# Optimization experiments

Measured on AMD Instinct MI355X. Metric: run time of the kernel, lower is better.

## Reference

```python
"""Hybrid decoder layer: parallel head groups (Hymba-style) of an RG-LRU recurrence (Griffin) and sliding-window GQA with attention sinks (gpt-oss style) plus T5 relative bias and QK-norm, followed by a product-key expert retrieval channel mixer (PEER).

Inputs: x (BATCH, SEQ, D_MODEL) float32 plus per-layer parameters (stacked on a leading DEPTH axis) and one T5 bias table shared by all layers.
Output: (BATCH, SEQ, D_MODEL).
"""
import math
import jax, jax.numpy as jnp
from jax import lax

D_MODEL = 1024
BATCH = 8
SEQ = 2048
DEPTH = 1

D_MIX = D_MODEL
LRU_WIDTH = D_MIX // 2
LRU_BLOCKS = 8
LRU_BLOCK = LRU_WIDTH // LRU_BLOCKS
CONV_WIDTH = 4
LRU_C = 8.0
N_HEADS = 8
N_KV_HEADS = 2
GROUP = N_HEADS // N_KV_HEADS
HEAD_DIM = 64
ATTN_WIDTH = N_HEADS * HEAD_DIM
KV_WIDTH = N_KV_HEADS * HEAD_DIM
WINDOW = 128
BLOCK = 128
N_BUCKETS = 32
MAX_DISTANCE = 128
PEER_HEADS = 8
N_KEYS = 128
N_EXPERTS = N_KEYS * N_KEYS
D_QUERY = 256
D_HALF = D_QUERY // 2
TOPK = 16
PEER_CHUNK = 128
IN_COLS = 2 * LRU_WIDTH + ATTN_WIDTH + 2 * KV_WIDTH
EPS = 1e-6
NEG_INF = -1e30
SCALE = HEAD_DIM ** -0.5


def rmsnorm(x, g):
    xf = x.astype(jnp.float32)
    y = xf * lax.rsqrt(jnp.mean(xf * xf, axis=-1, keepdims=True) + EPS)
    return (y * g.astype(jnp.float32)).astype(x.dtype)


def t5_bucket(rel):
    n = jnp.maximum(rel, 0)
    max_exact = N_BUCKETS // 2
    nf = jnp.maximum(n, 1).astype(jnp.float32)
    large = max_exact + (jnp.log(nf / max_exact) / math.log(MAX_DISTANCE / max_exact)
                         * (N_BUCKETS - max_exact)).astype(jnp.int32)
    large = jnp.minimum(large, N_BUCKETS - 1)
    return jnp.where(n < max_exact, n, large)


def band_bias_and_mask(rel_bias, S):
    nb = S // BLOCK
    i = jnp.arange(BLOCK)[:, None]
    j = jnp.arange(2 * BLOCK)[None, :]
    rel = BLOCK + i - j
    bias = rel_bias.astype(jnp.float32)[t5_bucket(rel)]
    bias = jnp.transpose(bias, (2, 0, 1)).reshape(N_KV_HEADS, GROUP, BLOCK, 2 * BLOCK)
    kpos = jnp.arange(nb)[:, None, None] * BLOCK - BLOCK + j[None]
    mask = (rel >= 0)[None] & (rel < WINDOW)[None] & (kpos >= 0)
    return bias, mask


def rglru_mixer(xb, gb, conv_w, conv_b, w_gate_a, b_gate_a, w_gate_x, b_gate_x, lru_L):
    B, S, _ = xb.shape
    xp = jnp.pad(xb, ((0, 0), (CONV_WIDTH - 1, 0), (0, 0)))
    xc = conv_b
    for tap in range(CONV_WIDTH):
        xc = xc + xp[:, tap:tap + S] * conv_w[tap]
    xblk = xc.reshape(B, S, LRU_BLOCKS, LRU_BLOCK)
    r = jax.nn.sigmoid((jnp.einsum('bsni,nij->bsnj', xblk, w_gate_a) + b_gate_a)
                       .astype(jnp.float32)).reshape(B, S, LRU_WIDTH)
    ig = jax.nn.sigmoid((jnp.einsum('bsni,nij->bsnj', xblk, w_gate_x) + b_gate_x)
                        .astype(jnp.float32)).reshape(B, S, LRU_WIDTH)
    log_a = -LRU_C * r * jax.nn.softplus(-lru_L.astype(jnp.float32))
    a = jnp.exp(log_a)
    b = jnp.sqrt(-jnp.expm1(2.0 * log_a)) * (ig * xc.astype(jnp.float32))

    def combine(c1, c2):
        a1, b1 = c1
        a2, b2 = c2
        return a1 * a2, a2 * b1 + b2

    _, h = lax.associative_scan(combine, (a, b), axis=1)
    return (h * jax.nn.gelu(gb.astype(jnp.float32))).astype(xb.dtype)


def swa_mixer(q, k, v, q_norm_g, k_norm_g, sinks, pos_bias, mask):
    B, S, _ = q.shape
    nb = S // BLOCK
    qh = rmsnorm(q.reshape(B, S, N_HEADS, HEAD_DIM), q_norm_g).astype(jnp.float32)
    kh = rmsnorm(k.reshape(B, S, N_KV_HEADS, HEAD_DIM), k_norm_g).astype(jnp.float32)
    vh = v.reshape(B, S, N_KV_HEADS, HEAD_DIM).astype(jnp.float32)
    qb = qh.reshape(B, nb, BLOCK, N_KV_HEADS, GROUP, HEAD_DIM)

    def band(t):
        tp = jnp.pad(t, ((0, 0), (BLOCK, 0), (0, 0), (0, 0)))
        tp = tp.reshape(B, nb + 1, BLOCK, N_KV_HEADS, HEAD_DIM)
        return jnp.concatenate([tp[:, :-1], tp[:, 1:]], axis=2)

    kw, vw = band(kh), band(vh)
    s = jnp.einsum('bnqhgd,bnkhd->bnhgqk', qb, kw) * SCALE + pos_bias
    s = jnp.where(mask[None, :, None, None], s, NEG_INF)
    sink = sinks.astype(jnp.float32).reshape(N_KV_HEADS, GROUP)[None, None, :, :, None]
    m = jnp.maximum(jnp.max(s, axis=-1), sink)
    p = jnp.exp(s - m[..., None])
    denom = jnp.sum(p, axis=-1) + jnp.exp(sink - m)
    o = jnp.einsum('bnhgqk,bnkhd->bnqhgd', p / denom[..., None], vw)
    return o.reshape(B, S, ATTN_WIDTH).astype(q.dtype)


def peer(xn, w_query, sub_keys, expert_u, expert_v):
    B, S, D = xn.shape
    T = B * S
    xt = xn.reshape(T, D)
    q = (xt @ w_query).reshape(T, PEER_HEADS, 2, D_HALF).astype(jnp.float32)
    s = jnp.einsum('thcd,hcnd->thcn', q, sub_keys.astype(jnp.float32))
    s_top, i_top = lax.top_k(s, TOPK)
    cand = (s_top[:, :, 0, :, None] + s_top[:, :, 1, None, :]).reshape(T, PEER_HEADS, TOPK * TOPK)
    cand_idx = (i_top[:, :, 0, :, None] * N_KEYS + i_top[:, :, 1, None, :]).reshape(T, PEER_HEADS, TOPK * TOPK)
    best, pos = lax.top_k(cand, TOPK)
    idx = jnp.take_along_axis(cand_idx, pos, axis=-1)
    g = jax.nn.softmax(best, axis=-1)
    nchunks = T // PEER_CHUNK

    def chunk(args):
        xc, ic, gc = args
        u = expert_u[ic].astype(jnp.float32)
        act = jnp.einsum('chkd,cd->chk', u, xc.astype(jnp.float32))
        w = gc * jax.nn.gelu(act)
        v = expert_v[ic].astype(jnp.float32)
        return jnp.einsum('chk,chkd->cd', w, v)

    out = lax.map(chunk, (xt.reshape(nchunks, PEER_CHUNK, D),
                          idx.reshape(nchunks, PEER_CHUNK, PEER_HEADS, TOPK),
                          g.reshape(nchunks, PEER_CHUNK, PEER_HEADS, TOPK)))
    return out.reshape(B, S, D).astype(xn.dtype)


def setup_inputs(seed: int = 0) -> dict:
    key = jax.random.key(seed)
    ks = jax.random.split(key, 24)
    f32 = jnp.float32
    nrm = lambda k, shape, scale: jax.random.normal(k, shape, f32) * scale
    gain = lambda k, shape: 1.0 + 0.05 * jax.random.normal(k, shape, f32)
    u = jax.random.uniform(ks[9], (DEPTH, LRU_WIDTH), f32, minval=0.9, maxval=0.999)
    a0 = u ** (1.0 / LRU_C)
    lru_L = jnp.log(a0) - jnp.log1p(-a0)
    return {
        "x": nrm(ks[0], (BATCH, SEQ, D_MODEL), 1.0),
        "ln_mix_g": gain(ks[1], (DEPTH, D_MODEL)),
        "w_in": nrm(ks[2], (DEPTH, D_MODEL, IN_COLS), D_MODEL ** -0.5),
        "conv_w": nrm(ks[3], (DEPTH, CONV_WIDTH, LRU_WIDTH), CONV_WIDTH ** -0.5),
        "conv_b": nrm(ks[4], (DEPTH, LRU_WIDTH), 0.02),
        "w_gate_a": nrm(ks[5], (DEPTH, LRU_BLOCKS, LRU_BLOCK, LRU_BLOCK), LRU_BLOCK ** -0.5),
        "b_gate_a": nrm(ks[6], (DEPTH, LRU_BLOCKS, LRU_BLOCK), 0.02),
        "w_gate_x": nrm(ks[7], (DEPTH, LRU_BLOCKS, LRU_BLOCK, LRU_BLOCK), LRU_BLOCK ** -0.5),
        "b_gate_x": nrm(ks[8], (DEPTH, LRU_BLOCKS, LRU_BLOCK), 0.02),
        "lru_L": lru_L,
        "q_norm_g": gain(ks[10], (DEPTH, HEAD_DIM)),
        "k_norm_g": gain(ks[11], (DEPTH, HEAD_DIM)),
        "sinks": nrm(ks[12], (DEPTH, N_HEADS), 0.5),
        "lru_out_g": gain(ks[13], (DEPTH, LRU_WIDTH)),
        "attn_out_g": gain(ks[14], (DEPTH, ATTN_WIDTH)),
        "w_out": nrm(ks[15], (DEPTH, D_MIX, D_MODEL), D_MIX ** -0.5),
        "ln_ffn_g": gain(ks[16], (DEPTH, D_MODEL)),
        "w_query": nrm(ks[17], (DEPTH, D_MODEL, PEER_HEADS * D_QUERY), D_MODEL ** -0.5),
        "sub_keys": nrm(ks[18], (DEPTH, PEER_HEADS, 2, N_KEYS, D_HALF), D_HALF ** -0.5),
        "expert_u": nrm(ks[19], (DEPTH, N_EXPERTS, D_MODEL), D_MODEL ** -0.5),
        "expert_v": nrm(ks[20], (DEPTH, N_EXPERTS, D_MODEL), (PEER_HEADS * TOPK) ** -0.5),
        "rel_bias": nrm(ks[21], (N_BUCKETS, N_HEADS), 0.5),
    }


def reference(x, ln_mix_g, w_in, conv_w, conv_b, w_gate_a, b_gate_a, w_gate_x, b_gate_x,
              lru_L, q_norm_g, k_norm_g, sinks, lru_out_g, attn_out_g, w_out, ln_ffn_g,
              w_query, sub_keys, expert_u, expert_v, rel_bias):
    S = x.shape[1]
    pos_bias, mask = band_bias_and_mask(rel_bias, S)
    splits = [LRU_WIDTH, 2 * LRU_WIDTH, 2 * LRU_WIDTH + ATTN_WIDTH,
              2 * LRU_WIDTH + ATTN_WIDTH + KV_WIDTH]
    for l in range(DEPTH):
        h = rmsnorm(x, ln_mix_g[l])
        proj = h @ w_in[l]
        xb, gb, q, k, v = jnp.split(proj, splits, axis=-1)
        y_lru = rglru_mixer(xb, gb, conv_w[l], conv_b[l], w_gate_a[l], b_gate_a[l],
                            w_gate_x[l], b_gate_x[l], lru_L[l])
        y_att = swa_mixer(q, k, v, q_norm_g[l], k_norm_g[l], sinks[l], pos_bias, mask)
        mix = jnp.concatenate([rmsnorm(y_lru, lru_out_g[l]), rmsnorm(y_att, attn_out_g[l])], axis=-1)
        x = x + mix @ w_out[l]
        x = x + peer(rmsnorm(x, ln_ffn_g[l]), w_query[l], sub_keys[l], expert_u[l], expert_v[l])
    return x
```

## Files before the change

### kernel.hip

```cpp
#include <hip/hip_runtime.h>
#include <cstdio>
#include <cstdint>

#define LAS __attribute__((address_space(3)))
typedef unsigned short bf16;
typedef short bf16x8 __attribute__((ext_vector_type(8)));
typedef float f32x4 __attribute__((ext_vector_type(4)));
typedef unsigned u32x4 __attribute__((ext_vector_type(4)));
typedef unsigned u32x2 __attribute__((ext_vector_type(2)));

constexpr int D = 1024, BATCH = 8, SEQ = 2048, T = BATCH * SEQ;
constexpr int LRU_W = 512, NBLK = 8, BLK = 64;
constexpr int NH = 8, NKV = 2, HD = 64, ATT_W = 512, KV_W = 128, WIN = 128;
constexpr int PH = 8, NKEYS = 128, DQ = 256, DHALF = 128, TOPK = 16, NEXP = NKEYS * NKEYS;
constexpr int NIN = 1792, NQ = PH * DQ;
constexpr int C_XB = 0, C_GB = 512, C_Q = 1024, C_K = 1536, C_V = 1664;
constexpr float EPS = 1e-6f;

constexpr size_t MiB = 1u << 20;
constexpr size_t WS_CTL = 0, CTL_BYTES = 1 * MiB;
constexpr size_t WS_WINT = 1 * MiB;
constexpr size_t WS_WOUTT = 5 * MiB;
constexpr size_t WS_WQT = 7 * MiB;
constexpr size_t WS_SKB = 11 * MiB;
constexpr size_t WS_WGT = 11 * MiB + 512 * 1024;
constexpr size_t WS_BL = 11 * MiB + 768 * 1024;
constexpr size_t WS_SUS = 11 * MiB + 832 * 1024;
constexpr size_t WS_SVS = 11 * MiB + 896 * 1024;
constexpr size_t WS_R1 = 12 * MiB;
constexpr size_t WS_R1X = 12 * MiB + 64 * 1024;
constexpr size_t WS_R2 = 12 * MiB + 256 * 1024;
constexpr size_t WS_SSQL = 12 * MiB + 512 * 1024;
constexpr size_t WS_SSQA = 13 * MiB;
constexpr size_t WS_SSQ2 = 13 * MiB + 512 * 1024;
constexpr size_t WS_EU = 16 * MiB;
constexpr size_t WS_EV = 48 * MiB;
constexpr size_t WS_X1BF = 80 * MiB;
constexpr size_t WS_MIX = 112 * MiB;
constexpr size_t WS_IDX = 144 * MiB;
constexpr size_t WS_GW = 152 * MiB;
constexpr size_t WS_XBF = 160 * MiB;
constexpr size_t WS_PROJ = 192 * MiB;
constexpr size_t WS_Q = 160 * MiB;
constexpr size_t WS_IDX16 = 240 * MiB;
constexpr size_t WS_W = 232 * MiB;
constexpr size_t WS_PART = 160 * MiB;
constexpr size_t WS_END = 248 * MiB;

__device__ __forceinline__ unsigned f2bf(float f) { unsigned u = __builtin_bit_cast(unsigned, f); return (u + 0x7fffu + ((u >> 16) & 1u)) >> 16; }
__device__ __forceinline__ unsigned pk2(float lo, float hi) { return f2bf(lo) | (f2bf(hi) << 16); }
__device__ __forceinline__ float bf2f(unsigned short b) { return __builtin_bit_cast(float, ((unsigned)b) << 16); }
__device__ __forceinline__ float bflo(unsigned w) { return __builtin_bit_cast(float, w << 16); }
__device__ __forceinline__ float bfhi(unsigned w) { return __builtin_bit_cast(float, w & 0xffff0000u); }
__device__ __forceinline__ float wave_sum(float v) {
#pragma unroll
    for (int o = 1; o < 64; o <<= 1) v += __shfl_xor(v, o);
    return v;
}
__device__ __forceinline__ float gelu_tanh(float x) {
    const float u = 0.7978845608028654f * (x + 0.044715f * x * x * x);
    return x * __builtin_amdgcn_rcpf(1.0f + __expf(-2.0f * u));
}
__device__ __forceinline__ float sigmoidf(float z) { return __builtin_amdgcn_rcpf(1.0f + __expf(-z)); }
typedef int i32x4 __attribute__((ext_vector_type(4)));
#define DPP_I(v, ctrl) __builtin_amdgcn_update_dpp(0, (v), (ctrl), 0xf, 0xf, true)
#define DPP_F(v, ctrl) __builtin_bit_cast(float, __builtin_amdgcn_update_dpp(0, __builtin_bit_cast(int, (v)), (ctrl), 0xf, 0xf, true))
__device__ __forceinline__ int t5_bucket(int n) {
    if (n < 16) return n;
    const int th[15] = {19, 21, 24, 27, 31, 35, 40, 46, 52, 59, 67, 77, 87, 99, 113};
    int b = 16;
#pragma unroll
    for (int i = 0; i < 15; ++i) b += (n >= th[i]) ? 1 : 0;
    return b;
}

struct Ptrs {
    const float *x, *ln_mix_g, *w_in, *conv_w, *conv_b, *w_gate_a, *b_gate_a, *w_gate_x, *b_gate_x, *lru_L, *q_norm_g, *k_norm_g, *sinks, *lru_out_g, *attn_out_g, *w_out, *ln_ffn_g, *w_query, *sub_keys, *expert_u, *expert_v, *rel_bias;
    float* out; unsigned char* ws;
};

__device__ __forceinline__ float row_to_bf16(const float* src, const float* g, bf16* dst, int lane) {
    float ss = 0.f;
#pragma unroll
    for (int j = 0; j < 4; ++j) {
        f32x4 v = *(const f32x4*)(src + 4 * lane + 256 * j);
        ss += (v.x * v.x + v.y * v.y) + (v.z * v.z + v.w * v.w);
        if (g) { const f32x4 gg = *(const f32x4*)(g + 4 * lane + 256 * j); v = v * gg; }
        u32x2 o; o.x = pk2(v.x, v.y); o.y = pk2(v.z, v.w);
        *(u32x2*)(dst + 4 * lane + 256 * j) = o;
    }
    return ss;
}
constexpr float FP8_SU = 256.0f, FP8_SV = 64.0f;
__device__ __forceinline__ void row_to_fp8(const float* src, const float* g, float scale, unsigned char* dst, int lane) {
    u32x4 o;
#pragma unroll
    for (int j = 0; j < 4; ++j) {
        f32x4 v = *(const f32x4*)(src + 16 * lane + 4 * j);
        if (g) { const f32x4 gg = *(const f32x4*)(g + 16 * lane + 4 * j); v = v * gg; }
        v = v * scale;
        int w = 0; w = __builtin_amdgcn_cvt_pk_fp8_f32(v.x, v.y, w, false); w = __builtin_amdgcn_cvt_pk_fp8_f32(v.z, v.w, w, true);
        o[j] = (unsigned)w;
    }
    *(u32x4*)(dst + 16 * lane) = o;
}
__device__ __forceinline__ void expert_rows4(const Ptrs& P, int r0, int lane);
constexpr size_t SLICE_BYTES = (size_t)NEXP * 128;
__device__ __forceinline__ void row_to_fp8_sliced(const float* src, const float* g, float scale, unsigned char* base, int e, int lane) {
    u32x4 o;
#pragma unroll
    for (int j = 0; j < 4; ++j) {
        f32x4 v = *(const f32x4*)(src + 16 * lane + 4 * j) * scale;
        if (g) v = v * *(const f32x4*)(g + 16 * lane + 4 * j);
        int w = 0; w = __builtin_amdgcn_cvt_pk_fp8_f32(v.x, v.y, w, false); w = __builtin_amdgcn_cvt_pk_fp8_f32(v.z, v.w, w, true);
        o[j] = (unsigned)w;
    }
    *(u32x4*)(base + (size_t)(lane >> 3) * SLICE_BYTES + (size_t)e * 128 + 16 * (lane & 7)) = o;
}
__device__ __forceinline__ float wave_max_u(float v) {
    v = fmaxf(v, DPP_F(v, 0xB1)); v = fmaxf(v, DPP_F(v, 0x4E)); v = fmaxf(v, DPP_F(v, 0x141)); v = fmaxf(v, DPP_F(v, 0x140));
    const int i = __builtin_bit_cast(int, v);
    return fmaxf(fmaxf(__builtin_bit_cast(float, __builtin_amdgcn_readlane(i, 0)), __builtin_bit_cast(float, __builtin_amdgcn_readlane(i, 16))),
                 fmaxf(__builtin_bit_cast(float, __builtin_amdgcn_readlane(i, 32)), __builtin_bit_cast(float, __builtin_amdgcn_readlane(i, 48))));
}
struct ExpRows {
    f32x4 v[4][4]; int r0;
    __device__ __forceinline__ void load(const Ptrs& P, int r0_, int lane_) {
        r0 = r0_; int lane = lane_; asm volatile("" : "+v"(lane));
        const bool isv = r0 >= NEXP; const int e0 = isv ? r0 - NEXP : r0;
        const float* src = (isv ? P.expert_v : P.expert_u) + (size_t)e0 * D + 16 * lane;
#pragma unroll
        for (int k = 0; k < 4; ++k)
#pragma unroll
            for (int j = 0; j < 4; ++j) v[k][j] = *(const f32x4*)(src + (size_t)k * D + 4 * j);
    }
    __device__ __forceinline__ void finish(const Ptrs& P, int lane_) {
        int lane = lane_; asm volatile("" : "+v"(lane));
        const bool isv = r0 >= NEXP; const int e0 = isv ? r0 - NEXP : r0;
        unsigned char* base = P.ws + (isv ? WS_EV : WS_EU) + (size_t)(lane >> 3) * SLICE_BYTES + 16 * (lane & 7);
        f32x4 g[4];
        if (!isv) {
#pragma unroll
            for (int j = 0; j < 4; ++j) g[j] = *(const f32x4*)(P.ln_ffn_g + 16 * lane + 4 * j); }
        float* scl = (float*)(P.ws + (isv ? WS_SVS : WS_SUS));
#pragma unroll
        for (int k = 0; k < 4; ++k) { float m = 0.f;
#pragma unroll
            for (int j = 0; j < 4; ++j) { if (!isv) v[k][j] = v[k][j] * g[j]; m = fmaxf(m, fmaxf(fmaxf(fabsf(v[k][j].x), fabsf(v[k][j].y)), fmaxf(fabsf(v[k][j].z), fabsf(v[k][j].w)))); }
            m = fmaxf(wave_max_u(m), 1e-30f);
            const float inv = 127.0f * __builtin_amdgcn_rcpf(m);
            if (lane == 0) scl[e0 + k] = m * (1.0f / 127.0f);
            u32x4 o;
#pragma unroll
            for (int j = 0; j < 4; ++j) { const int q0 = (int)rintf(v[k][j].x * inv), q1 = (int)rintf(v[k][j].y * inv), q2 = (int)rintf(v[k][j].z * inv), q3 = (int)rintf(v[k][j].w * inv);
                o[j] = (unsigned)(q0 & 0xff) | ((unsigned)(q1 & 0xff) << 8) | ((unsigned)(q2 & 0xff) << 16) | ((unsigned)q3 << 24); }
            *(u32x4*)(base + (size_t)(e0 + k) * 128) = o; }
    }
};
__device__ __forceinline__ void expert_rows4(const Ptrs& P, int r0, int lane) { ExpRows A; A.load(P, r0, lane); A.finish(P, lane); }
__device__ __forceinline__ void transpose_item(const float* W, int K, int N, const float* g0, const float* g1, int gsplit, bf16* WT, LAS float* scr, int item, int lane) {
    const int nblk = N / 32, kb = item / nblk, nb = item % nblk, k0 = 64 * kb, n0 = 32 * nb;
#pragma unroll
    for (int i = 0; i < 32; ++i) { const int kk = 2 * i + (lane >> 5); const int k = k0 + kk; const float gk = (k < gsplit) ? g0[k] : g1[k - gsplit];
        scr[kk * 33 + (lane & 31)] = W[(size_t)k * N + n0 + (lane & 31)] * gk; }
    asm volatile("s_waitcnt lgkmcnt(0)" ::: "memory");
    const int c = lane & 7;
#pragma unroll
    for (int j = 0; j < 4; ++j) { const int n = (lane >> 3) + 8 * j; const LAS float* s = scr + (8 * c) * 33 + n;
        u32x4 o; o.x = pk2(s[0 * 33], s[1 * 33]); o.y = pk2(s[2 * 33], s[3 * 33]); o.z = pk2(s[4 * 33], s[5 * 33]); o.w = pk2(s[6 * 33], s[7 * 33]);
        *(u32x4*)(WT + (size_t)(n0 + n) * K + k0 + 8 * c) = o; }
    asm volatile("s_waitcnt lgkmcnt(0)" ::: "memory");
}
__device__ __forceinline__ void p0_prep(const Ptrs& P, int gw, int NGW, int lane, LAS float* scr) {
    unsigned char* ws = P.ws;
    constexpr int I_IN = (D / 64) * (NIN / 32), I_OUT = (D / 64) * (D / 32), I_Q = (D / 64) * (NQ / 32);
    for (int it = gw; it < I_IN + I_OUT + I_Q; it += NGW) {
        int r = it;
        if (r < I_IN) { transpose_item(P.w_in, D, NIN, P.ln_mix_g, P.ln_mix_g, D, (bf16*)(ws + WS_WINT), scr, r, lane); continue; } r -= I_IN;
        if (r < I_OUT) { transpose_item(P.w_out, D, D, P.lru_out_g, P.attn_out_g, LRU_W, (bf16*)(ws + WS_WOUTT), scr, r, lane); continue; } r -= I_OUT;
        transpose_item(P.w_query, D, NQ, P.ln_ffn_g, P.ln_ffn_g, D, (bf16*)(ws + WS_WQT), scr, r, lane);
    }
    for (int r0 = gw * 4; r0 < T; r0 += NGW * 4) {
        f32x4 v[4][4];
#pragma unroll
        for (int k = 0; k < 4; ++k)
#pragma unroll
            for (int j = 0; j < 4; ++j) v[k][j] = *(const f32x4*)(P.x + (size_t)(r0 + k) * D + 4 * lane + 256 * j);
#pragma unroll
        for (int k = 0; k < 4; ++k) { float ss = 0.f;
#pragma unroll
            for (int j = 0; j < 4; ++j) ss += (v[k][j].x * v[k][j].x + v[k][j].y * v[k][j].y) + (v[k][j].z * v[k][j].z + v[k][j].w * v[k][j].w);
            const float r1 = __builtin_amdgcn_rsqf(wave_sum(ss) * (1.0f / D) + EPS);
            if (lane == 0) ((float*)(ws + WS_R1X))[r0 + k] = r1;
            bf16* dst = (bf16*)(ws + WS_XBF) + (size_t)(r0 + k) * D;
#pragma unroll
            for (int j = 0; j < 4; ++j) { u32x2 o; o.x = pk2(v[k][j].x * r1, v[k][j].y * r1); o.y = pk2(v[k][j].z * r1, v[k][j].w * r1); *(u32x2*)(dst + 4 * lane + 256 * j) = o; } }
    }
    for (int e = gw; e < 256; e += NGW) (void)row_to_bf16(P.sub_keys + (size_t)e * D, nullptr, (bf16*)(ws + WS_SKB) + (size_t)e * D, lane);
    for (int e = gw * 64 + lane; e < 2 * NBLK * BLK * BLK + NH * WIN; e += NGW * 64) {
        if (e < 2 * NBLK * BLK * BLK) { const int g = e / (NBLK * BLK * BLK), r = e % (NBLK * BLK * BLK), n = r / (BLK * BLK), j = (r / BLK) % BLK, i = r % BLK;
            const float* W = g ? P.w_gate_x : P.w_gate_a;
            ((bf16*)(ws + WS_WGT))[e] = (bf16)f2bf(W[(size_t)n * BLK * BLK + i * BLK + j]); }
        else { const int q = e - 2 * NBLK * BLK * BLK, h = q / WIN, rel = q % WIN;
            ((float*)(ws + WS_BL))[q] = P.rel_bias[t5_bucket(rel) * NH + h]; }
    }
}
namespace pg8 {
typedef unsigned short bf16_t;
constexpr int BM = 256, BK = 64, HALF = 128, HTB = HALF * BK * 2  , STAGE_BYTES = 8 * HTB, NXCD = 8, WGM = 2;
__host__ __device__ __forceinline__ int lds_byte(int r, int c) { const int st = (r >> 4) * 2 + (c >> 5), rr = r & 15, cc = c & 31, ob = rr * 64 + cc * 2; return st * 1024 + (ob ^ (((ob >> 9) & 1) << 5)); }
__host__ __device__ __forceinline__ void stage_rc(int b, int& R, int& C) { const int st = b / 1024, sb = b % 1024, swz = sb ^ (((sb >> 9) & 1) << 5); R = (st >> 1) * 16 + swz / 64; C = (st & 1) * 32 + (swz % 64) / 2; }
__host__ __device__ __forceinline__ int perm32(int rho) { const int n = rho >> 4, i = rho & 15; return 8 * (i >> 2) + 4 * n + (i & 3); }
struct Unit { int pm, pn; };
struct Gemm { const bf16_t* A; const bf16_t* Bt; int M, N, K; };
struct StaticOrder {
    int nM, nN, nwg, G, c;
    __host__ __device__ void init(int M, int N, int G_, int c_) { nM = M / BM; nN = N / BM; nwg = nM * nN; G = G_; c = c_; }
    __host__ __device__ bool next(int i, Unit& u) const {
        const long L = (long)i * G + c; if (L >= nwg) return false;
        int wgid = (int)L; { const int q = nwg / NXCD, r = nwg % NXCD, xcd = wgid % NXCD, off = wgid / NXCD; wgid = (xcd < r ? xcd * (q + 1) : r * (q + 1) + (xcd - r) * q) + off; }
        const int nig = WGM * nN, gid = wgid / nig, fm = gid * WGM, gsz = (nM - fm) < WGM ? (nM - fm) : WGM;
        u.pm = fm + ((wgid % nig) % gsz); u.pn = (wgid % nig) / gsz; return true;
    }
    __device__ __forceinline__ void a_ready(const Unit&) const {}
    __device__ __forceinline__ void done(const Unit&) const {}
};
struct OneUnit {
    Unit u;
    __device__ __forceinline__ bool next(int i, Unit& o) const { if (i != 0) return false; o = u; return true; }
    __device__ __forceinline__ void a_ready(const Unit&) const {}
    __device__ __forceinline__ void done(const Unit&) const {}
};
__device__ __forceinline__ unsigned cvt_pk_bf16(float lo, float hi) { unsigned r; asm volatile("v_cvt_pk_bf16_f32 %0, %1, %2" : "=v"(r) : "v"(lo), "v"(hi)); return r; }

struct EpiRowBf16 {
    static constexpr bool PERM = true, MID = false;
    bf16_t* O; int ldc; const float* rs;
    __device__ __forceinline__ void mid(f32x4 (&)[2][2][4][2], const Unit&, int, int, int, int) const {}
    __device__ __forceinline__ void operator()(const f32x4 (&acc)[2][2][4][2], const Unit& u, int wr, int wc, int fr, int fq) const {
        const int row0 = u.pm * BM + wr * 64 + fr, col0 = u.pn * BM + wc * 32 + 8 * fq;
#pragma unroll
        for (int ai = 0; ai < 2; ++ai)
#pragma unroll
            for (int m = 0; m < 4; ++m) { const int row = row0 + ai * HALF + m * 16; const float sc = rs ? rs[row] : 1.0f; bf16_t* rowp = O + (size_t)row * ldc + col0;
#pragma unroll
                for (int bj = 0; bj < 2; ++bj) { const f32x4 v0 = acc[ai][bj][m][0] * sc, v1 = acc[ai][bj][m][1] * sc;
                    u32x4 w; w.x = cvt_pk_bf16(v0[0], v0[1]); w.y = cvt_pk_bf16(v0[2], v0[3]); w.z = cvt_pk_bf16(v1[0], v1[1]); w.w = cvt_pk_bf16(v1[2], v1[3]);
                    *(u32x4*)(rowp + bj * HALF) = w; } }
    }
};
typedef float f32x2v __attribute__((ext_vector_type(2)));
struct EpiOut {
    static constexpr bool PERM = true, MID = true;
    const bf16_t* xbf; float* x1; bf16_t* x1bf; float* ssq2; const LAS f32x2v* rsl; const LAS float* rxl;
    __device__ __forceinline__ void mid(f32x4 (&acc)[2][2][4][2], const Unit&, int wr, int, int fr, int) const {
#pragma unroll
        for (int ai = 0; ai < 2; ++ai)
#pragma unroll
            for (int m = 0; m < 4; ++m) { const float ratio = rsl[ai * HALF + wr * 64 + m * 16 + fr].x;
#pragma unroll
                for (int bj = 0; bj < 2; ++bj)
#pragma unroll
                    for (int n = 0; n < 2; ++n) acc[ai][bj][m][n] = acc[ai][bj][m][n] * ratio; }
    }
    __device__ __forceinline__ void operator()(const f32x4 (&acc)[2][2][4][2], const Unit& u, int wr, int wc, int fr, int fq) const {
        const int col0 = u.pn * BM + wc * 32 + 8 * fq;
#pragma unroll
        for (int ai = 0; ai < 2; ++ai) {
            u32x2 xw[4][2][2];
#pragma unroll
            for (int m = 0; m < 4; ++m) { const size_t off = (size_t)(u.pm * BM + ai * HALF + wr * 64 + m * 16 + fr) * D + col0;
#pragma unroll
                for (int bj = 0; bj < 2; ++bj)
#pragma unroll
                    for (int n = 0; n < 2; ++n) xw[m][bj][n] = *(const u32x2*)(xbf + off + bj * HALF + n * 4); }
#pragma unroll
            for (int m = 0; m < 4; ++m) { const int r = ai * HALF + wr * 64 + m * 16 + fr; const float ratt = rsl[r].y, rx = rxl[r]; const int row = u.pm * BM + r; const size_t off = (size_t)row * D + col0; float ss = 0.f;
#pragma unroll
                for (int bj = 0; bj < 2; ++bj)
#pragma unroll
                    for (int n = 0; n < 2; ++n) { const u32x2 w2 = xw[m][bj][n]; const f32x4 xs = (f32x4){__builtin_bit_cast(float, w2.x << 16), __builtin_bit_cast(float, w2.x & 0xffff0000u), __builtin_bit_cast(float, w2.y << 16), __builtin_bit_cast(float, w2.y & 0xffff0000u)} * rx;
                        const f32x4 o = xs + acc[ai][bj][m][n] * ratt;
                        u32x2 w; w.x = cvt_pk_bf16(o[0], o[1]); w.y = cvt_pk_bf16(o[2], o[3]); *(u32x2*)(x1bf + off + bj * HALF + n * 4) = w;
                        ss += (o[0] * o[0] + o[1] * o[1]) + (o[2] * o[2] + o[3] * o[3]); }
                ss += __shfl_xor(ss, 16); ss += __shfl_xor(ss, 32);
                if (fq == 0) ssq2[(size_t)row * 16 + u.pn * 4 + wc] = ss; }
        }
    }
};

template <class Epi, class Sched, bool ALIGN_EPI = false, bool SP2 = false>
__device__ __forceinline__ void gemm_phase(LAS unsigned char* lds, const Gemm g, const Sched& S, const Epi& E) {
    const int tid = threadIdx.x, wid = __builtin_amdgcn_readfirstlane(tid >> 6), lane = tid & 63, wr = wid >> 2, wc = wid & 3, fr = lane & 15, fq = lane >> 4;
    const int K = g.K, nt = K / BK;
    unsigned voffA[2], voffB[2];
#pragma unroll
    for (int i = 0; i < 2; ++i) { int R, C; stage_rc(tid * 16 + i * 8192, R, C); const int Rb = Epi::PERM ? ((R & ~31) + perm32(R & 31)) : R;
        voffA[i] = (unsigned)(R * K + C) * 2u; voffB[i] = (unsigned)(Rb * K + C) * 2u; }
    const size_t kstep = (size_t)(BK * 2);
    const size_t hstep = (size_t)HALF * K * 2;
    const size_t tstep = 2 * hstep;
    const unsigned ldsw = (unsigned)wid * 1024u;
    const int aoff = lds_byte(wr * 64 + fr, fq * 8), boff = lds_byte(wc * 32 + fr, fq * 8);
#define PG8_SA(b, h) (((b) * 2 + (h)) * HTB)
#define PG8_SB(b, h) ((4 + (b) * 2 + (h)) * HTB)
#define PG8_STAGE(bufoff, gbase, voff) do { _Pragma("unroll") for (int _i = 0; _i < 2; ++_i) \
        __builtin_amdgcn_global_load_lds((const unsigned*)((const char*)(gbase) + (voff)[_i]), (LAS unsigned*)(lds + (bufoff) + ldsw + _i * 8192), 16, 0, 0); } while (0)
#define PG8_LDA(dst, b, h) do { _Pragma("unroll") for (int m = 0; m < 4; ++m) _Pragma("unroll") for (int k = 0; k < 2; ++k) dst[m][k] = *(const LAS bf16x8*)(lds + PG8_SA(b, h) + aoff + m * 2048 + k * 1024); } while (0)
#define PG8_LDB(dst, b, h) do { _Pragma("unroll") for (int n = 0; n < 2; ++n) _Pragma("unroll") for (int k = 0; k < 2; ++k) dst[n][k] = *(const LAS bf16x8*)(lds + PG8_SB(b, h) + boff + n * 2048 + k * 1024); } while (0)
#define PG8_MMA(ai, bj, At, Bt) do { __builtin_amdgcn_s_setprio(1); _Pragma("unroll") for (int m = 0; m < 4; ++m) _Pragma("unroll") for (int n = 0; n < 2; ++n) _Pragma("unroll") for (int k = 0; k < 2; ++k) \
        acc[ai][bj][m][n] = __builtin_amdgcn_mfma_f32_16x16x32_bf16(Bt[n][k], At[m][k], acc[ai][bj][m][n], 0, 0, 0); __builtin_amdgcn_s_setprio(0); } while (0)
#define PG8_WAIT_V(n) asm volatile("s_waitcnt vmcnt(" #n ")" ::: "memory")
#define PG8_WAIT_L(n) asm volatile("s_waitcnt lgkmcnt(" #n ")" ::: "memory")
#define PG8_BAR __builtin_amdgcn_s_barrier()
#define PG8_SCHED __builtin_amdgcn_sched_barrier(0)
    Unit cur, nxt; int ui = 0;
    if (!S.next(0, cur)) return;
    f32x4 acc[2][2][4][2];
#pragma unroll
    for (int a = 0; a < 2; ++a)
#pragma unroll
        for (int b = 0; b < 2; ++b)
#pragma unroll
            for (int m = 0; m < 4; ++m)
#pragma unroll
                for (int n = 0; n < 2; ++n) acc[a][b][m][n] = (f32x4){0.f, 0.f, 0.f, 0.f};
    bf16x8 At[4][2], B0[2][2], B1[2][2];
    const char* cA = (const char*)g.A + (size_t)cur.pm * tstep; const char* cB = (const char*)g.Bt + (size_t)cur.pn * tstep;
    S.a_ready(cur);
    if constexpr (SP2) {
        PG8_STAGE(PG8_SB(0, 0), cB, voffB); PG8_STAGE(PG8_SB(0, 1), cB + hstep, voffB); PG8_STAGE(PG8_SA(0, 0), cA, voffA); PG8_STAGE(PG8_SA(0, 1), cA + hstep, voffA);
        if (wr == 1) PG8_BAR;
        PG8_WAIT_V(2); PG8_BAR;
        PG8_STAGE(PG8_SB(1, 0), cB + kstep, voffB); PG8_STAGE(PG8_SA(1, 0), cA + kstep, voffA); PG8_STAGE(PG8_SB(1, 1), cB + hstep + kstep, voffB);
        PG8_WAIT_V(6); PG8_BAR;
    } else {
        PG8_STAGE(PG8_SB(0, 0), cB, voffB); PG8_STAGE(PG8_SA(0, 0), cA, voffA); PG8_STAGE(PG8_SB(0, 1), cB + hstep, voffB); PG8_STAGE(PG8_SA(0, 1), cA + hstep, voffA);
        if (wr == 1) PG8_BAR;
        PG8_WAIT_V(4); PG8_BAR;
        PG8_STAGE(PG8_SB(1, 0), cB + kstep, voffB); PG8_STAGE(PG8_SA(1, 0), cA + kstep, voffA); PG8_STAGE(PG8_SB(1, 1), cB + hstep + kstep, voffB);
        PG8_WAIT_V(6); PG8_BAR;
    }
    for (;;) {
        const bool has_next = S.next(ui + 1, nxt);
        const char* nA = has_next ? (const char*)g.A + (size_t)nxt.pm * tstep : cA; const char* nB = has_next ? (const char*)g.Bt + (size_t)nxt.pn * tstep : cB;
        for (int t = 0; t < nt; t += 2) {
            const bool last = (t == nt - 2);
            const char* a1 = cA + (size_t)(t + 1) * kstep;
            const char* a2 = last ? nA : cA + (size_t)(t + 2) * kstep; const char* b2 = last ? nB : cB + (size_t)(t + 2) * kstep;
            const char* a3 = a2 + kstep; const char* b3 = b2 + kstep;
            if (last && has_next) S.a_ready(nxt);
            if (Epi::MID && t == nt / 2) { E.mid(acc, cur, wr, wc, fr, fq); PG8_WAIT_L(0); PG8_SCHED; }
            if constexpr (SP2) {
            PG8_LDB(B0, 0, 0); PG8_LDB(B1, 0, 1); PG8_SCHED; PG8_LDA(At, 0, 0); PG8_STAGE(PG8_SA(1, 1), a1 + hstep, voffA);
            PG8_WAIT_V(8); PG8_WAIT_L(0); PG8_BAR; PG8_MMA(0, 0, At, B0); PG8_MMA(0, 1, At, B1); PG8_BAR; PG8_SCHED;
            PG8_LDA(At, 0, 1); PG8_STAGE(PG8_SB(0, 0), b2, voffB); PG8_STAGE(PG8_SB(0, 1), b2 + hstep, voffB); PG8_STAGE(PG8_SA(0, 0), a2, voffA);
            PG8_WAIT_V(8); PG8_WAIT_L(0); PG8_BAR; PG8_MMA(1, 0, At, B0); PG8_MMA(1, 1, At, B1); PG8_BAR; PG8_SCHED;
            PG8_LDB(B0, 1, 0); PG8_LDB(B1, 1, 1); PG8_SCHED; PG8_LDA(At, 1, 0); PG8_STAGE(PG8_SA(0, 1), a2 + hstep, voffA);
            PG8_WAIT_V(8); PG8_WAIT_L(0); PG8_BAR; PG8_MMA(0, 0, At, B0); PG8_MMA(0, 1, At, B1); PG8_BAR; PG8_SCHED;
            PG8_LDA(At, 1, 1); PG8_STAGE(PG8_SB(1, 0), b3, voffB); PG8_STAGE(PG8_SB(1, 1), b3 + hstep, voffB); PG8_STAGE(PG8_SA(1, 0), a3, voffA);
            PG8_WAIT_V(8); PG8_WAIT_L(0); PG8_BAR; PG8_MMA(1, 0, At, B0); PG8_MMA(1, 1, At, B1); PG8_BAR; PG8_SCHED;
            } else {
            PG8_LDB(B0, 0, 0); PG8_SCHED; PG8_LDA(At, 0, 0); PG8_STAGE(PG8_SA(1, 1), a1 + hstep, voffA);
            PG8_WAIT_L(8); PG8_BAR; PG8_WAIT_L(0); PG8_MMA(0, 0, At, B0); PG8_BAR; PG8_SCHED;
            PG8_LDB(B1, 0, 1); PG8_STAGE(PG8_SB(0, 0), b2, voffB);
            PG8_BAR; PG8_WAIT_L(0); PG8_MMA(0, 1, At, B1); PG8_BAR;
            PG8_LDA(At, 0, 1); PG8_STAGE(PG8_SA(0, 0), a2, voffA);
            PG8_BAR; PG8_WAIT_L(0); PG8_MMA(1, 0, At, B0); PG8_BAR; PG8_SCHED;
            PG8_STAGE(PG8_SB(0, 1), b2 + hstep, voffB);
            PG8_WAIT_V(6); PG8_BAR; PG8_MMA(1, 1, At, B1); PG8_BAR;
            PG8_LDB(B0, 1, 0); PG8_SCHED; PG8_LDA(At, 1, 0); PG8_STAGE(PG8_SA(0, 1), a2 + hstep, voffA);
            PG8_WAIT_L(8); PG8_BAR; PG8_WAIT_L(0); PG8_MMA(0, 0, At, B0); PG8_BAR; PG8_SCHED;
            PG8_LDB(B1, 1, 1); PG8_STAGE(PG8_SB(1, 0), b3, voffB);
            PG8_BAR; PG8_WAIT_L(0); PG8_MMA(0, 1, At, B1); PG8_BAR;
            PG8_LDA(At, 1, 1); PG8_STAGE(PG8_SA(1, 0), a3, voffA);
            PG8_BAR; PG8_WAIT_L(0); PG8_MMA(1, 0, At, B0); PG8_BAR; PG8_SCHED;
            PG8_STAGE(PG8_SB(1, 1), b3 + hstep, voffB);
            PG8_WAIT_V(6); PG8_BAR; PG8_MMA(1, 1, At, B1); PG8_BAR;
            }
        }
        if constexpr (ALIGN_EPI) { if (wr == 0) PG8_BAR; }
        E(acc, cur, wr, wc, fr, fq); S.done(cur);
        if (!has_next) break;
#pragma unroll
        for (int a = 0; a < 2; ++a)
#pragma unroll
            for (int b = 0; b < 2; ++b)
#pragma unroll
                for (int m = 0; m < 4; ++m)
#pragma unroll
                    for (int n = 0; n < 2; ++n) acc[a][b][m][n] = (f32x4){0.f, 0.f, 0.f, 0.f};
        cur = nxt; cA = nA; cB = nB; ++ui;
        if constexpr (ALIGN_EPI) { if (wr == 1) PG8_BAR; }
    }
    PG8_WAIT_V(0);
    if constexpr (!ALIGN_EPI) { if (wr == 0) PG8_BAR; }
    PG8_BAR;
#undef PG8_SA
#undef PG8_SB
#undef PG8_STAGE
#undef PG8_LDA
#undef PG8_LDB
#undef PG8_MMA
#undef PG8_WAIT_V
#undef PG8_WAIT_L
#undef PG8_BAR
#undef PG8_SCHED
}
}

#define XB_TMO      128
#define XB_XCNT(j)  (256  + 64 * (j))
#define XB_XSUB(j)  (1280 + 64 * (j))
#define XB_XGEN(j)  (2304 + 64 * (j))
#define XB_TOP      3328
#define XB_TOPGEN   3392
#define XCD_BAR_WORDS 3456
#define XB_SPIN_CAP (1u << 18)
__device__ __forceinline__ unsigned xb_ld(unsigned* p)              { return __hip_atomic_load(p, __ATOMIC_RELAXED, __HIP_MEMORY_SCOPE_AGENT); }
__device__ __forceinline__ unsigned xb_add(unsigned* p, unsigned v) { return __hip_atomic_fetch_add(p, v, __ATOMIC_RELAXED, __HIP_MEMORY_SCOPE_AGENT); }
__device__ __forceinline__ unsigned xb_xcc_id() { return (unsigned)__builtin_amdgcn_s_getreg((3 << 11) | 20) & 0xFu; }
#define XB_SPIN(cond, bar) do { unsigned _sp = 0; while (cond) { __builtin_amdgcn_s_sleep(1); \
    if ((++_sp & 255u) == 0u) { if (xb_ld(&(bar)[XB_TMO])) break; if (_sp > XB_SPIN_CAP) { atomicAdd(&(bar)[XB_TMO], 1u); break; } } } } while (0)
struct XcdBarrier { unsigned* bar; unsigned x; volatile LAS unsigned* st; };
__device__ __forceinline__ XcdBarrier xcd_barrier_post(unsigned* bar, volatile LAS unsigned* st) {
    XcdBarrier b; b.bar = bar; b.x = xb_xcc_id(); b.st = st;
    if (threadIdx.x == 0) (void)xb_add(&bar[XB_XCNT(b.x)], 1u);
    return b;
}
__device__ __forceinline__ void xcd_barrier_complete(unsigned* bar, unsigned x, unsigned& nloc, unsigned& nx) {
    const unsigned G = gridDim.x * gridDim.y * gridDim.z;
    unsigned sum, cnt, mine, sp = 0u;
    for (;;) {
        sum = 0u; cnt = 0u; mine = 0u;
#pragma unroll
        for (unsigned j = 0; j < 16; ++j) { const unsigned c = xb_ld(&bar[XB_XCNT(j)]); sum += c; cnt += (c > 0u) ? 1u : 0u; mine = (j == x) ? c : mine; }
        if (sum == G) break;
        __builtin_amdgcn_s_sleep(1);
        if ((++sp & 255u) == 0u) { if (xb_ld(&bar[XB_TMO])) break; if (sp > XB_SPIN_CAP) { atomicAdd(&bar[XB_TMO], 1u); break; } }
    }
    nloc = mine > 0u ? mine : 1u; nx = cnt > 0u ? cnt : 1u;
}
__device__ __forceinline__ void xcd_barrier(const XcdBarrier& b) {
    asm volatile("s_waitcnt vmcnt(0)" ::: "memory");
    __syncthreads();
    if (threadIdx.x == 0) {
        unsigned* bar = b.bar;
        __builtin_amdgcn_s_waitcnt(0);
        unsigned nloc = b.st[0], nx = b.st[1];
        if (nloc == 0u) { xcd_barrier_complete(bar, b.x, nloc, nx); b.st[0] = nloc; b.st[1] = nx; }
        const unsigned old = xb_add(&bar[XB_XSUB(b.x)], 1u);
        const unsigned gen = old / nloc;
        if (old + 1u == (gen + 1u) * nloc) {
            __builtin_amdgcn_fence(__ATOMIC_RELEASE, "agent");
            asm volatile("s_waitcnt vmcnt(0)" ::: "memory");
            const unsigned og = xb_add(&bar[XB_TOP], 1u);
            const unsigned tg = og / nx;
            if (og + 1u == (tg + 1u) * nx) xb_add(&bar[XB_TOPGEN], 1u);
            else XB_SPIN(xb_ld(&bar[XB_TOPGEN]) == tg, bar);
            __builtin_amdgcn_fence(__ATOMIC_ACQUIRE, "agent");
            xb_add(&bar[XB_XGEN(b.x)], 1u);
            asm volatile("s_waitcnt vmcnt(0)" ::: "memory");
        } else {
            XB_SPIN(xb_ld(&bar[XB_XGEN(b.x)]) == gen, bar);
            __builtin_amdgcn_fence(__ATOMIC_ACQUIRE, "agent");
            asm volatile("s_waitcnt vmcnt(0)" ::: "memory");
        }
    }
    __syncthreads();
}

constexpr int NWAVES = 8;
constexpr int RING_BYTES = 131072, MISC_OFF = RING_BYTES, RS_OFF = RING_BYTES + 512, LDS_BYTES = 147456;
constexpr int CW_BAR = 4096;
constexpr int CW_ATTQ = 64;

__device__ __forceinline__ float dpp_add(float v, float o) { return v + o; }
__device__ __forceinline__ float row16_sum(float v) {
    v += DPP_F(v, 0xB1); v += DPP_F(v, 0x4E); v += DPP_F(v, 0x141); v += DPP_F(v, 0x140); return v;
}
__device__ __forceinline__ float wave_sum_u(float v) {
    v = row16_sum(v);
    const int i = __builtin_bit_cast(int, v);
    return (__builtin_bit_cast(float, __builtin_amdgcn_readlane(i, 0)) + __builtin_bit_cast(float, __builtin_amdgcn_readlane(i, 16))) +
           (__builtin_bit_cast(float, __builtin_amdgcn_readlane(i, 32)) + __builtin_bit_cast(float, __builtin_amdgcn_readlane(i, 48)));
}
typedef __bf16 bf16x2_t __attribute__((ext_vector_type(2)));
__device__ __forceinline__ float dot2(unsigned a, unsigned b, float acc) { return __builtin_amdgcn_fdot2_f32_bf16(__builtin_bit_cast(bf16x2_t, a), __builtin_bit_cast(bf16x2_t, b), acc, false); }

__device__ __forceinline__ void unpack8(const u32x4 w, float (&f)[8]) {
#pragma unroll
    for (int i = 0; i < 4; ++i) { f[2 * i] = bflo(w[i]); f[2 * i + 1] = bfhi(w[i]); }
}
typedef float f32x2 __attribute__((ext_vector_type(2)));
constexpr int CW_QU = 8192, CW_QV = 8192 + 512;
template <int M> __device__ __forceinline__ float xor_lane(float v) {
    if (M < 32) return __builtin_bit_cast(float, __builtin_amdgcn_ds_swizzle(__builtin_bit_cast(int, v), (M << 10) | 0x1f));
    return __shfl_xor(v, M);
}
__device__ __forceinline__ float fsel(int m, float a, float b) { return __builtin_bit_cast(float, (__builtin_bit_cast(int, a) & m) | (__builtin_bit_cast(int, b) & ~m)); }
__device__ __forceinline__ void fp8x16_to_f32(const u32x4 w, float (&f)[16]) {
#pragma unroll
    for (int q = 0; q < 4; ++q) { const f32x2 lo = __builtin_amdgcn_cvt_pk_f32_fp8((int)w[q], false), hi = __builtin_amdgcn_cvt_pk_f32_fp8((int)w[q], true);
        f[4 * q] = lo.x; f[4 * q + 1] = lo.y; f[4 * q + 2] = hi.x; f[4 * q + 3] = hi.y; }
}
template <int WHICH> struct SliceTok {
    u32x4 vv[16]; f32x2 o; float r0, r1, wsc; int t, ia, ib, wd;
    __device__ __forceinline__ void idx(const Ptrs& P, int t_, int lane) { const unsigned short* ip = (const unsigned short*)(P.ws + WS_IDX16) + (size_t)t_ * 128; ia = ip[(unsigned)lane]; ib = ip[(unsigned)(64 + lane)]; }
    __device__ __forceinline__ void load(const Ptrs& P, int t_, int j, int lane) {
        t = t_;
        const unsigned char* ws = P.ws;
        const int sl = lane >> 3, p = lane & 7;
        const unsigned char* TAB = ws + (WHICH ? WS_EV : WS_EU) + (size_t)j * SLICE_BYTES;
        const int baddr = 4 * sl;
        if (WHICH == 1) { wd = ((const int*)(ws + WS_W))[(unsigned)(t * 32 + (lane & 31))]; wsc = ((const float*)(ws + WS_R1))[t];
            const int col = 128 * j + 16 * p + 8 * ((lane >> 5) & 1) + 4 * ((lane >> 4) & 1) + 2 * ((lane >> 3) & 1); { const unsigned xw = *(const unsigned*)((const bf16*)(ws + WS_X1BF) + (size_t)t * D + (unsigned)col); o = (f32x2){bflo(xw), bfhi(xw)}; } }
#pragma unroll
        for (int i = 0; i < 16; ++i) { const int e = __builtin_amdgcn_ds_bpermute(baddr + 32 * (i & 7), (i < 8) ? ia : ib); vv[i] = *(const u32x4*)(TAB + (unsigned)(e * 128 + 16 * p)); }
    }
    __device__ __forceinline__ void compute(int lane, const LAS unsigned char* xqp, float sx) {
        const int sl = lane >> 3;
        const int baddr = 4 * sl;
        if (WHICH == 0) {
            const i32x4 xq = *(const LAS i32x4*)xqp;
            int d[16];
#pragma unroll
            for (int i = 0; i < 16; ++i) { int a = 0;
#pragma unroll
                for (int q = 0; q < 4; ++q) a = __builtin_amdgcn_sdot4((int)vv[i][q], xq[q], a, false);
                d[i] = a; }
#pragma unroll
            for (int st = 0; st < 3; ++st) { const int M = 1 << st, n = 8 >> st; const int hm = (lane & M) ? -1 : 0;
#pragma unroll
                for (int i = 0; i < 8; ++i) if (i < n) { const int keep = (d[n + i] & hm) | (d[i] & ~hm), send = (d[i] & hm) | (d[n + i] & ~hm);
                    d[i] = keep + ((st == 0) ? DPP_I(send, 0xB1) : (st == 1) ? DPP_I(send, 0x4E) : __builtin_amdgcn_ds_swizzle(send, (4 << 10) | 0x1f)); } }
            r0 = (float)d[0] * sx; r1 = (float)d[1] * sx;
            (void)baddr;
        } else {
            int wq[4];
#pragma unroll
            for (int b = 0; b < 4; ++b) wq[b] = __builtin_amdgcn_ds_bpermute(16 * sl + 4 * b, wd);
            int acc[16];
#pragma unroll
            for (int c = 0; c < 16; ++c) acc[c] = 0;
#pragma unroll
            for (int b = 0; b < 4; ++b)
#pragma unroll
                for (int q = 0; q < 4; ++q) { const unsigned r0_ = vv[4 * b][q], r1_ = vv[4 * b + 1][q], r2_ = vv[4 * b + 2][q], r3_ = vv[4 * b + 3][q];
                    const unsigned t01l = __builtin_amdgcn_perm(r1_, r0_, 0x05010400u), t01h = __builtin_amdgcn_perm(r1_, r0_, 0x07030602u);
                    const unsigned t23l = __builtin_amdgcn_perm(r3_, r2_, 0x05010400u), t23h = __builtin_amdgcn_perm(r3_, r2_, 0x07030602u);
                    const unsigned c0 = __builtin_amdgcn_perm(t23l, t01l, 0x05040100u), c1 = __builtin_amdgcn_perm(t23l, t01l, 0x07060302u);
                    const unsigned c2 = __builtin_amdgcn_perm(t23h, t01h, 0x05040100u), c3 = __builtin_amdgcn_perm(t23h, t01h, 0x07060302u);
                    acc[4 * q] = __builtin_amdgcn_sdot4((int)c0, wq[b], acc[4 * q], false); acc[4 * q + 1] = __builtin_amdgcn_sdot4((int)c1, wq[b], acc[4 * q + 1], false);
                    acc[4 * q + 2] = __builtin_amdgcn_sdot4((int)c2, wq[b], acc[4 * q + 2], false); acc[4 * q + 3] = __builtin_amdgcn_sdot4((int)c3, wq[b], acc[4 * q + 3], false); }
#pragma unroll
            for (int st = 0; st < 3; ++st) { const int M = 32 >> st, n = 8 >> st; const int hm = (lane & M) ? -1 : 0;
#pragma unroll
                for (int i = 0; i < 8; ++i) if (i < n) { const int keep = (acc[n + i] & hm) | (acc[i] & ~hm), send = (acc[i] & hm) | (acc[n + i] & ~hm);
                    acc[i] = keep + ((st == 0) ? __shfl_xor(send, 32) : (st == 1) ? __builtin_amdgcn_ds_swizzle(send, (16 << 10) | 0x1f) : __builtin_amdgcn_ds_swizzle(send, (8 << 10) | 0x1f)); } }
            r0 = (float)acc[0] * wsc; r1 = (float)acc[1] * wsc;
        }
    }
    __device__ __forceinline__ void store(const Ptrs& P, int j, int lane) {
        const int sl = lane >> 3, p = lane & 7;
        if (WHICH == 0) { const int i0 = 8 * (lane & 1) + 4 * ((lane >> 1) & 1) + 2 * ((lane >> 2) & 1);
            float* pp = (float*)(P.ws + WS_PART) + ((size_t)j * T + t) * 128;
            pp[(unsigned)(8 * i0 + sl)] = r0; pp[(unsigned)(8 * i0 + 8 + sl)] = r1; }
        else { const int col = 128 * j + 16 * p + 8 * ((lane >> 5) & 1) + 4 * ((lane >> 4) & 1) + 2 * ((lane >> 3) & 1);
            f32x2 q = o; q.x += r0; q.y += r1; *(f32x2*)(P.out + (size_t)t * D + (unsigned)col) = q; }
    }
};
template <int WHICH> __device__ __forceinline__ void p6_sliced(const Ptrs& P, LAS unsigned char* lds, volatile LAS unsigned* MISC, unsigned* ctl, int tid, int lane, int wave) {
    const int my = (int)(xb_xcc_id() & 7u);
    LAS unsigned char* XQ = lds + wave * 1024;
    LAS float* SX = (LAS float*)(lds + 8192 + wave * 32);
    for (int off = 0; off < 8; ++off) {
        const int j = (my + off) & 7;
        unsigned* head = ctl + (WHICH ? CW_QV : CW_QU) + 64 * j;
        for (;;) {
            if (tid == 0) MISC[1] = atomicAdd(head, 1u);
            __syncthreads();
            const int blk = (int)MISC[1];
            __syncthreads();
            if (blk >= T / 64) break;
            const int t0 = blk * 64 + wave * 8;
            int la = lane; asm volatile("" : "+v"(la));
            SliceTok<WHICH> A, B;
            A.idx(P, t0, la); B.idx(P, t0 + 1, la);
            A.load(P, t0, j, la);
            if (WHICH == 0) {
                const bf16* xb = (const bf16*)(P.ws + WS_X1BF) + (size_t)(t0 + (la >> 3)) * D + (unsigned)(128 * j + 16 * (la & 7));
                const u32x4 xw0 = *(const u32x4*)xb, xw1 = *(const u32x4*)(xb + 8);
                float xf[16]; { float t8[8]; unpack8(xw0, t8);
#pragma unroll
                    for (int i = 0; i < 8; ++i) xf[i] = t8[i];
                    unpack8(xw1, t8);
#pragma unroll
                    for (int i = 0; i < 8; ++i) xf[8 + i] = t8[i]; }
                float mx = 0.f;
#pragma unroll
                for (int i = 0; i < 16; ++i) mx = fmaxf(mx, fabsf(xf[i]));
                mx = fmaxf(mx, DPP_F(mx, 0xB1)); mx = fmaxf(mx, DPP_F(mx, 0x4E)); mx = fmaxf(mx, DPP_F(mx, 0x141));
                mx = fmaxf(mx, 1e-30f);
                const float xinv = 127.0f * __builtin_amdgcn_rcpf(mx);
                i32x4 xq;
#pragma unroll
                for (int q = 0; q < 4; ++q) { const int q0 = (int)rintf(xf[4 * q] * xinv), q1 = (int)rintf(xf[4 * q + 1] * xinv), q2 = (int)rintf(xf[4 * q + 2] * xinv), q3 = (int)rintf(xf[4 * q + 3] * xinv);
                    xq[q] = (int)((unsigned)(q0 & 0xff) | ((unsigned)(q1 & 0xff) << 8) | ((unsigned)(q2 & 0xff) << 16) | ((unsigned)q3 << 24)); }
                *(LAS i32x4*)(XQ + 16 * la) = xq;
                if ((la & 7) == 0) SX[la >> 3] = mx * (1.0f / 127.0f);
            }
            const LAS unsigned char* xqp = XQ + 16 * (la & 7);
#pragma unroll
            for (int n = 0; n < 8; n += 2) {
                B.load(P, t0 + n + 1, j, la);
                if (n + 2 < 8) A.idx(P, t0 + n + 2, la);
                A.compute(la, xqp + 128 * n, (WHICH == 0) ? SX[n] : 0.f); A.store(P, j, la);
                if (n + 2 < 8) { A.load(P, t0 + n + 2, j, la); B.idx(P, t0 + n + 3, la); }
                B.compute(la, xqp + 128 * (n + 1), (WHICH == 0) ? SX[n + 1] : 0.f); B.store(P, j, la);
            }
        }
    }
}

__device__ __forceinline__ void p6_v2(const Ptrs& P, volatile LAS unsigned* MISC, unsigned* ctl, int tid, int lane, int wave) {
    const int my = (int)(xb_xcc_id() & 7u);
    const unsigned char* ws = P.ws;
    constexpr int PD = 6;
    for (int off = 0; off < 8; ++off) {
        const int j = (my + off) & 7;
        unsigned* head = ctl + CW_QV + 64 * j;
        const unsigned char* TAB = ws + WS_EV + (size_t)j * SLICE_BYTES;
        for (;;) {
            if (tid == 0) MISC[1] = atomicAdd(head, 1u);
            __syncthreads();
            const int blk = (int)MISC[1];
            __syncthreads();
            if (blk >= T / 64) break;
            int la = lane; asm volatile("" : "+v"(la));
            const int t = blk * 64 + wave * 8 + (la >> 3);
            const unsigned pb = 16u * (unsigned)(la & 7);
            const unsigned char* idp = ws + WS_IDX16 + (unsigned)(t * 256);
            const unsigned char* wp = ws + WS_W + (unsigned)(t * 128);
            u32x4 ids[16];
#pragma unroll
            for (int c = 0; c < 16; ++c) ids[c] = *(const u32x4*)(idp + 16 * c);
            u32x4 vv[PD + 1][4];
#define P6V_ISSUE(q_) do { _Pragma("unroll") for (int e_ = 0; e_ < 4; ++e_) { const int k_ = 4 * (q_) + e_; const unsigned word = ids[k_ >> 3][(k_ & 7) >> 1]; \
                const unsigned ex = (k_ & 1) ? (word >> 16) : (word & 0xffffu); vv[(q_) % (PD + 1)][e_] = *(const u32x4*)(TAB + (ex * 128u + pb)); } } while (0)
#pragma unroll
            for (int q = 0; q < PD; ++q) P6V_ISSUE(q);
            const u32x4 xr0 = *(const u32x4*)((const bf16*)(ws + WS_X1BF) + (size_t)t * D + (unsigned)(128 * j) + pb), xr1 = *(const u32x4*)((const bf16*)(ws + WS_X1BF) + (size_t)t * D + (unsigned)(128 * j) + pb + 8);
            const float wsc = ((const float*)(ws + WS_R1))[t];
            u32x4 wq[8];
#pragma unroll
            for (int c = 0; c < 8; ++c) wq[c] = *(const u32x4*)(wp + 16 * c);
            int acc[16];
#pragma unroll
            for (int c = 0; c < 16; ++c) acc[c] = 0;
#pragma unroll
            for (int q = 0; q < 32; ++q) {
                if (q + PD < 32) P6V_ISSUE(q + PD);
                const int wv = (int)wq[q >> 2][q & 3];
#pragma unroll
                for (int d = 0; d < 4; ++d) { const unsigned r0_ = vv[q % (PD + 1)][0][d], r1_ = vv[q % (PD + 1)][1][d], r2_ = vv[q % (PD + 1)][2][d], r3_ = vv[q % (PD + 1)][3][d];
                    const unsigned t01l = __builtin_amdgcn_perm(r1_, r0_, 0x05010400u), t01h = __builtin_amdgcn_perm(r1_, r0_, 0x07030602u);
                    const unsigned t23l = __builtin_amdgcn_perm(r3_, r2_, 0x05010400u), t23h = __builtin_amdgcn_perm(r3_, r2_, 0x07030602u);
                    const unsigned c0 = __builtin_amdgcn_perm(t23l, t01l, 0x05040100u), c1 = __builtin_amdgcn_perm(t23l, t01l, 0x07060302u);
                    const unsigned c2 = __builtin_amdgcn_perm(t23h, t01h, 0x05040100u), c3 = __builtin_amdgcn_perm(t23h, t01h, 0x07060302u);
                    acc[4 * d] = __builtin_amdgcn_sdot4((int)c0, wv, acc[4 * d], false); acc[4 * d + 1] = __builtin_amdgcn_sdot4((int)c1, wv, acc[4 * d + 1], false);
                    acc[4 * d + 2] = __builtin_amdgcn_sdot4((int)c2, wv, acc[4 * d + 2], false); acc[4 * d + 3] = __builtin_amdgcn_sdot4((int)c3, wv, acc[4 * d + 3], false); }
            }
#undef P6V_ISSUE
            float xf[16]; { float t8[8]; unpack8(xr0, t8);
#pragma unroll
                for (int i = 0; i < 8; ++i) xf[i] = t8[i];
                unpack8(xr1, t8);
#pragma unroll
                for (int i = 0; i < 8; ++i) xf[8 + i] = t8[i]; }
            float* op = P.out + (size_t)t * D + (unsigned)(128 * j) + pb;
#pragma unroll
            for (int c4 = 0; c4 < 4; ++c4) *(f32x4*)(op + 4 * c4) = (f32x4){xf[4 * c4] + (float)acc[4 * c4] * wsc, xf[4 * c4 + 1] + (float)acc[4 * c4 + 1] * wsc, xf[4 * c4 + 2] + (float)acc[4 * c4 + 2] * wsc, xf[4 * c4 + 3] + (float)acc[4 * c4 + 3] * wsc};
        }
    }
}

__device__ __forceinline__ void p6_v3(const Ptrs& P, LAS unsigned char* lds, int bx, int lane, int wave) {
    const unsigned char* ws = P.ws;
    constexpr int NB = 8;
    const int j = bx & 7, wi = (bx >> 3) * 8 + wave, T0 = wi * 64;
    const unsigned char* TAB = ws + WS_EV + (size_t)j * SLICE_BYTES;
    LAS unsigned char* buf = lds + wave * 6144;
    int la = lane; asm volatile("" : "+v"(la));
    const int g = la >> 3;
    const unsigned pb = 16u * (unsigned)(la & 7);
#define V3_FETCH(b_, r0_, r1_, r2_) do { const unsigned char* ip_ = ws + WS_IDX16 + (unsigned)((T0 + 8 * (b_)) * 256) + 16u * (unsigned)la; r0_ = *(const u32x4*)ip_; r1_ = *(const u32x4*)(ip_ + 1024); \
        r2_ = *(const u32x4*)(ws + WS_W + (unsigned)((T0 + 8 * (b_)) * 128) + 16u * (unsigned)la); } while (0)
#define V3_PARK(b_, r0_, r1_, r2_) do { LAS unsigned char* d_ = buf + ((b_) & 1) * 3072; *(LAS u32x4*)(d_ + 16 * la) = r0_; *(LAS u32x4*)(d_ + 1024 + 16 * la) = r1_; *(LAS u32x4*)(d_ + 2048 + 16 * la) = r2_; } while (0)
    u32x4 f0, f1, f2;
    V3_FETCH(0, f0, f1, f2); V3_PARK(0, f0, f1, f2);
    u32x4 V00, V01, V02, V03, V10, V11, V12, V13, V20, V21, V22, V23, V30, V31, V32, V33, V40, V41, V42, V43, V50, V51, V52, V53, V60, V61, V62, V63, V70, V71, V72, V73;
#define V3_ISSUE(S_, bsel_, tq_) do { const u32x2 e2_ = *(const LAS u32x2*)(buf + (bsel_) * 3072 + g * 256 + 8 * (tq_)); \
        V##S_##0 = *(const u32x4*)(TAB + ((e2_.x & 0xffffu) * 128u + pb)); V##S_##1 = *(const u32x4*)(TAB + ((e2_.x >> 16) * 128u + pb)); \
        V##S_##2 = *(const u32x4*)(TAB + ((e2_.y & 0xffffu) * 128u + pb)); V##S_##3 = *(const u32x4*)(TAB + ((e2_.y >> 16) * 128u + pb)); } while (0)
#define V3_MAC(S_, q_) do { const int wv = *(const LAS int*)(buf + bs * 3072 + 2048 + g * 128 + 4 * (q_)); \
        _Pragma("unroll") for (int d = 0; d < 4; ++d) { const unsigned r0_ = V##S_##0[d], r1_ = V##S_##1[d], r2_ = V##S_##2[d], r3_ = V##S_##3[d]; \
            const unsigned t01l = __builtin_amdgcn_perm(r1_, r0_, 0x05010400u), t01h = __builtin_amdgcn_perm(r1_, r0_, 0x07030602u); \
            const unsigned t23l = __builtin_amdgcn_perm(r3_, r2_, 0x05010400u), t23h = __builtin_amdgcn_perm(r3_, r2_, 0x07030602u); \
            const unsigned c0 = __builtin_amdgcn_perm(t23l, t01l, 0x05040100u), c1 = __builtin_amdgcn_perm(t23l, t01l, 0x07060302u); \
            const unsigned c2 = __builtin_amdgcn_perm(t23h, t01h, 0x05040100u), c3 = __builtin_amdgcn_perm(t23h, t01h, 0x07060302u); \
            acc[4 * d] = __builtin_amdgcn_sdot4((int)c0, wv, acc[4 * d], false); acc[4 * d + 1] = __builtin_amdgcn_sdot4((int)c1, wv, acc[4 * d + 1], false); \
            acc[4 * d + 2] = __builtin_amdgcn_sdot4((int)c2, wv, acc[4 * d + 2], false); acc[4 * d + 3] = __builtin_amdgcn_sdot4((int)c3, wv, acc[4 * d + 3], false); } } while (0)
    V3_ISSUE(0, 0, 0);
    V3_ISSUE(1, 0, 1);
    V3_ISSUE(2, 0, 2);
    V3_ISSUE(3, 0, 3);
    V3_ISSUE(4, 0, 4);
    V3_ISSUE(5, 0, 5);
#pragma unroll 1
    for (int b = 0; b < NB; ++b) {
        int acc[16];
#pragma unroll
        for (int c = 0; c < 16; ++c) acc[c] = 0;
        const int bs = b & 1, t = T0 + 8 * b + g;
        const bf16* xrp = (const bf16*)(ws + WS_X1BF) + (size_t)t * D + (unsigned)(128 * j) + pb;
        const u32x4 xr0 = *(const u32x4*)xrp, xr1 = *(const u32x4*)(xrp + 8);
        const float wsc = ((const float*)(ws + WS_R1))[t];
        V3_FETCH((b + 1) & 7, f0, f1, f2);
        V3_ISSUE(6, bs, 6); V3_MAC(0, 0);
        V3_ISSUE(7, bs, 7); V3_MAC(1, 1);
        V3_ISSUE(0, bs, 8); V3_MAC(2, 2);
        V3_ISSUE(1, bs, 9); V3_MAC(3, 3);
        V3_ISSUE(2, bs, 10); V3_MAC(4, 4);
        V3_ISSUE(3, bs, 11); V3_MAC(5, 5);
        V3_ISSUE(4, bs, 12); V3_MAC(6, 6);
        V3_ISSUE(5, bs, 13); V3_MAC(7, 7);
        V3_PARK(b + 1, f0, f1, f2);
        V3_ISSUE(6, bs, 14); V3_MAC(0, 8);
        V3_ISSUE(7, bs, 15); V3_MAC(1, 9);
        V3_ISSUE(0, bs, 16); V3_MAC(2, 10);
        V3_ISSUE(1, bs, 17); V3_MAC(3, 11);
        V3_ISSUE(2, bs, 18); V3_MAC(4, 12);
        V3_ISSUE(3, bs, 19); V3_MAC(5, 13);
        V3_ISSUE(4, bs, 20); V3_MAC(6, 14);
        V3_ISSUE(5, bs, 21); V3_MAC(7, 15);
        V3_ISSUE(6, bs, 22); V3_MAC(0, 16);
        V3_ISSUE(7, bs, 23); V3_MAC(1, 17);
        V3_ISSUE(0, bs, 24); V3_MAC(2, 18);
        V3_ISSUE(1, bs, 25); V3_MAC(3, 19);
        V3_ISSUE(2, bs, 26); V3_MAC(4, 20);
        V3_ISSUE(3, bs, 27); V3_MAC(5, 21);
        V3_ISSUE(4, bs, 28); V3_MAC(6, 22);
        V3_ISSUE(5, bs, 29); V3_MAC(7, 23);
        V3_ISSUE(6, bs, 30); V3_MAC(0, 24);
        V3_ISSUE(7, bs, 31); V3_MAC(1, 25);
        V3_ISSUE(0, bs ^ 1, 0); V3_MAC(2, 26);
        V3_ISSUE(1, bs ^ 1, 1); V3_MAC(3, 27);
        V3_ISSUE(2, bs ^ 1, 2); V3_MAC(4, 28);
        V3_ISSUE(3, bs ^ 1, 3); V3_MAC(5, 29);
        V3_ISSUE(4, bs ^ 1, 4); V3_MAC(6, 30);
        V3_ISSUE(5, bs ^ 1, 5); V3_MAC(7, 31);
        float xf[16]; { float t8[8]; unpack8(xr0, t8);
#pragma unroll
            for (int i = 0; i < 8; ++i) xf[i] = t8[i];
            unpack8(xr1, t8);
#pragma unroll
            for (int i = 0; i < 8; ++i) xf[8 + i] = t8[i]; }
        float* op = P.out + (size_t)t * D + (unsigned)(128 * j) + pb;
#pragma unroll
        for (int c4 = 0; c4 < 4; ++c4) { *(f32x4*)(op + 4 * c4) = (f32x4){xf[4 * c4] + (float)acc[4 * c4] * wsc, xf[4 * c4 + 1] + (float)acc[4 * c4 + 1] * wsc, xf[4 * c4 + 2] + (float)acc[4 * c4 + 2] * wsc, xf[4 * c4 + 3] + (float)acc[4 * c4 + 3] * wsc};
        }
    }
#undef V3_MAC
#undef V3_FETCH
#undef V3_PARK
#undef V3_ISSUE
}

__device__ __forceinline__ void p6_u3(const Ptrs& P, LAS unsigned char* lds, int bx, int lane, int wave) {
    const unsigned char* ws = P.ws;
    constexpr int NB = 8;
    const int j = bx & 7, wi = (bx >> 3) * 8 + wave, T0 = wi * 64;
    const unsigned char* TAB = ws + WS_EU + (size_t)j * SLICE_BYTES;
    LAS unsigned char* buf = lds + wave * 8192;
    int la = lane; asm volatile("" : "+v"(la));
    const int sl = la >> 3, pc = la & 7;
    const unsigned pb = 16u * (unsigned)pc;
    const int i0 = 8 * (la & 1) + 4 * ((la >> 1) & 1) + 2 * ((la >> 2) & 1);
#define U3_FETCH(b_) do { const unsigned char* ip_ = ws + WS_IDX16 + (unsigned)((T0 + 8 * (b_)) * 256) + 16u * (unsigned)la; f0 = *(const u32x4*)ip_; f1 = *(const u32x4*)(ip_ + 1024); \
        const bf16* xb_ = (const bf16*)(ws + WS_X1BF) + (size_t)(T0 + 8 * (b_) + (la >> 3)) * D + (unsigned)(128 * j + 16 * (la & 7)); x0 = *(const u32x4*)xb_; x1 = *(const u32x4*)(xb_ + 8); } while (0)
#define U3_PARK(b_) do { LAS unsigned char* d_ = buf + ((b_) & 1) * 4096; *(LAS u32x4*)(d_ + 16 * la) = f0; *(LAS u32x4*)(d_ + 1024 + 16 * la) = f1; \
        float xf[16]; { float t8[8]; unpack8(x0, t8); _Pragma("unroll") for (int i = 0; i < 8; ++i) xf[i] = t8[i]; unpack8(x1, t8); _Pragma("unroll") for (int i = 0; i < 8; ++i) xf[8 + i] = t8[i]; } \
        float mx = 0.f; _Pragma("unroll") for (int i = 0; i < 16; ++i) mx = fmaxf(mx, fabsf(xf[i])); \
        mx = fmaxf(mx, DPP_F(mx, 0xB1)); mx = fmaxf(mx, DPP_F(mx, 0x4E)); mx = fmaxf(mx, DPP_F(mx, 0x141)); mx = fmaxf(mx, 1e-30f); \
        const float xinv = 127.0f * __builtin_amdgcn_rcpf(mx); i32x4 xq_; \
        _Pragma("unroll") for (int q = 0; q < 4; ++q) { const int q0 = (int)rintf(xf[4 * q] * xinv), q1 = (int)rintf(xf[4 * q + 1] * xinv), q2 = (int)rintf(xf[4 * q + 2] * xinv), q3 = (int)rintf(xf[4 * q + 3] * xinv); \
            xq_[q] = (int)((unsigned)(q0 & 0xff) | ((unsigned)(q1 & 0xff) << 8) | ((unsigned)(q2 & 0xff) << 16) | ((unsigned)q3 << 24)); } \
        *(LAS i32x4*)(d_ + 2048 + 16 * la) = xq_; if ((la & 7) == 0) *(LAS float*)(d_ + 3072 + 4 * (la >> 3)) = mx * (1.0f / 127.0f); } while (0)
    u32x4 f0, f1, x0, x1;
    u32x4 A0, A1, A2, A3, A4, A5, A6, A7, A8, A9, A10, A11, A12, A13, A14, A15;
    u32x4 B0, B1, B2, B3, B4, B5, B6, B7, B8, B9, B10, B11, B12, B13, B14, B15;
    U3_FETCH(0); U3_PARK(0);
    { const LAS unsigned char* ip_ = buf + (0) * 4096 + 0 * 256 + 32 * sl; const u32x4 e0_ = *(const LAS u32x4*)ip_, e1_ = *(const LAS u32x4*)(ip_ + 16);
        A0 = *(const u32x4*)(TAB + ((e0_[0] & 0xffffu) * 128u + pb));
        A1 = *(const u32x4*)(TAB + ((e0_[0] >> 16) * 128u + pb));
        A2 = *(const u32x4*)(TAB + ((e0_[1] & 0xffffu) * 128u + pb));
        A3 = *(const u32x4*)(TAB + ((e0_[1] >> 16) * 128u + pb));
        A4 = *(const u32x4*)(TAB + ((e0_[2] & 0xffffu) * 128u + pb));
        A5 = *(const u32x4*)(TAB + ((e0_[2] >> 16) * 128u + pb));
        A6 = *(const u32x4*)(TAB + ((e0_[3] & 0xffffu) * 128u + pb));
        A7 = *(const u32x4*)(TAB + ((e0_[3] >> 16) * 128u + pb));
        A8 = *(const u32x4*)(TAB + ((e1_[0] & 0xffffu) * 128u + pb));
        A9 = *(const u32x4*)(TAB + ((e1_[0] >> 16) * 128u + pb));
        A10 = *(const u32x4*)(TAB + ((e1_[1] & 0xffffu) * 128u + pb));
        A11 = *(const u32x4*)(TAB + ((e1_[1] >> 16) * 128u + pb));
        A12 = *(const u32x4*)(TAB + ((e1_[2] & 0xffffu) * 128u + pb));
        A13 = *(const u32x4*)(TAB + ((e1_[2] >> 16) * 128u + pb));
        A14 = *(const u32x4*)(TAB + ((e1_[3] & 0xffffu) * 128u + pb));
        A15 = *(const u32x4*)(TAB + ((e1_[3] >> 16) * 128u + pb));
    }
#pragma unroll 1
    for (int b = 0; b < NB; ++b) {
        const int bs = b & 1;
        U3_FETCH((b + 1) & 7);
        { const LAS unsigned char* ip_ = buf + (bs) * 4096 + 1 * 256 + 32 * sl; const u32x4 e0_ = *(const LAS u32x4*)ip_, e1_ = *(const LAS u32x4*)(ip_ + 16);
            B0 = *(const u32x4*)(TAB + ((e0_[0] & 0xffffu) * 128u + pb));
            B1 = *(const u32x4*)(TAB + ((e0_[0] >> 16) * 128u + pb));
            B2 = *(const u32x4*)(TAB + ((e0_[1] & 0xffffu) * 128u + pb));
            B3 = *(const u32x4*)(TAB + ((e0_[1] >> 16) * 128u + pb));
            B4 = *(const u32x4*)(TAB + ((e0_[2] & 0xffffu) * 128u + pb));
            B5 = *(const u32x4*)(TAB + ((e0_[2] >> 16) * 128u + pb));
            B6 = *(const u32x4*)(TAB + ((e0_[3] & 0xffffu) * 128u + pb));
            B7 = *(const u32x4*)(TAB + ((e0_[3] >> 16) * 128u + pb));
            B8 = *(const u32x4*)(TAB + ((e1_[0] & 0xffffu) * 128u + pb));
            B9 = *(const u32x4*)(TAB + ((e1_[0] >> 16) * 128u + pb));
            B10 = *(const u32x4*)(TAB + ((e1_[1] & 0xffffu) * 128u + pb));
            B11 = *(const u32x4*)(TAB + ((e1_[1] >> 16) * 128u + pb));
            B12 = *(const u32x4*)(TAB + ((e1_[2] & 0xffffu) * 128u + pb));
            B13 = *(const u32x4*)(TAB + ((e1_[2] >> 16) * 128u + pb));
            B14 = *(const u32x4*)(TAB + ((e1_[3] & 0xffffu) * 128u + pb));
            B15 = *(const u32x4*)(TAB + ((e1_[3] >> 16) * 128u + pb));
        }
        { const i32x4 xq = *(const LAS i32x4*)(buf + bs * 4096 + 2048 + 0 * 128 + 16 * pc); const float sx = *(const LAS float*)(buf + bs * 4096 + 3072 + 4 * 0);
            int d[16];
            d[0] = __builtin_amdgcn_sdot4((int)A0[3], xq[3], __builtin_amdgcn_sdot4((int)A0[2], xq[2], __builtin_amdgcn_sdot4((int)A0[1], xq[1], __builtin_amdgcn_sdot4((int)A0[0], xq[0], 0, false), false), false), false);
            d[1] = __builtin_amdgcn_sdot4((int)A1[3], xq[3], __builtin_amdgcn_sdot4((int)A1[2], xq[2], __builtin_amdgcn_sdot4((int)A1[1], xq[1], __builtin_amdgcn_sdot4((int)A1[0], xq[0], 0, false), false), false), false);
            d[2] = __builtin_amdgcn_sdot4((int)A2[3], xq[3], __builtin_amdgcn_sdot4((int)A2[2], xq[2], __builtin_amdgcn_sdot4((int)A2[1], xq[1], __builtin_amdgcn_sdot4((int)A2[0], xq[0], 0, false), false), false), false);
            d[3] = __builtin_amdgcn_sdot4((int)A3[3], xq[3], __builtin_amdgcn_sdot4((int)A3[2], xq[2], __builtin_amdgcn_sdot4((int)A3[1], xq[1], __builtin_amdgcn_sdot4((int)A3[0], xq[0], 0, false), false), false), false);
            d[4] = __builtin_amdgcn_sdot4((int)A4[3], xq[3], __builtin_amdgcn_sdot4((int)A4[2], xq[2], __builtin_amdgcn_sdot4((int)A4[1], xq[1], __builtin_amdgcn_sdot4((int)A4[0], xq[0], 0, false), false), false), false);
            d[5] = __builtin_amdgcn_sdot4((int)A5[3], xq[3], __builtin_amdgcn_sdot4((int)A5[2], xq[2], __builtin_amdgcn_sdot4((int)A5[1], xq[1], __builtin_amdgcn_sdot4((int)A5[0], xq[0], 0, false), false), false), false);
            d[6] = __builtin_amdgcn_sdot4((int)A6[3], xq[3], __builtin_amdgcn_sdot4((int)A6[2], xq[2], __builtin_amdgcn_sdot4((int)A6[1], xq[1], __builtin_amdgcn_sdot4((int)A6[0], xq[0], 0, false), false), false), false);
            d[7] = __builtin_amdgcn_sdot4((int)A7[3], xq[3], __builtin_amdgcn_sdot4((int)A7[2], xq[2], __builtin_amdgcn_sdot4((int)A7[1], xq[1], __builtin_amdgcn_sdot4((int)A7[0], xq[0], 0, false), false), false), false);
            d[8] = __builtin_amdgcn_sdot4((int)A8[3], xq[3], __builtin_amdgcn_sdot4((int)A8[2], xq[2], __builtin_amdgcn_sdot4((int)A8[1], xq[1], __builtin_amdgcn_sdot4((int)A8[0], xq[0], 0, false), false), false), false);
            d[9] = __builtin_amdgcn_sdot4((int)A9[3], xq[3], __builtin_amdgcn_sdot4((int)A9[2], xq[2], __builtin_amdgcn_sdot4((int)A9[1], xq[1], __builtin_amdgcn_sdot4((int)A9[0], xq[0], 0, false), false), false), false);
            d[10] = __builtin_amdgcn_sdot4((int)A10[3], xq[3], __builtin_amdgcn_sdot4((int)A10[2], xq[2], __builtin_amdgcn_sdot4((int)A10[1], xq[1], __builtin_amdgcn_sdot4((int)A10[0], xq[0], 0, false), false), false), false);
            d[11] = __builtin_amdgcn_sdot4((int)A11[3], xq[3], __builtin_amdgcn_sdot4((int)A11[2], xq[2], __builtin_amdgcn_sdot4((int)A11[1], xq[1], __builtin_amdgcn_sdot4((int)A11[0], xq[0], 0, false), false), false), false);
            d[12] = __builtin_amdgcn_sdot4((int)A12[3], xq[3], __builtin_amdgcn_sdot4((int)A12[2], xq[2], __builtin_amdgcn_sdot4((int)A12[1], xq[1], __builtin_amdgcn_sdot4((int)A12[0], xq[0], 0, false), false), false), false);
            d[13] = __builtin_amdgcn_sdot4((int)A13[3], xq[3], __builtin_amdgcn_sdot4((int)A13[2], xq[2], __builtin_amdgcn_sdot4((int)A13[1], xq[1], __builtin_amdgcn_sdot4((int)A13[0], xq[0], 0, false), false), false), false);
            d[14] = __builtin_amdgcn_sdot4((int)A14[3], xq[3], __builtin_amdgcn_sdot4((int)A14[2], xq[2], __builtin_amdgcn_sdot4((int)A14[1], xq[1], __builtin_amdgcn_sdot4((int)A14[0], xq[0], 0, false), false), false), false);
            d[15] = __builtin_amdgcn_sdot4((int)A15[3], xq[3], __builtin_amdgcn_sdot4((int)A15[2], xq[2], __builtin_amdgcn_sdot4((int)A15[1], xq[1], __builtin_amdgcn_sdot4((int)A15[0], xq[0], 0, false), false), false), false);
            _Pragma("unroll") for (int st = 0; st < 3; ++st) { const int M = 1 << st, nn = 8 >> st; const int hm = (la & M) ? -1 : 0;
                _Pragma("unroll") for (int i = 0; i < 8; ++i) if (i < nn) { const int keep = (d[nn + i] & hm) | (d[i] & ~hm), send = (d[i] & hm) | (d[nn + i] & ~hm);
                    d[i] = keep + ((st == 0) ? DPP_I(send, 0xB1) : (st == 1) ? DPP_I(send, 0x4E) : __builtin_amdgcn_ds_swizzle(send, (4 << 10) | 0x1f)); } }
            float* pp = (float*)(P.ws + WS_PART) + ((size_t)j * T + (unsigned)(T0 + 8 * b + 0)) * 128;
            *(f32x2*)(pp + (unsigned)(16 * sl + i0)) = (f32x2){(float)d[0] * sx, (float)d[1] * sx}; }
        { const LAS unsigned char* ip_ = buf + (bs) * 4096 + 2 * 256 + 32 * sl; const u32x4 e0_ = *(const LAS u32x4*)ip_, e1_ = *(const LAS u32x4*)(ip_ + 16);
            A0 = *(const u32x4*)(TAB + ((e0_[0] & 0xffffu) * 128u + pb));
            A1 = *(const u32x4*)(TAB + ((e0_[0] >> 16) * 128u + pb));
            A2 = *(const u32x4*)(TAB + ((e0_[1] & 0xffffu) * 128u + pb));
            A3 = *(const u32x4*)(TAB + ((e0_[1] >> 16) * 128u + pb));
            A4 = *(const u32x4*)(TAB + ((e0_[2] & 0xffffu) * 128u + pb));
            A5 = *(const u32x4*)(TAB + ((e0_[2] >> 16) * 128u + pb));
            A6 = *(const u32x4*)(TAB + ((e0_[3] & 0xffffu) * 128u + pb));
            A7 = *(const u32x4*)(TAB + ((e0_[3] >> 16) * 128u + pb));
            A8 = *(const u32x4*)(TAB + ((e1_[0] & 0xffffu) * 128u + pb));
            A9 = *(const u32x4*)(TAB + ((e1_[0] >> 16) * 128u + pb));
            A10 = *(const u32x4*)(TAB + ((e1_[1] & 0xffffu) * 128u + pb));
            A11 = *(const u32x4*)(TAB + ((e1_[1] >> 16) * 128u + pb));
            A12 = *(const u32x4*)(TAB + ((e1_[2] & 0xffffu) * 128u + pb));
            A13 = *(const u32x4*)(TAB + ((e1_[2] >> 16) * 128u + pb));
            A14 = *(const u32x4*)(TAB + ((e1_[3] & 0xffffu) * 128u + pb));
            A15 = *(const u32x4*)(TAB + ((e1_[3] >> 16) * 128u + pb));
        }
        { const i32x4 xq = *(const LAS i32x4*)(buf + bs * 4096 + 2048 + 1 * 128 + 16 * pc); const float sx = *(const LAS float*)(buf + bs * 4096 + 3072 + 4 * 1);
            int d[16];
            d[0] = __builtin_amdgcn_sdot4((int)B0[3], xq[3], __builtin_amdgcn_sdot4((int)B0[2], xq[2], __builtin_amdgcn_sdot4((int)B0[1], xq[1], __builtin_amdgcn_sdot4((int)B0[0], xq[0], 0, false), false), false), false);
            d[1] = __builtin_amdgcn_sdot4((int)B1[3], xq[3], __builtin_amdgcn_sdot4((int)B1[2], xq[2], __builtin_amdgcn_sdot4((int)B1[1], xq[1], __builtin_amdgcn_sdot4((int)B1[0], xq[0], 0, false), false), false), false);
            d[2] = __builtin_amdgcn_sdot4((int)B2[3], xq[3], __builtin_amdgcn_sdot4((int)B2[2], xq[2], __builtin_amdgcn_sdot4((int)B2[1], xq[1], __builtin_amdgcn_sdot4((int)B2[0], xq[0], 0, false), false), false), false);
            d[3] = __builtin_amdgcn_sdot4((int)B3[3], xq[3], __builtin_amdgcn_sdot4((int)B3[2], xq[2], __builtin_amdgcn_sdot4((int)B3[1], xq[1], __builtin_amdgcn_sdot4((int)B3[0], xq[0], 0, false), false), false), false);
            d[4] = __builtin_amdgcn_sdot4((int)B4[3], xq[3], __builtin_amdgcn_sdot4((int)B4[2], xq[2], __builtin_amdgcn_sdot4((int)B4[1], xq[1], __builtin_amdgcn_sdot4((int)B4[0], xq[0], 0, false), false), false), false);
            d[5] = __builtin_amdgcn_sdot4((int)B5[3], xq[3], __builtin_amdgcn_sdot4((int)B5[2], xq[2], __builtin_amdgcn_sdot4((int)B5[1], xq[1], __builtin_amdgcn_sdot4((int)B5[0], xq[0], 0, false), false), false), false);
            d[6] = __builtin_amdgcn_sdot4((int)B6[3], xq[3], __builtin_amdgcn_sdot4((int)B6[2], xq[2], __builtin_amdgcn_sdot4((int)B6[1], xq[1], __builtin_amdgcn_sdot4((int)B6[0], xq[0], 0, false), false), false), false);
            d[7] = __builtin_amdgcn_sdot4((int)B7[3], xq[3], __builtin_amdgcn_sdot4((int)B7[2], xq[2], __builtin_amdgcn_sdot4((int)B7[1], xq[1], __builtin_amdgcn_sdot4((int)B7[0], xq[0], 0, false), false), false), false);
            d[8] = __builtin_amdgcn_sdot4((int)B8[3], xq[3], __builtin_amdgcn_sdot4((int)B8[2], xq[2], __builtin_amdgcn_sdot4((int)B8[1], xq[1], __builtin_amdgcn_sdot4((int)B8[0], xq[0], 0, false), false), false), false);
            d[9] = __builtin_amdgcn_sdot4((int)B9[3], xq[3], __builtin_amdgcn_sdot4((int)B9[2], xq[2], __builtin_amdgcn_sdot4((int)B9[1], xq[1], __builtin_amdgcn_sdot4((int)B9[0], xq[0], 0, false), false), false), false);
            d[10] = __builtin_amdgcn_sdot4((int)B10[3], xq[3], __builtin_amdgcn_sdot4((int)B10[2], xq[2], __builtin_amdgcn_sdot4((int)B10[1], xq[1], __builtin_amdgcn_sdot4((int)B10[0], xq[0], 0, false), false), false), false);
            d[11] = __builtin_amdgcn_sdot4((int)B11[3], xq[3], __builtin_amdgcn_sdot4((int)B11[2], xq[2], __builtin_amdgcn_sdot4((int)B11[1], xq[1], __builtin_amdgcn_sdot4((int)B11[0], xq[0], 0, false), false), false), false);
            d[12] = __builtin_amdgcn_sdot4((int)B12[3], xq[3], __builtin_amdgcn_sdot4((int)B12[2], xq[2], __builtin_amdgcn_sdot4((int)B12[1], xq[1], __builtin_amdgcn_sdot4((int)B12[0], xq[0], 0, false), false), false), false);
            d[13] = __builtin_amdgcn_sdot4((int)B13[3], xq[3], __builtin_amdgcn_sdot4((int)B13[2], xq[2], __builtin_amdgcn_sdot4((int)B13[1], xq[1], __builtin_amdgcn_sdot4((int)B13[0], xq[0], 0, false), false), false), false);
            d[14] = __builtin_amdgcn_sdot4((int)B14[3], xq[3], __builtin_amdgcn_sdot4((int)B14[2], xq[2], __builtin_amdgcn_sdot4((int)B14[1], xq[1], __builtin_amdgcn_sdot4((int)B14[0], xq[0], 0, false), false), false), false);
            d[15] = __builtin_amdgcn_sdot4((int)B15[3], xq[3], __builtin_amdgcn_sdot4((int)B15[2], xq[2], __builtin_amdgcn_sdot4((int)B15[1], xq[1], __builtin_amdgcn_sdot4((int)B15[0], xq[0], 0, false), false), false), false);
            _Pragma("unroll") for (int st = 0; st < 3; ++st) { const int M = 1 << st, nn = 8 >> st; const int hm = (la & M) ? -1 : 0;
                _Pragma("unroll") for (int i = 0; i < 8; ++i) if (i < nn) { const int keep = (d[nn + i] & hm) | (d[i] & ~hm), send = (d[i] & hm) | (d[nn + i] & ~hm);
                    d[i] = keep + ((st == 0) ? DPP_I(send, 0xB1) : (st == 1) ? DPP_I(send, 0x4E) : __builtin_amdgcn_ds_swizzle(send, (4 << 10) | 0x1f)); } }
            float* pp = (float*)(P.ws + WS_PART) + ((size_t)j * T + (unsigned)(T0 + 8 * b + 1)) * 128;
            *(f32x2*)(pp + (unsigned)(16 * sl + i0)) = (f32x2){(float)d[0] * sx, (float)d[1] * sx}; }
        U3_PARK(b + 1);
        { const LAS unsigned char* ip_ = buf + (bs) * 4096 + 3 * 256 + 32 * sl; const u32x4 e0_ = *(const LAS u32x4*)ip_, e1_ = *(const LAS u32x4*)(ip_ + 16);
            B0 = *(const u32x4*)(TAB + ((e0_[0] & 0xffffu) * 128u + pb));
            B1 = *(const u32x4*)(TAB + ((e0_[0] >> 16) * 128u + pb));
            B2 = *(const u32x4*)(TAB + ((e0_[1] & 0xffffu) * 128u + pb));
            B3 = *(const u32x4*)(TAB + ((e0_[1] >> 16) * 128u + pb));
            B4 = *(const u32x4*)(TAB + ((e0_[2] & 0xffffu) * 128u + pb));
            B5 = *(const u32x4*)(TAB + ((e0_[2] >> 16) * 128u + pb));
            B6 = *(const u32x4*)(TAB + ((e0_[3] & 0xffffu) * 128u + pb));
            B7 = *(const u32x4*)(TAB + ((e0_[3] >> 16) * 128u + pb));
            B8 = *(const u32x4*)(TAB + ((e1_[0] & 0xffffu) * 128u + pb));
            B9 = *(const u32x4*)(TAB + ((e1_[0] >> 16) * 128u + pb));
            B10 = *(const u32x4*)(TAB + ((e1_[1] & 0xffffu) * 128u + pb));
            B11 = *(const u32x4*)(TAB + ((e1_[1] >> 16) * 128u + pb));
            B12 = *(const u32x4*)(TAB + ((e1_[2] & 0xffffu) * 128u + pb));
            B13 = *(const u32x4*)(TAB + ((e1_[2] >> 16) * 128u + pb));
            B14 = *(const u32x4*)(TAB + ((e1_[3] & 0xffffu) * 128u + pb));
            B15 = *(const u32x4*)(TAB + ((e1_[3] >> 16) * 128u + pb));
        }
        { const i32x4 xq = *(const LAS i32x4*)(buf + bs * 4096 + 2048 + 2 * 128 + 16 * pc); const float sx = *(const LAS float*)(buf + bs * 4096 + 3072 + 4 * 2);
            int d[16];
            d[0] = __builtin_amdgcn_sdot4((int)A0[3], xq[3], __builtin_amdgcn_sdot4((int)A0[2], xq[2], __builtin_amdgcn_sdot4((int)A0[1], xq[1], __builtin_amdgcn_sdot4((int)A0[0], xq[0], 0, false), false), false), false);
            d[1] = __builtin_amdgcn_sdot4((int)A1[3], xq[3], __builtin_amdgcn_sdot4((int)A1[2], xq[2], __builtin_amdgcn_sdot4((int)A1[1], xq[1], __builtin_amdgcn_sdot4((int)A1[0], xq[0], 0, false), false), false), false);
            d[2] = __builtin_amdgcn_sdot4((int)A2[3], xq[3], __builtin_amdgcn_sdot4((int)A2[2], xq[2], __builtin_amdgcn_sdot4((int)A2[1], xq[1], __builtin_amdgcn_sdot4((int)A2[0], xq[0], 0, false), false), false), false);
            d[3] = __builtin_amdgcn_sdot4((int)A3[3], xq[3], __builtin_amdgcn_sdot4((int)A3[2], xq[2], __builtin_amdgcn_sdot4((int)A3[1], xq[1], __builtin_amdgcn_sdot4((int)A3[0], xq[0], 0, false), false), false), false);
            d[4] = __builtin_amdgcn_sdot4((int)A4[3], xq[3], __builtin_amdgcn_sdot4((int)A4[2], xq[2], __builtin_amdgcn_sdot4((int)A4[1], xq[1], __builtin_amdgcn_sdot4((int)A4[0], xq[0], 0, false), false), false), false);
            d[5] = __builtin_amdgcn_sdot4((int)A5[3], xq[3], __builtin_amdgcn_sdot4((int)A5[2], xq[2], __builtin_amdgcn_sdot4((int)A5[1], xq[1], __builtin_amdgcn_sdot4((int)A5[0], xq[0], 0, false), false), false), false);
            d[6] = __builtin_amdgcn_sdot4((int)A6[3], xq[3], __builtin_amdgcn_sdot4((int)A6[2], xq[2], __builtin_amdgcn_sdot4((int)A6[1], xq[1], __builtin_amdgcn_sdot4((int)A6[0], xq[0], 0, false), false), false), false);
            d[7] = __builtin_amdgcn_sdot4((int)A7[3], xq[3], __builtin_amdgcn_sdot4((int)A7[2], xq[2], __builtin_amdgcn_sdot4((int)A7[1], xq[1], __builtin_amdgcn_sdot4((int)A7[0], xq[0], 0, false), false), false), false);
            d[8] = __builtin_amdgcn_sdot4((int)A8[3], xq[3], __builtin_amdgcn_sdot4((int)A8[2], xq[2], __builtin_amdgcn_sdot4((int)A8[1], xq[1], __builtin_amdgcn_sdot4((int)A8[0], xq[0], 0, false), false), false), false);
            d[9] = __builtin_amdgcn_sdot4((int)A9[3], xq[3], __builtin_amdgcn_sdot4((int)A9[2], xq[2], __builtin_amdgcn_sdot4((int)A9[1], xq[1], __builtin_amdgcn_sdot4((int)A9[0], xq[0], 0, false), false), false), false);
            d[10] = __builtin_amdgcn_sdot4((int)A10[3], xq[3], __builtin_amdgcn_sdot4((int)A10[2], xq[2], __builtin_amdgcn_sdot4((int)A10[1], xq[1], __builtin_amdgcn_sdot4((int)A10[0], xq[0], 0, false), false), false), false);
            d[11] = __builtin_amdgcn_sdot4((int)A11[3], xq[3], __builtin_amdgcn_sdot4((int)A11[2], xq[2], __builtin_amdgcn_sdot4((int)A11[1], xq[1], __builtin_amdgcn_sdot4((int)A11[0], xq[0], 0, false), false), false), false);
            d[12] = __builtin_amdgcn_sdot4((int)A12[3], xq[3], __builtin_amdgcn_sdot4((int)A12[2], xq[2], __builtin_amdgcn_sdot4((int)A12[1], xq[1], __builtin_amdgcn_sdot4((int)A12[0], xq[0], 0, false), false), false), false);
            d[13] = __builtin_amdgcn_sdot4((int)A13[3], xq[3], __builtin_amdgcn_sdot4((int)A13[2], xq[2], __builtin_amdgcn_sdot4((int)A13[1], xq[1], __builtin_amdgcn_sdot4((int)A13[0], xq[0], 0, false), false), false), false);
            d[14] = __builtin_amdgcn_sdot4((int)A14[3], xq[3], __builtin_amdgcn_sdot4((int)A14[2], xq[2], __builtin_amdgcn_sdot4((int)A14[1], xq[1], __builtin_amdgcn_sdot4((int)A14[0], xq[0], 0, false), false), false), false);
            d[15] = __builtin_amdgcn_sdot4((int)A15[3], xq[3], __builtin_amdgcn_sdot4((int)A15[2], xq[2], __builtin_amdgcn_sdot4((int)A15[1], xq[1], __builtin_amdgcn_sdot4((int)A15[0], xq[0], 0, false), false), false), false);
            _Pragma("unroll") for (int st = 0; st < 3; ++st) { const int M = 1 << st, nn = 8 >> st; const int hm = (la & M) ? -1 : 0;
                _Pragma("unroll") for (int i = 0; i < 8; ++i) if (i < nn) { const int keep = (d[nn + i] & hm) | (d[i] & ~hm), send = (d[i] & hm) | (d[nn + i] & ~hm);
                    d[i] = keep + ((st == 0) ? DPP_I(send, 0xB1) : (st == 1) ? DPP_I(send, 0x4E) : __builtin_amdgcn_ds_swizzle(send, (4 << 10) | 0x1f)); } }
            float* pp = (float*)(P.ws + WS_PART) + ((size_t)j * T + (unsigned)(T0 + 8 * b + 2)) * 128;
            *(f32x2*)(pp + (unsigned)(16 * sl + i0)) = (f32x2){(float)d[0] * sx, (float)d[1] * sx}; }
        { const LAS unsigned char* ip_ = buf + (bs) * 4096 + 4 * 256 + 32 * sl; const u32x4 e0_ = *(const LAS u32x4*)ip_, e1_ = *(const LAS u32x4*)(ip_ + 16);
            A0 = *(const u32x4*)(TAB + ((e0_[0] & 0xffffu) * 128u + pb));
            A1 = *(const u32x4*)(TAB + ((e0_[0] >> 16) * 128u + pb));
            A2 = *(const u32x4*)(TAB + ((e0_[1] & 0xffffu) * 128u + pb));
            A3 = *(const u32x4*)(TAB + ((e0_[1] >> 16) * 128u + pb));
            A4 = *(const u32x4*)(TAB + ((e0_[2] & 0xffffu) * 128u + pb));
            A5 = *(const u32x4*)(TAB + ((e0_[2] >> 16) * 128u + pb));
            A6 = *(const u32x4*)(TAB + ((e0_[3] & 0xffffu) * 128u + pb));
            A7 = *(const u32x4*)(TAB + ((e0_[3] >> 16) * 128u + pb));
            A8 = *(const u32x4*)(TAB + ((e1_[0] & 0xffffu) * 128u + pb));
            A9 = *(const u32x4*)(TAB + ((e1_[0] >> 16) * 128u + pb));
            A10 = *(const u32x4*)(TAB + ((e1_[1] & 0xffffu) * 128u + pb));
            A11 = *(const u32x4*)(TAB + ((e1_[1] >> 16) * 128u + pb));
            A12 = *(const u32x4*)(TAB + ((e1_[2] & 0xffffu) * 128u + pb));
            A13 = *(const u32x4*)(TAB + ((e1_[2] >> 16) * 128u + pb));
            A14 = *(const u32x4*)(TAB + ((e1_[3] & 0xffffu) * 128u + pb));
            A15 = *(const u32x4*)(TAB + ((e1_[3] >> 16) * 128u + pb));
        }
        { const i32x4 xq = *(const LAS i32x4*)(buf + bs * 4096 + 2048 + 3 * 128 + 16 * pc); const float sx = *(const LAS float*)(buf + bs * 4096 + 3072 + 4 * 3);
            int d[16];
            d[0] = __builtin_amdgcn_sdot4((int)B0[3], xq[3], __builtin_amdgcn_sdot4((int)B0[2], xq[2], __builtin_amdgcn_sdot4((int)B0[1], xq[1], __builtin_amdgcn_sdot4((int)B0[0], xq[0], 0, false), false), false), false);
            d[1] = __builtin_amdgcn_sdot4((int)B1[3], xq[3], __builtin_amdgcn_sdot4((int)B1[2], xq[2], __builtin_amdgcn_sdot4((int)B1[1], xq[1], __builtin_amdgcn_sdot4((int)B1[0], xq[0], 0, false), false), false), false);
            d[2] = __builtin_amdgcn_sdot4((int)B2[3], xq[3], __builtin_amdgcn_sdot4((int)B2[2], xq[2], __builtin_amdgcn_sdot4((int)B2[1], xq[1], __builtin_amdgcn_sdot4((int)B2[0], xq[0], 0, false), false), false), false);
            d[3] = __builtin_amdgcn_sdot4((int)B3[3], xq[3], __builtin_amdgcn_sdot4((int)B3[2], xq[2], __builtin_amdgcn_sdot4((int)B3[1], xq[1], __builtin_amdgcn_sdot4((int)B3[0], xq[0], 0, false), false), false), false);
            d[4] = __builtin_amdgcn_sdot4((int)B4[3], xq[3], __builtin_amdgcn_sdot4((int)B4[2], xq[2], __builtin_amdgcn_sdot4((int)B4[1], xq[1], __builtin_amdgcn_sdot4((int)B4[0], xq[0], 0, false), false), false), false);
            d[5] = __builtin_amdgcn_sdot4((int)B5[3], xq[3], __builtin_amdgcn_sdot4((int)B5[2], xq[2], __builtin_amdgcn_sdot4((int)B5[1], xq[1], __builtin_amdgcn_sdot4((int)B5[0], xq[0], 0, false), false), false), false);
            d[6] = __builtin_amdgcn_sdot4((int)B6[3], xq[3], __builtin_amdgcn_sdot4((int)B6[2], xq[2], __builtin_amdgcn_sdot4((int)B6[1], xq[1], __builtin_amdgcn_sdot4((int)B6[0], xq[0], 0, false), false), false), false);
            d[7] = __builtin_amdgcn_sdot4((int)B7[3], xq[3], __builtin_amdgcn_sdot4((int)B7[2], xq[2], __builtin_amdgcn_sdot4((int)B7[1], xq[1], __builtin_amdgcn_sdot4((int)B7[0], xq[0], 0, false), false), false), false);
            d[8] = __builtin_amdgcn_sdot4((int)B8[3], xq[3], __builtin_amdgcn_sdot4((int)B8[2], xq[2], __builtin_amdgcn_sdot4((int)B8[1], xq[1], __builtin_amdgcn_sdot4((int)B8[0], xq[0], 0, false), false), false), false);
            d[9] = __builtin_amdgcn_sdot4((int)B9[3], xq[3], __builtin_amdgcn_sdot4((int)B9[2], xq[2], __builtin_amdgcn_sdot4((int)B9[1], xq[1], __builtin_amdgcn_sdot4((int)B9[0], xq[0], 0, false), false), false), false);
            d[10] = __builtin_amdgcn_sdot4((int)B10[3], xq[3], __builtin_amdgcn_sdot4((int)B10[2], xq[2], __builtin_amdgcn_sdot4((int)B10[1], xq[1], __builtin_amdgcn_sdot4((int)B10[0], xq[0], 0, false), false), false), false);
            d[11] = __builtin_amdgcn_sdot4((int)B11[3], xq[3], __builtin_amdgcn_sdot4((int)B11[2], xq[2], __builtin_amdgcn_sdot4((int)B11[1], xq[1], __builtin_amdgcn_sdot4((int)B11[0], xq[0], 0, false), false), false), false);
            d[12] = __builtin_amdgcn_sdot4((int)B12[3], xq[3], __builtin_amdgcn_sdot4((int)B12[2], xq[2], __builtin_amdgcn_sdot4((int)B12[1], xq[1], __builtin_amdgcn_sdot4((int)B12[0], xq[0], 0, false), false), false), false);
            d[13] = __builtin_amdgcn_sdot4((int)B13[3], xq[3], __builtin_amdgcn_sdot4((int)B13[2], xq[2], __builtin_amdgcn_sdot4((int)B13[1], xq[1], __builtin_amdgcn_sdot4((int)B13[0], xq[0], 0, false), false), false), false);
            d[14] = __builtin_amdgcn_sdot4((int)B14[3], xq[3], __builtin_amdgcn_sdot4((int)B14[2], xq[2], __builtin_amdgcn_sdot4((int)B14[1], xq[1], __builtin_amdgcn_sdot4((int)B14[0], xq[0], 0, false), false), false), false);
            d[15] = __builtin_amdgcn_sdot4((int)B15[3], xq[3], __builtin_amdgcn_sdot4((int)B15[2], xq[2], __builtin_amdgcn_sdot4((int)B15[1], xq[1], __builtin_amdgcn_sdot4((int)B15[0], xq[0], 0, false), false), false), false);
            _Pragma("unroll") for (int st = 0; st < 3; ++st) { const int M = 1 << st, nn = 8 >> st; const int hm = (la & M) ? -1 : 0;
                _Pragma("unroll") for (int i = 0; i < 8; ++i) if (i < nn) { const int keep = (d[nn + i] & hm) | (d[i] & ~hm), send = (d[i] & hm) | (d[nn + i] & ~hm);
                    d[i] = keep + ((st == 0) ? DPP_I(send, 0xB1) : (st == 1) ? DPP_I(send, 0x4E) : __builtin_amdgcn_ds_swizzle(send, (4 << 10) | 0x1f)); } }
            float* pp = (float*)(P.ws + WS_PART) + ((size_t)j * T + (unsigned)(T0 + 8 * b + 3)) * 128;
            *(f32x2*)(pp + (unsigned)(16 * sl + i0)) = (f32x2){(float)d[0] * sx, (float)d[1] * sx}; }
        { const LAS unsigned char* ip_ = buf + (bs) * 4096 + 5 * 256 + 32 * sl; const u32x4 e0_ = *(const LAS u32x4*)ip_, e1_ = *(const LAS u32x4*)(ip_ + 16);
            B0 = *(const u32x4*)(TAB + ((e0_[0] & 0xffffu) * 128u + pb));
            B1 = *(const u32x4*)(TAB + ((e0_[0] >> 16) * 128u + pb));
            B2 = *(const u32x4*)(TAB + ((e0_[1] & 0xffffu) * 128u + pb));
            B3 = *(const u32x4*)(TAB + ((e0_[1] >> 16) * 128u + pb));
            B4 = *(const u32x4*)(TAB + ((e0_[2] & 0xffffu) * 128u + pb));
            B5 = *(const u32x4*)(TAB + ((e0_[2] >> 16) * 128u + pb));
            B6 = *(const u32x4*)(TAB + ((e0_[3] & 0xffffu) * 128u + pb));
            B7 = *(const u32x4*)(TAB + ((e0_[3] >> 16) * 128u + pb));
            B8 = *(const u32x4*)(TAB + ((e1_[0] & 0xffffu) * 128u + pb));
            B9 = *(const u32x4*)(TAB + ((e1_[0] >> 16) * 128u + pb));
            B10 = *(const u32x4*)(TAB + ((e1_[1] & 0xffffu) * 128u + pb));
            B11 = *(const u32x4*)(TAB + ((e1_[1] >> 16) * 128u + pb));
            B12 = *(const u32x4*)(TAB + ((e1_[2] & 0xffffu) * 128u + pb));
            B13 = *(const u32x4*)(TAB + ((e1_[2] >> 16) * 128u + pb));
            B14 = *(const u32x4*)(TAB + ((e1_[3] & 0xffffu) * 128u + pb));
            B15 = *(const u32x4*)(TAB + ((e1_[3] >> 16) * 128u + pb));
        }
        { const i32x4 xq = *(const LAS i32x4*)(buf + bs * 4096 + 2048 + 4 * 128 + 16 * pc); const float sx = *(const LAS float*)(buf + bs * 4096 + 3072 + 4 * 4);
            int d[16];
            d[0] = __builtin_amdgcn_sdot4((int)A0[3], xq[3], __builtin_amdgcn_sdot4((int)A0[2], xq[2], __builtin_amdgcn_sdot4((int)A0[1], xq[1], __builtin_amdgcn_sdot4((int)A0[0], xq[0], 0, false), false), false), false);
            d[1] = __builtin_amdgcn_sdot4((int)A1[3], xq[3], __builtin_amdgcn_sdot4((int)A1[2], xq[2], __builtin_amdgcn_sdot4((int)A1[1], xq[1], __builtin_amdgcn_sdot4((int)A1[0], xq[0], 0, false), false), false), false);
            d[2] = __builtin_amdgcn_sdot4((int)A2[3], xq[3], __builtin_amdgcn_sdot4((int)A2[2], xq[2], __builtin_amdgcn_sdot4((int)A2[1], xq[1], __builtin_amdgcn_sdot4((int)A2[0], xq[0], 0, false), false), false), false);
            d[3] = __builtin_amdgcn_sdot4((int)A3[3], xq[3], __builtin_amdgcn_sdot4((int)A3[2], xq[2], __builtin_amdgcn_sdot4((int)A3[1], xq[1], __builtin_amdgcn_sdot4((int)A3[0], xq[0], 0, false), false), false), false);
            d[4] = __builtin_amdgcn_sdot4((int)A4[3], xq[3], __builtin_amdgcn_sdot4((int)A4[2], xq[2], __builtin_amdgcn_sdot4((int)A4[1], xq[1], __builtin_amdgcn_sdot4((int)A4[0], xq[0], 0, false), false), false), false);
            d[5] = __builtin_amdgcn_sdot4((int)A5[3], xq[3], __builtin_amdgcn_sdot4((int)A5[2], xq[2], __builtin_amdgcn_sdot4((int)A5[1], xq[1], __builtin_amdgcn_sdot4((int)A5[0], xq[0], 0, false), false), false), false);
            d[6] = __builtin_amdgcn_sdot4((int)A6[3], xq[3], __builtin_amdgcn_sdot4((int)A6[2], xq[2], __builtin_amdgcn_sdot4((int)A6[1], xq[1], __builtin_amdgcn_sdot4((int)A6[0], xq[0], 0, false), false), false), false);
            d[7] = __builtin_amdgcn_sdot4((int)A7[3], xq[3], __builtin_amdgcn_sdot4((int)A7[2], xq[2], __builtin_amdgcn_sdot4((int)A7[1], xq[1], __builtin_amdgcn_sdot4((int)A7[0], xq[0], 0, false), false), false), false);
            d[8] = __builtin_amdgcn_sdot4((int)A8[3], xq[3], __builtin_amdgcn_sdot4((int)A8[2], xq[2], __builtin_amdgcn_sdot4((int)A8[1], xq[1], __builtin_amdgcn_sdot4((int)A8[0], xq[0], 0, false), false), false), false);
            d[9] = __builtin_amdgcn_sdot4((int)A9[3], xq[3], __builtin_amdgcn_sdot4((int)A9[2], xq[2], __builtin_amdgcn_sdot4((int)A9[1], xq[1], __builtin_amdgcn_sdot4((int)A9[0], xq[0], 0, false), false), false), false);
            d[10] = __builtin_amdgcn_sdot4((int)A10[3], xq[3], __builtin_amdgcn_sdot4((int)A10[2], xq[2], __builtin_amdgcn_sdot4((int)A10[1], xq[1], __builtin_amdgcn_sdot4((int)A10[0], xq[0], 0, false), false), false), false);
            d[11] = __builtin_amdgcn_sdot4((int)A11[3], xq[3], __builtin_amdgcn_sdot4((int)A11[2], xq[2], __builtin_amdgcn_sdot4((int)A11[1], xq[1], __builtin_amdgcn_sdot4((int)A11[0], xq[0], 0, false), false), false), false);
            d[12] = __builtin_amdgcn_sdot4((int)A12[3], xq[3], __builtin_amdgcn_sdot4((int)A12[2], xq[2], __builtin_amdgcn_sdot4((int)A12[1], xq[1], __builtin_amdgcn_sdot4((int)A12[0], xq[0], 0, false), false), false), false);
            d[13] = __builtin_amdgcn_sdot4((int)A13[3], xq[3], __builtin_amdgcn_sdot4((int)A13[2], xq[2], __builtin_amdgcn_sdot4((int)A13[1], xq[1], __builtin_amdgcn_sdot4((int)A13[0], xq[0], 0, false), false), false), false);
            d[14] = __builtin_amdgcn_sdot4((int)A14[3], xq[3], __builtin_amdgcn_sdot4((int)A14[2], xq[2], __builtin_amdgcn_sdot4((int)A14[1], xq[1], __builtin_amdgcn_sdot4((int)A14[0], xq[0], 0, false), false), false), false);
            d[15] = __builtin_amdgcn_sdot4((int)A15[3], xq[3], __builtin_amdgcn_sdot4((int)A15[2], xq[2], __builtin_amdgcn_sdot4((int)A15[1], xq[1], __builtin_amdgcn_sdot4((int)A15[0], xq[0], 0, false), false), false), false);
            _Pragma("unroll") for (int st = 0; st < 3; ++st) { const int M = 1 << st, nn = 8 >> st; const int hm = (la & M) ? -1 : 0;
                _Pragma("unroll") for (int i = 0; i < 8; ++i) if (i < nn) { const int keep = (d[nn + i] & hm) | (d[i] & ~hm), send = (d[i] & hm) | (d[nn + i] & ~hm);
                    d[i] = keep + ((st == 0) ? DPP_I(send, 0xB1) : (st == 1) ? DPP_I(send, 0x4E) : __builtin_amdgcn_ds_swizzle(send, (4 << 10) | 0x1f)); } }
            float* pp = (float*)(P.ws + WS_PART) + ((size_t)j * T + (unsigned)(T0 + 8 * b + 4)) * 128;
            *(f32x2*)(pp + (unsigned)(16 * sl + i0)) = (f32x2){(float)d[0] * sx, (float)d[1] * sx}; }
        { const LAS unsigned char* ip_ = buf + (bs) * 4096 + 6 * 256 + 32 * sl; const u32x4 e0_ = *(const LAS u32x4*)ip_, e1_ = *(const LAS u32x4*)(ip_ + 16);
            A0 = *(const u32x4*)(TAB + ((e0_[0] & 0xffffu) * 128u + pb));
            A1 = *(const u32x4*)(TAB + ((e0_[0] >> 16) * 128u + pb));
            A2 = *(const u32x4*)(TAB + ((e0_[1] & 0xffffu) * 128u + pb));
            A3 = *(const u32x4*)(TAB + ((e0_[1] >> 16) * 128u + pb));
            A4 = *(const u32x4*)(TAB + ((e0_[2] & 0xffffu) * 128u + pb));
            A5 = *(const u32x4*)(TAB + ((e0_[2] >> 16) * 128u + pb));
            A6 = *(const u32x4*)(TAB + ((e0_[3] & 0xffffu) * 128u + pb));
            A7 = *(const u32x4*)(TAB + ((e0_[3] >> 16) * 128u + pb));
            A8 = *(const u32x4*)(TAB + ((e1_[0] & 0xffffu) * 128u + pb));
            A9 = *(const u32x4*)(TAB + ((e1_[0] >> 16) * 128u + pb));
            A10 = *(const u32x4*)(TAB + ((e1_[1] & 0xffffu) * 128u + pb));
            A11 = *(const u32x4*)(TAB + ((e1_[1] >> 16) * 128u + pb));
            A12 = *(const u32x4*)(TAB + ((e1_[2] & 0xffffu) * 128u + pb));
            A13 = *(const u32x4*)(TAB + ((e1_[2] >> 16) * 128u + pb));
            A14 = *(const u32x4*)(TAB + ((e1_[3] & 0xffffu) * 128u + pb));
            A15 = *(const u32x4*)(TAB + ((e1_[3] >> 16) * 128u + pb));
        }
        { const i32x4 xq = *(const LAS i32x4*)(buf + bs * 4096 + 2048 + 5 * 128 + 16 * pc); const float sx = *(const LAS float*)(buf + bs * 4096 + 3072 + 4 * 5);
            int d[16];
            d[0] = __builtin_amdgcn_sdot4((int)B0[3], xq[3], __builtin_amdgcn_sdot4((int)B0[2], xq[2], __builtin_amdgcn_sdot4((int)B0[1], xq[1], __builtin_amdgcn_sdot4((int)B0[0], xq[0], 0, false), false), false), false);
            d[1] = __builtin_amdgcn_sdot4((int)B1[3], xq[3], __builtin_amdgcn_sdot4((int)B1[2], xq[2], __builtin_amdgcn_sdot4((int)B1[1], xq[1], __builtin_amdgcn_sdot4((int)B1[0], xq[0], 0, false), false), false), false);
            d[2] = __builtin_amdgcn_sdot4((int)B2[3], xq[3], __builtin_amdgcn_sdot4((int)B2[2], xq[2], __builtin_amdgcn_sdot4((int)B2[1], xq[1], __builtin_amdgcn_sdot4((int)B2[0], xq[0], 0, false), false), false), false);
            d[3] = __builtin_amdgcn_sdot4((int)B3[3], xq[3], __builtin_amdgcn_sdot4((int)B3[2], xq[2], __builtin_amdgcn_sdot4((int)B3[1], xq[1], __builtin_amdgcn_sdot4((int)B3[0], xq[0], 0, false), false), false), false);
            d[4] = __builtin_amdgcn_sdot4((int)B4[3], xq[3], __builtin_amdgcn_sdot4((int)B4[2], xq[2], __builtin_amdgcn_sdot4((int)B4[1], xq[1], __builtin_amdgcn_sdot4((int)B4[0], xq[0], 0, false), false), false), false);
            d[5] = __builtin_amdgcn_sdot4((int)B5[3], xq[3], __builtin_amdgcn_sdot4((int)B5[2], xq[2], __builtin_amdgcn_sdot4((int)B5[1], xq[1], __builtin_amdgcn_sdot4((int)B5[0], xq[0], 0, false), false), false), false);
            d[6] = __builtin_amdgcn_sdot4((int)B6[3], xq[3], __builtin_amdgcn_sdot4((int)B6[2], xq[2], __builtin_amdgcn_sdot4((int)B6[1], xq[1], __builtin_amdgcn_sdot4((int)B6[0], xq[0], 0, false), false), false), false);
            d[7] = __builtin_amdgcn_sdot4((int)B7[3], xq[3], __builtin_amdgcn_sdot4((int)B7[2], xq[2], __builtin_amdgcn_sdot4((int)B7[1], xq[1], __builtin_amdgcn_sdot4((int)B7[0], xq[0], 0, false), false), false), false);
            d[8] = __builtin_amdgcn_sdot4((int)B8[3], xq[3], __builtin_amdgcn_sdot4((int)B8[2], xq[2], __builtin_amdgcn_sdot4((int)B8[1], xq[1], __builtin_amdgcn_sdot4((int)B8[0], xq[0], 0, false), false), false), false);
            d[9] = __builtin_amdgcn_sdot4((int)B9[3], xq[3], __builtin_amdgcn_sdot4((int)B9[2], xq[2], __builtin_amdgcn_sdot4((int)B9[1], xq[1], __builtin_amdgcn_sdot4((int)B9[0], xq[0], 0, false), false), false), false);
            d[10] = __builtin_amdgcn_sdot4((int)B10[3], xq[3], __builtin_amdgcn_sdot4((int)B10[2], xq[2], __builtin_amdgcn_sdot4((int)B10[1], xq[1], __builtin_amdgcn_sdot4((int)B10[0], xq[0], 0, false), false), false), false);
            d[11] = __builtin_amdgcn_sdot4((int)B11[3], xq[3], __builtin_amdgcn_sdot4((int)B11[2], xq[2], __builtin_amdgcn_sdot4((int)B11[1], xq[1], __builtin_amdgcn_sdot4((int)B11[0], xq[0], 0, false), false), false), false);
            d[12] = __builtin_amdgcn_sdot4((int)B12[3], xq[3], __builtin_amdgcn_sdot4((int)B12[2], xq[2], __builtin_amdgcn_sdot4((int)B12[1], xq[1], __builtin_amdgcn_sdot4((int)B12[0], xq[0], 0, false), false), false), false);
            d[13] = __builtin_amdgcn_sdot4((int)B13[3], xq[3], __builtin_amdgcn_sdot4((int)B13[2], xq[2], __builtin_amdgcn_sdot4((int)B13[1], xq[1], __builtin_amdgcn_sdot4((int)B13[0], xq[0], 0, false), false), false), false);
            d[14] = __builtin_amdgcn_sdot4((int)B14[3], xq[3], __builtin_amdgcn_sdot4((int)B14[2], xq[2], __builtin_amdgcn_sdot4((int)B14[1], xq[1], __builtin_amdgcn_sdot4((int)B14[0], xq[0], 0, false), false), false), false);
            d[15] = __builtin_amdgcn_sdot4((int)B15[3], xq[3], __builtin_amdgcn_sdot4((int)B15[2], xq[2], __builtin_amdgcn_sdot4((int)B15[1], xq[1], __builtin_amdgcn_sdot4((int)B15[0], xq[0], 0, false), false), false), false);
            _Pragma("unroll") for (int st = 0; st < 3; ++st) { const int M = 1 << st, nn = 8 >> st; const int hm = (la & M) ? -1 : 0;
                _Pragma("unroll") for (int i = 0; i < 8; ++i) if (i < nn) { const int keep = (d[nn + i] & hm) | (d[i] & ~hm), send = (d[i] & hm) | (d[nn + i] & ~hm);
                    d[i] = keep + ((st == 0) ? DPP_I(send, 0xB1) : (st == 1) ? DPP_I(send, 0x4E) : __builtin_amdgcn_ds_swizzle(send, (4 << 10) | 0x1f)); } }
            float* pp = (float*)(P.ws + WS_PART) + ((size_t)j * T + (unsigned)(T0 + 8 * b + 5)) * 128;
            *(f32x2*)(pp + (unsigned)(16 * sl + i0)) = (f32x2){(float)d[0] * sx, (float)d[1] * sx}; }
        { const LAS unsigned char* ip_ = buf + (bs) * 4096 + 7 * 256 + 32 * sl; const u32x4 e0_ = *(const LAS u32x4*)ip_, e1_ = *(const LAS u32x4*)(ip_ + 16);
            B0 = *(const u32x4*)(TAB + ((e0_[0] & 0xffffu) * 128u + pb));
            B1 = *(const u32x4*)(TAB + ((e0_[0] >> 16) * 128u + pb));
            B2 = *(const u32x4*)(TAB + ((e0_[1] & 0xffffu) * 128u + pb));
            B3 = *(const u32x4*)(TAB + ((e0_[1] >> 16) * 128u + pb));
            B4 = *(const u32x4*)(TAB + ((e0_[2] & 0xffffu) * 128u + pb));
            B5 = *(const u32x4*)(TAB + ((e0_[2] >> 16) * 128u + pb));
            B6 = *(const u32x4*)(TAB + ((e0_[3] & 0xffffu) * 128u + pb));
            B7 = *(const u32x4*)(TAB + ((e0_[3] >> 16) * 128u + pb));
            B8 = *(const u32x4*)(TAB + ((e1_[0] & 0xffffu) * 128u + pb));
            B9 = *(const u32x4*)(TAB + ((e1_[0] >> 16) * 128u + pb));
            B10 = *(const u32x4*)(TAB + ((e1_[1] & 0xffffu) * 128u + pb));
            B11 = *(const u32x4*)(TAB + ((e1_[1] >> 16) * 128u + pb));
            B12 = *(const u32x4*)(TAB + ((e1_[2] & 0xffffu) * 128u + pb));
            B13 = *(const u32x4*)(TAB + ((e1_[2] >> 16) * 128u + pb));
            B14 = *(const u32x4*)(TAB + ((e1_[3] & 0xffffu) * 128u + pb));
            B15 = *(const u32x4*)(TAB + ((e1_[3] >> 16) * 128u + pb));
        }
        { const i32x4 xq = *(const LAS i32x4*)(buf + bs * 4096 + 2048 + 6 * 128 + 16 * pc); const float sx = *(const LAS float*)(buf + bs * 4096 + 3072 + 4 * 6);
            int d[16];
            d[0] = __builtin_amdgcn_sdot4((int)A0[3], xq[3], __builtin_amdgcn_sdot4((int)A0[2], xq[2], __builtin_amdgcn_sdot4((int)A0[1], xq[1], __builtin_amdgcn_sdot4((int)A0[0], xq[0], 0, false), false), false), false);
            d[1] = __builtin_amdgcn_sdot4((int)A1[3], xq[3], __builtin_amdgcn_sdot4((int)A1[2], xq[2], __builtin_amdgcn_sdot4((int)A1[1], xq[1], __builtin_amdgcn_sdot4((int)A1[0], xq[0], 0, false), false), false), false);
            d[2] = __builtin_amdgcn_sdot4((int)A2[3], xq[3], __builtin_amdgcn_sdot4((int)A2[2], xq[2], __builtin_amdgcn_sdot4((int)A2[1], xq[1], __builtin_amdgcn_sdot4((int)A2[0], xq[0], 0, false), false), false), false);
            d[3] = __builtin_amdgcn_sdot4((int)A3[3], xq[3], __builtin_amdgcn_sdot4((int)A3[2], xq[2], __builtin_amdgcn_sdot4((int)A3[1], xq[1], __builtin_amdgcn_sdot4((int)A3[0], xq[0], 0, false), false), false), false);
            d[4] = __builtin_amdgcn_sdot4((int)A4[3], xq[3], __builtin_amdgcn_sdot4((int)A4[2], xq[2], __builtin_amdgcn_sdot4((int)A4[1], xq[1], __builtin_amdgcn_sdot4((int)A4[0], xq[0], 0, false), false), false), false);
            d[5] = __builtin_amdgcn_sdot4((int)A5[3], xq[3], __builtin_amdgcn_sdot4((int)A5[2], xq[2], __builtin_amdgcn_sdot4((int)A5[1], xq[1], __builtin_amdgcn_sdot4((int)A5[0], xq[0], 0, false), false), false), false);
            d[6] = __builtin_amdgcn_sdot4((int)A6[3], xq[3], __builtin_amdgcn_sdot4((int)A6[2], xq[2], __builtin_amdgcn_sdot4((int)A6[1], xq[1], __builtin_amdgcn_sdot4((int)A6[0], xq[0], 0, false), false), false), false);
            d[7] = __builtin_amdgcn_sdot4((int)A7[3], xq[3], __builtin_amdgcn_sdot4((int)A7[2], xq[2], __builtin_amdgcn_sdot4((int)A7[1], xq[1], __builtin_amdgcn_sdot4((int)A7[0], xq[0], 0, false), false), false), false);
            d[8] = __builtin_amdgcn_sdot4((int)A8[3], xq[3], __builtin_amdgcn_sdot4((int)A8[2], xq[2], __builtin_amdgcn_sdot4((int)A8[1], xq[1], __builtin_amdgcn_sdot4((int)A8[0], xq[0], 0, false), false), false), false);
            d[9] = __builtin_amdgcn_sdot4((int)A9[3], xq[3], __builtin_amdgcn_sdot4((int)A9[2], xq[2], __builtin_amdgcn_sdot4((int)A9[1], xq[1], __builtin_amdgcn_sdot4((int)A9[0], xq[0], 0, false), false), false), false);
            d[10] = __builtin_amdgcn_sdot4((int)A10[3], xq[3], __builtin_amdgcn_sdot4((int)A10[2], xq[2], __builtin_amdgcn_sdot4((int)A10[1], xq[1], __builtin_amdgcn_sdot4((int)A10[0], xq[0], 0, false), false), false), false);
            d[11] = __builtin_amdgcn_sdot4((int)A11[3], xq[3], __builtin_amdgcn_sdot4((int)A11[2], xq[2], __builtin_amdgcn_sdot4((int)A11[1], xq[1], __builtin_amdgcn_sdot4((int)A11[0], xq[0], 0, false), false), false), false);
            d[12] = __builtin_amdgcn_sdot4((int)A12[3], xq[3], __builtin_amdgcn_sdot4((int)A12[2], xq[2], __builtin_amdgcn_sdot4((int)A12[1], xq[1], __builtin_amdgcn_sdot4((int)A12[0], xq[0], 0, false), false), false), false);
            d[13] = __builtin_amdgcn_sdot4((int)A13[3], xq[3], __builtin_amdgcn_sdot4((int)A13[2], xq[2], __builtin_amdgcn_sdot4((int)A13[1], xq[1], __builtin_amdgcn_sdot4((int)A13[0], xq[0], 0, false), false), false), false);
            d[14] = __builtin_amdgcn_sdot4((int)A14[3], xq[3], __builtin_amdgcn_sdot4((int)A14[2], xq[2], __builtin_amdgcn_sdot4((int)A14[1], xq[1], __builtin_amdgcn_sdot4((int)A14[0], xq[0], 0, false), false), false), false);
            d[15] = __builtin_amdgcn_sdot4((int)A15[3], xq[3], __builtin_amdgcn_sdot4((int)A15[2], xq[2], __builtin_amdgcn_sdot4((int)A15[1], xq[1], __builtin_amdgcn_sdot4((int)A15[0], xq[0], 0, false), false), false), false);
            _Pragma("unroll") for (int st = 0; st < 3; ++st) { const int M = 1 << st, nn = 8 >> st; const int hm = (la & M) ? -1 : 0;
                _Pragma("unroll") for (int i = 0; i < 8; ++i) if (i < nn) { const int keep = (d[nn + i] & hm) | (d[i] & ~hm), send = (d[i] & hm) | (d[nn + i] & ~hm);
                    d[i] = keep + ((st == 0) ? DPP_I(send, 0xB1) : (st == 1) ? DPP_I(send, 0x4E) : __builtin_amdgcn_ds_swizzle(send, (4 << 10) | 0x1f)); } }
            float* pp = (float*)(P.ws + WS_PART) + ((size_t)j * T + (unsigned)(T0 + 8 * b + 6)) * 128;
            *(f32x2*)(pp + (unsigned)(16 * sl + i0)) = (f32x2){(float)d[0] * sx, (float)d[1] * sx}; }
        { const LAS unsigned char* ip_ = buf + (bs ^ 1) * 4096 + 0 * 256 + 32 * sl; const u32x4 e0_ = *(const LAS u32x4*)ip_, e1_ = *(const LAS u32x4*)(ip_ + 16);
            A0 = *(const u32x4*)(TAB + ((e0_[0] & 0xffffu) * 128u + pb));
            A1 = *(const u32x4*)(TAB + ((e0_[0] >> 16) * 128u + pb));
            A2 = *(const u32x4*)(TAB + ((e0_[1] & 0xffffu) * 128u + pb));
            A3 = *(const u32x4*)(TAB + ((e0_[1] >> 16) * 128u + pb));
            A4 = *(const u32x4*)(TAB + ((e0_[2] & 0xffffu) * 128u + pb));
            A5 = *(const u32x4*)(TAB + ((e0_[2] >> 16) * 128u + pb));
            A6 = *(const u32x4*)(TAB + ((e0_[3] & 0xffffu) * 128u + pb));
            A7 = *(const u32x4*)(TAB + ((e0_[3] >> 16) * 128u + pb));
            A8 = *(const u32x4*)(TAB + ((e1_[0] & 0xffffu) * 128u + pb));
            A9 = *(const u32x4*)(TAB + ((e1_[0] >> 16) * 128u + pb));
            A10 = *(const u32x4*)(TAB + ((e1_[1] & 0xffffu) * 128u + pb));
            A11 = *(const u32x4*)(TAB + ((e1_[1] >> 16) * 128u + pb));
            A12 = *(const u32x4*)(TAB + ((e1_[2] & 0xffffu) * 128u + pb));
            A13 = *(const u32x4*)(TAB + ((e1_[2] >> 16) * 128u + pb));
            A14 = *(const u32x4*)(TAB + ((e1_[3] & 0xffffu) * 128u + pb));
            A15 = *(const u32x4*)(TAB + ((e1_[3] >> 16) * 128u + pb));
        }
        { const i32x4 xq = *(const LAS i32x4*)(buf + bs * 4096 + 2048 + 7 * 128 + 16 * pc); const float sx = *(const LAS float*)(buf + bs * 4096 + 3072 + 4 * 7);
            int d[16];
            d[0] = __builtin_amdgcn_sdot4((int)B0[3], xq[3], __builtin_amdgcn_sdot4((int)B0[2], xq[2], __builtin_amdgcn_sdot4((int)B0[1], xq[1], __builtin_amdgcn_sdot4((int)B0[0], xq[0], 0, false), false), false), false);
            d[1] = __builtin_amdgcn_sdot4((int)B1[3], xq[3], __builtin_amdgcn_sdot4((int)B1[2], xq[2], __builtin_amdgcn_sdot4((int)B1[1], xq[1], __builtin_amdgcn_sdot4((int)B1[0], xq[0], 0, false), false), false), false);
            d[2] = __builtin_amdgcn_sdot4((int)B2[3], xq[3], __builtin_amdgcn_sdot4((int)B2[2], xq[2], __builtin_amdgcn_sdot4((int)B2[1], xq[1], __builtin_amdgcn_sdot4((int)B2[0], xq[0], 0, false), false), false), false);
            d[3] = __builtin_amdgcn_sdot4((int)B3[3], xq[3], __builtin_amdgcn_sdot4((int)B3[2], xq[2], __builtin_amdgcn_sdot4((int)B3[1], xq[1], __builtin_amdgcn_sdot4((int)B3[0], xq[0], 0, false), false), false), false);
            d[4] = __builtin_amdgcn_sdot4((int)B4[3], xq[3], __builtin_amdgcn_sdot4((int)B4[2], xq[2], __builtin_amdgcn_sdot4((int)B4[1], xq[1], __builtin_amdgcn_sdot4((int)B4[0], xq[0], 0, false), false), false), false);
            d[5] = __builtin_amdgcn_sdot4((int)B5[3], xq[3], __builtin_amdgcn_sdot4((int)B5[2], xq[2], __builtin_amdgcn_sdot4((int)B5[1], xq[1], __builtin_amdgcn_sdot4((int)B5[0], xq[0], 0, false), false), false), false);
            d[6] = __builtin_amdgcn_sdot4((int)B6[3], xq[3], __builtin_amdgcn_sdot4((int)B6[2], xq[2], __builtin_amdgcn_sdot4((int)B6[1], xq[1], __builtin_amdgcn_sdot4((int)B6[0], xq[0], 0, false), false), false), false);
            d[7] = __builtin_amdgcn_sdot4((int)B7[3], xq[3], __builtin_amdgcn_sdot4((int)B7[2], xq[2], __builtin_amdgcn_sdot4((int)B7[1], xq[1], __builtin_amdgcn_sdot4((int)B7[0], xq[0], 0, false), false), false), false);
            d[8] = __builtin_amdgcn_sdot4((int)B8[3], xq[3], __builtin_amdgcn_sdot4((int)B8[2], xq[2], __builtin_amdgcn_sdot4((int)B8[1], xq[1], __builtin_amdgcn_sdot4((int)B8[0], xq[0], 0, false), false), false), false);
            d[9] = __builtin_amdgcn_sdot4((int)B9[3], xq[3], __builtin_amdgcn_sdot4((int)B9[2], xq[2], __builtin_amdgcn_sdot4((int)B9[1], xq[1], __builtin_amdgcn_sdot4((int)B9[0], xq[0], 0, false), false), false), false);
            d[10] = __builtin_amdgcn_sdot4((int)B10[3], xq[3], __builtin_amdgcn_sdot4((int)B10[2], xq[2], __builtin_amdgcn_sdot4((int)B10[1], xq[1], __builtin_amdgcn_sdot4((int)B10[0], xq[0], 0, false), false), false), false);
            d[11] = __builtin_amdgcn_sdot4((int)B11[3], xq[3], __builtin_amdgcn_sdot4((int)B11[2], xq[2], __builtin_amdgcn_sdot4((int)B11[1], xq[1], __builtin_amdgcn_sdot4((int)B11[0], xq[0], 0, false), false), false), false);
            d[12] = __builtin_amdgcn_sdot4((int)B12[3], xq[3], __builtin_amdgcn_sdot4((int)B12[2], xq[2], __builtin_amdgcn_sdot4((int)B12[1], xq[1], __builtin_amdgcn_sdot4((int)B12[0], xq[0], 0, false), false), false), false);
            d[13] = __builtin_amdgcn_sdot4((int)B13[3], xq[3], __builtin_amdgcn_sdot4((int)B13[2], xq[2], __builtin_amdgcn_sdot4((int)B13[1], xq[1], __builtin_amdgcn_sdot4((int)B13[0], xq[0], 0, false), false), false), false);
            d[14] = __builtin_amdgcn_sdot4((int)B14[3], xq[3], __builtin_amdgcn_sdot4((int)B14[2], xq[2], __builtin_amdgcn_sdot4((int)B14[1], xq[1], __builtin_amdgcn_sdot4((int)B14[0], xq[0], 0, false), false), false), false);
            d[15] = __builtin_amdgcn_sdot4((int)B15[3], xq[3], __builtin_amdgcn_sdot4((int)B15[2], xq[2], __builtin_amdgcn_sdot4((int)B15[1], xq[1], __builtin_amdgcn_sdot4((int)B15[0], xq[0], 0, false), false), false), false);
            _Pragma("unroll") for (int st = 0; st < 3; ++st) { const int M = 1 << st, nn = 8 >> st; const int hm = (la & M) ? -1 : 0;
                _Pragma("unroll") for (int i = 0; i < 8; ++i) if (i < nn) { const int keep = (d[nn + i] & hm) | (d[i] & ~hm), send = (d[i] & hm) | (d[nn + i] & ~hm);
                    d[i] = keep + ((st == 0) ? DPP_I(send, 0xB1) : (st == 1) ? DPP_I(send, 0x4E) : __builtin_amdgcn_ds_swizzle(send, (4 << 10) | 0x1f)); } }
            float* pp = (float*)(P.ws + WS_PART) + ((size_t)j * T + (unsigned)(T0 + 8 * b + 7)) * 128;
            *(f32x2*)(pp + (unsigned)(16 * sl + i0)) = (f32x2){(float)d[0] * sx, (float)d[1] * sx}; }
    }
#undef U3_FETCH
#undef U3_PARK
}
__device__ __forceinline__ void p6_combine(const Ptrs& P, int gtid, int nthreads) {
    const unsigned char* ws = P.ws;
    for (int i = gtid; i < T * 128 / 4; i += nthreads) {
        const int t = i >> 5;
        f32x4 a = *(const f32x4*)((const float*)(ws + WS_PART) + (size_t)i * 4);
#pragma unroll
        for (int j = 1; j < 8; ++j) a += *(const f32x4*)((const float*)(ws + WS_PART) + ((size_t)j * T * 128) + (size_t)i * 4);
        const float r2u = ((const float*)(ws + WS_R2))[t];
        const f32x4 g = *(const f32x4*)((const float*)(ws + WS_GW) + (size_t)i * 4);
        const u32x2 e2 = *(const u32x2*)((const unsigned short*)(ws + WS_IDX16) + (size_t)i * 4); const int4 ei = make_int4((int)(e2.x & 0xffffu), (int)(e2.x >> 16), (int)(e2.y & 0xffffu), (int)(e2.y >> 16));
        const float* sus = (const float*)(ws + WS_SUS); const float* svs = (const float*)(ws + WS_SVS);
        f32x4 w; w.x = svs[ei.x] * g.x * gelu_tanh(r2u * sus[ei.x] * a.x); w.y = svs[ei.y] * g.y * gelu_tanh(r2u * sus[ei.y] * a.y); w.z = svs[ei.z] * g.z * gelu_tanh(r2u * sus[ei.z] * a.z); w.w = svs[ei.w] * g.w * gelu_tanh(r2u * sus[ei.w] * a.w);
        float mx = fmaxf(fmaxf(fabsf(w.x), fabsf(w.y)), fmaxf(fabsf(w.z), fabsf(w.w)));
        mx = fmaxf(mx, DPP_F(mx, 0xB1)); mx = fmaxf(mx, DPP_F(mx, 0x4E)); mx = fmaxf(mx, DPP_F(mx, 0x141)); mx = fmaxf(mx, DPP_F(mx, 0x140)); mx = fmaxf(mx, xor_lane<16>(mx));
        mx = fmaxf(mx, 1e-30f);
        const float inv = 127.0f * __builtin_amdgcn_rcpf(mx);
        const int m = i & 31;
        ((unsigned*)(P.ws + WS_W))[i] = (unsigned)((int)rintf(w.x * inv) & 0xff) | ((unsigned)((int)rintf(w.y * inv) & 0xff) << 8) | ((unsigned)((int)rintf(w.z * inv) & 0xff) << 16) | ((unsigned)(int)rintf(w.w * inv) << 24);
        if (m == 0) ((float*)(P.ws + WS_R1))[t] = mx * (1.0f / 127.0f);
    }
}

typedef float f32x16 __attribute__((ext_vector_type(16)));
#define MFMA32(a, b, c) __builtin_amdgcn_mfma_f32_32x32x16_bf16((a), (b), (c), 0, 0, 0)
__device__ __forceinline__ int crow(int reg, int h) { return (reg & 3) + 8 * (reg >> 2) + 4 * h; }
__device__ __forceinline__ unsigned pkbf(float lo, float hi) { const bf16x2_t v = {(__bf16)lo, (__bf16)hi}; return __builtin_bit_cast(unsigned, v); }

constexpr int KL_STRIDE = 72, VT_STRIDE = 196;
constexpr int KL_OFF = 0, VT_OFF = 192 * KL_STRIDE * 2, BIASL_OFF = VT_OFF + 64 * VT_STRIDE * 2;
__device__ __forceinline__ void attn_item(const Ptrs& P, LAS unsigned char* lds, int item, int tid, int lane, int wave) {
    const unsigned char* ws = P.ws;
    const bf16* proj = (const bf16*)(ws + WS_PROJ);
    const int kvh = item & 1, qb = (item >> 1) & 31, b = item >> 6;
    const int tb = b * SEQ, p0 = qb * 64;
    LAS bf16* KL = (LAS bf16*)(lds + KL_OFF); LAS bf16* VT = (LAS bf16*)(lds + VT_OFF); LAS float* BIASL = (LAS float*)(lds + BIASL_OFF);
#pragma unroll
    for (int i = 0; i < 3; ++i) {
        const int p = tid + 512 * i, key = p >> 3, ch = p & 7, kpos = p0 - 128 + key;
        u32x4 kw = (u32x4){0u, 0u, 0u, 0u}, vw = (u32x4){0u, 0u, 0u, 0u};
        if (kpos >= 0) { const bf16* src = proj + (size_t)(tb + kpos) * NIN + kvh * HD + 8 * ch; kw = *(const u32x4*)(src + C_K); vw = *(const u32x4*)(src + C_V); }
        float kf[8]; unpack8(kw, kf);
        float ss = 0.f;
#pragma unroll
        for (int j = 0; j < 8; ++j) ss += kf[j] * kf[j];
        ss += DPP_F(ss, 0xB1); ss += DPP_F(ss, 0x4E); ss += DPP_F(ss, 0x141);
        const float rinv = __builtin_amdgcn_rsqf(ss * (1.0f / HD) + EPS);
        const f32x4 g0 = *(const f32x4*)(P.k_norm_g + 8 * ch), g1 = *(const f32x4*)(P.k_norm_g + 8 * ch + 4);
        u32x4 o; o.x = pkbf(kf[0] * rinv * g0.x, kf[1] * rinv * g0.y); o.y = pkbf(kf[2] * rinv * g0.z, kf[3] * rinv * g0.w);
        o.z = pkbf(kf[4] * rinv * g1.x, kf[5] * rinv * g1.y); o.w = pkbf(kf[6] * rinv * g1.z, kf[7] * rinv * g1.w);
        *(LAS u32x4*)(KL + key * KL_STRIDE + 8 * ch) = o;
#pragma unroll
        for (int j = 0; j < 4; ++j) { VT[(8 * ch + 2 * j) * VT_STRIDE + key] = (bf16)(vw[j] & 0xffffu); VT[(8 * ch + 2 * j + 1) * VT_STRIDE + key] = (bf16)(vw[j] >> 16); }
    }
    for (int e = tid; e < 4 * 192; e += 512) { const int gg = e / 192, rel = e % 192 - 32;
        BIASL[e] = (rel >= 0 && rel < WIN) ? ((const float*)(ws + WS_BL))[(kvh * 4 + gg) * WIN + rel] : -1.0e30f; }
    __syncthreads();
    const int g = wave >> 1, a = wave & 1, head = kvh * 4 + g, q = lane & 31, hh = lane >> 5;
    const int tq = tb + p0 + 32 * a + q;
    bf16x8 Bq[4];
    {
        float qf[4][8]; float ss = 0.f;
#pragma unroll
        for (int s = 0; s < 4; ++s) { const u32x4 w = *(const u32x4*)(proj + (size_t)tq * NIN + C_Q + head * HD + 16 * s + 8 * hh); unpack8(w, qf[s]);
#pragma unroll
            for (int j = 0; j < 8; ++j) ss += qf[s][j] * qf[s][j]; }
        ss += __shfl_xor(ss, 32);
        const float rinv = 0.125f * __builtin_amdgcn_rsqf(ss * (1.0f / HD) + EPS);
#pragma unroll
        for (int s = 0; s < 4; ++s) { const f32x4 g0 = *(const f32x4*)(P.q_norm_g + 16 * s + 8 * hh), g1 = *(const f32x4*)(P.q_norm_g + 16 * s + 8 * hh + 4);
            u32x4 o; o.x = pkbf(qf[s][0] * rinv * g0.x, qf[s][1] * rinv * g0.y); o.y = pkbf(qf[s][2] * rinv * g0.z, qf[s][3] * rinv * g0.w);
            o.z = pkbf(qf[s][4] * rinv * g1.x, qf[s][5] * rinv * g1.y); o.w = pkbf(qf[s][6] * rinv * g1.z, qf[s][7] * rinv * g1.w);
            Bq[s] = __builtin_bit_cast(bf16x8, o); }
    }
    f32x16 sc[5];
#pragma unroll
    for (int c = 0; c < 5; ++c) {
#pragma unroll
        for (int r = 0; r < 16; ++r) sc[c][r] = 0.f;
#pragma unroll
        for (int s = 0; s < 4; ++s) { const bf16x8 A = *(const LAS bf16x8*)(KL + (32 * (a + c) + q) * KL_STRIDE + 16 * s + 8 * hh); sc[c] = MFMA32(A, Bq[s], sc[c]); }
    }
    const float sink = P.sinks[head];
    float m = sink;
    const LAS float* bias_base = BIASL + g * 192 + q + 160 - 4 * hh;
    const int kneg = p0 - 128 + 32 * a + 4 * hh;
#pragma unroll
    for (int c = 0; c < 5; ++c)
#pragma unroll
        for (int r = 0; r < 16; ++r) { const int kw0 = 32 * c + (r & 3) + 8 * (r >> 2);
            const float bv = bias_base[-kw0];
            float v = sc[c][r] + bv; v = (kneg + kw0 >= 0) ? v : -1.0e30f; sc[c][r] = v; m = fmaxf(m, v); }
    m = fmaxf(m, __shfl_xor(m, 32));
    float l = 0.f;
#pragma unroll
    for (int c = 0; c < 5; ++c)
#pragma unroll
        for (int r = 0; r < 16; ++r) { const float p = __expf(sc[c][r] - m); sc[c][r] = p; l += p; }
    l += __shfl_xor(l, 32);
    const float inv = 1.0f / (l + __expf(sink - m));
    f32x16 oacc[2];
#pragma unroll
    for (int dt = 0; dt < 2; ++dt)
#pragma unroll
        for (int r = 0; r < 16; ++r) oacc[dt][r] = 0.f;
#pragma unroll
    for (int c = 0; c < 5; ++c)
#pragma unroll
        for (int s2 = 0; s2 < 2; ++s2) {
            u32x4 pw; pw.x = pkbf(sc[c][8 * s2 + 0], sc[c][8 * s2 + 1]); pw.y = pkbf(sc[c][8 * s2 + 2], sc[c][8 * s2 + 3]); pw.z = pkbf(sc[c][8 * s2 + 4], sc[c][8 * s2 + 5]); pw.w = pkbf(sc[c][8 * s2 + 6], sc[c][8 * s2 + 7]);
            const bf16x8 Pb = __builtin_bit_cast(bf16x8, pw);
            const int kb = 32 * (a + c) + 16 * s2 + 4 * hh;
#pragma unroll
            for (int dt = 0; dt < 2; ++dt) { const LAS bf16* vr = VT + (32 * dt + q) * VT_STRIDE + kb;
                const u32x2 lo = *(const LAS u32x2*)vr, hi = *(const LAS u32x2*)(vr + 8);
                const bf16x8 Av = __builtin_bit_cast(bf16x8, (u32x4){lo.x, lo.y, hi.x, hi.y});
                oacc[dt] = MFMA32(Av, Pb, oacc[dt]); }
        }
    float ss = 0.f;
    bf16* orow = (bf16*)(ws + WS_MIX) + (size_t)tq * D + LRU_W + head * HD + 4 * hh;
#pragma unroll
    for (int dt = 0; dt < 2; ++dt)
#pragma unroll
        for (int r4 = 0; r4 < 4; ++r4) { const float o0 = oacc[dt][4 * r4] * inv, o1 = oacc[dt][4 * r4 + 1] * inv, o2 = oacc[dt][4 * r4 + 2] * inv, o3 = oacc[dt][4 * r4 + 3] * inv;
            ss += (o0 * o0 + o1 * o1) + (o2 * o2 + o3 * o3);
            u32x2 w; w.x = pkbf(o0, o1); w.y = pkbf(o2, o3); *(u32x2*)(orow + 32 * dt + 8 * r4) = w; }
    ss += __shfl_xor(ss, 32);
    if (hh == 0) ((float*)(ws + WS_SSQA))[(size_t)tq * 8 + head] = ss;
    __syncthreads();
}

__device__ __forceinline__ void bar4(volatile LAS unsigned* cnt, unsigned& target, int lane) {
    asm volatile("s_waitcnt vmcnt(0) lgkmcnt(0)" ::: "memory");
    target += 4u;
    if (lane == 0) (void)__hip_atomic_fetch_add((LAS unsigned*)cnt, 1u, __ATOMIC_RELAXED, __HIP_MEMORY_SCOPE_WORKGROUP);
    while (*cnt < target) __builtin_amdgcn_s_sleep(1);
    asm volatile("" ::: "memory");
}
__device__ __forceinline__ void attn_item4(const Ptrs& P, LAS unsigned char* lds, int item, int tid, int lane, int wave, volatile LAS unsigned* bcnt, unsigned& btgt) {
    const unsigned char* ws = P.ws;
    const bf16* proj = (const bf16*)(ws + WS_PROJ);
    const int kvh = item & 1, qb = (item >> 1) & 31, b = item >> 6;
    const int tb = b * SEQ, p0 = qb * 64;
    LAS bf16* KL = (LAS bf16*)(lds + KL_OFF); LAS bf16* VT = (LAS bf16*)(lds + VT_OFF); LAS float* BIASL = (LAS float*)(lds + BIASL_OFF);
#pragma unroll
    for (int i = 0; i < 6; ++i) {
        const int p = tid + 256 * i, key = p >> 3, ch = p & 7, kpos = p0 - 128 + key;
        u32x4 kw = (u32x4){0u, 0u, 0u, 0u}, vw = (u32x4){0u, 0u, 0u, 0u};
        if (kpos >= 0) { const bf16* src = proj + (size_t)(tb + kpos) * NIN + kvh * HD + 8 * ch; kw = *(const u32x4*)(src + C_K); vw = *(const u32x4*)(src + C_V); }
        float kf[8]; unpack8(kw, kf);
        float ss = 0.f;
#pragma unroll
        for (int j = 0; j < 8; ++j) ss += kf[j] * kf[j];
        ss += DPP_F(ss, 0xB1); ss += DPP_F(ss, 0x4E); ss += DPP_F(ss, 0x141);
        const float rinv = __builtin_amdgcn_rsqf(ss * (1.0f / HD) + EPS);
        const f32x4 g0 = *(const f32x4*)(P.k_norm_g + 8 * ch), g1 = *(const f32x4*)(P.k_norm_g + 8 * ch + 4);
        u32x4 o; o.x = pkbf(kf[0] * rinv * g0.x, kf[1] * rinv * g0.y); o.y = pkbf(kf[2] * rinv * g0.z, kf[3] * rinv * g0.w);
        o.z = pkbf(kf[4] * rinv * g1.x, kf[5] * rinv * g1.y); o.w = pkbf(kf[6] * rinv * g1.z, kf[7] * rinv * g1.w);
        *(LAS u32x4*)(KL + key * KL_STRIDE + 8 * ch) = o;
#pragma unroll
        for (int j = 0; j < 4; ++j) { VT[(8 * ch + 2 * j) * VT_STRIDE + key] = (bf16)(vw[j] & 0xffffu); VT[(8 * ch + 2 * j + 1) * VT_STRIDE + key] = (bf16)(vw[j] >> 16); }
    }
    for (int e = tid; e < 4 * 192; e += 256) { const int gg = e / 192, rel = e % 192 - 32;
        BIASL[e] = (rel >= 0 && rel < WIN) ? ((const float*)(ws + WS_BL))[(kvh * 4 + gg) * WIN + rel] : -1.0e30f; }
    bar4(bcnt, btgt, lane);
#pragma unroll 1
// ... 259 lines not shown
    for (int item = bx; item < BATCH * 8 * 4; item += G) {
        const int q = item & 3, seg = (item >> 2) & 7, b = item >> 5;
        { const int c = tid, n = c >> 6, j = c & 63, hs = 2 * seg + (q >> 1); const float* agg = (const float*)(ws + WS_AGG16) + (size_t)((b * NBLK + n) * 16) * 128;
            float h = 0.f;
            for (int sp = 0; sp < hs; ++sp) h = agg[sp * 128 + j] * h + agg[sp * 128 + 64 + j];
            CAR[c] = h; }
        __syncthreads();
        const f32x4 c0 = *(const LAS f32x4*)(CAR + 8 * lane), c1 = *(const LAS f32x4*)(CAR + 8 * lane + 4);
        const float car[8] = {c0.x, c0.y, c0.z, c0.w, c1.x, c1.y, c1.z, c1.w};
        const int tok0 = b * SEQ + seg * 256 + q * 64 + wave * 8;
        u32x4 H0[8], H1[8], G4[8];
#pragma unroll
        for (int i = 0; i < 8; ++i) { const size_t tok = (size_t)(tok0 + i);
            const unsigned* hl = (const unsigned*)(ws + WS_HLAC) + tok * LRU_W + 8 * lane;
            H0[i] = *(const u32x4*)hl; H1[i] = *(const u32x4*)(hl + 4);
            G4[i] = *(const u32x4*)((const bf16*)(ws + WS_PROJ) + tok * NIN + C_GB + 8 * lane); }
#pragma unroll
        for (int i = 0; i < 8; ++i) { const size_t tok = (size_t)(tok0 + i);
            const u32x4 h0 = H0[i], h1 = H1[i];
            float gf[8]; unpack8(G4[i], gf);
            const unsigned hw[8] = {h0.x, h0.y, h0.z, h0.w, h1.x, h1.y, h1.z, h1.w};
            float y[8], ss = 0.f;
#pragma unroll
            for (int k = 0; k < 8; ++k) { y[k] = (bflo(hw[k]) + bfhi(hw[k]) * car[k]) * gelu_tanh(gf[k]); ss += y[k] * y[k]; }
            u32x4 o; o.x = pkbf(y[0], y[1]); o.y = pkbf(y[2], y[3]); o.z = pkbf(y[4], y[5]); o.w = pkbf(y[6], y[7]);
            *(u32x4*)((bf16*)(ws + WS_MIX) + tok * D + 8 * lane) = o;
            ss += DPP_F(ss, 0xB1); ss += DPP_F(ss, 0x4E); ss += DPP_F(ss, 0x141);
            if ((lane & 7) == 0) ((float*)(ws + WS_SSQL))[tok * 8 + (lane >> 3)] = ss; }
        __syncthreads();
    }
}

template <int N> __device__ __forceinline__ void bitonic_sort_desc(int (&v)[N]) {
#pragma unroll
    for (int k = 2; k <= N; k <<= 1)
#pragma unroll
        for (int j = k >> 1; j > 0; j >>= 1)
#pragma unroll
            for (int i = 0; i < N; ++i) { const int l = i ^ j; if (l > i) { const bool desc = ((i & k) == 0); const int hi = max(v[i], v[l]), lo = min(v[i], v[l]); v[i] = desc ? hi : lo; v[l] = desc ? lo : hi; } }
}
__device__ __forceinline__ void sort16_desc(int (&a)[16]) {
#define CE(i, j) { const int hi_ = max(a[i], a[j]), lo_ = min(a[i], a[j]); a[i] = hi_; a[j] = lo_; }
    CE(0,13) CE(1,12) CE(2,15) CE(3,14) CE(4,8) CE(5,6) CE(7,11) CE(9,10) CE(0,5) CE(1,7) CE(2,9) CE(3,4) CE(6,13) CE(8,14) CE(10,15) CE(11,12) CE(0,1) CE(2,3) CE(4,5) CE(6,8) CE(7,9) CE(10,11) CE(12,13) CE(14,15) CE(0,2) CE(1,3) CE(4,10) CE(5,11) CE(6,7) CE(8,9) CE(12,14) CE(13,15) CE(1,2) CE(3,12) CE(4,6) CE(5,7) CE(8,10) CE(9,11) CE(13,14) CE(1,4) CE(2,6) CE(5,8) CE(7,10) CE(9,13) CE(11,14) CE(2,4) CE(3,6) CE(9,12) CE(11,13) CE(3,5) CE(6,8) CE(7,9) CE(10,12) CE(3,4) CE(5,6) CE(7,8) CE(9,10) CE(11,12) CE(6,7) CE(8,9)
#undef CE
}
__device__ __forceinline__ void merge_top16(int (&a)[16], const int (&b)[16]) {
#pragma unroll
    for (int i = 0; i < 16; ++i) a[i] = max(a[i], b[15 - i]);
#pragma unroll
    for (int j = 8; j > 0; j >>= 1)
#pragma unroll
        for (int i = 0; i < 16; ++i) { const int l = i ^ j; if (l > i) { const int hi = max(a[i], a[l]), lo = min(a[i], a[l]); a[i] = hi; a[l] = lo; } }
}
__device__ __forceinline__ int f2key(unsigned bits) { const int b = (int)bits; return b ^ ((b >> 31) & 0x7fffffff); }
struct CandTab { int i[64], j[64], n; constexpr CandTab() : i{}, j{}, n(0) { for (int a = 0; a < 16; ++a) for (int b = 0; b < 16; ++b) if ((a + 1) * (b + 1) <= 16) { i[n] = a; j[n] = b; ++n; } } };
constexpr int SKL_STRIDE = 136;
constexpr int SKL_BYTES = 256 * SKL_STRIDE * 2;
__device__ __forceinline__ void p5_topk(const Ptrs& P, LAS unsigned char* lds, const pg8::StaticOrder& S, int tid, int lane, int wave, int gw, int NGW) {
    const unsigned char* ws = P.ws;
    constexpr CandTab CT;
    static_assert(CT.n <= 64, "candidate table");
    const bf16* Q = (const bf16*)(ws + WS_Q); const bf16* SK = (const bf16*)(ws + WS_SKB);
    LAS bf16* SKL = (LAS bf16*)lds;
    LAS unsigned char* ib = lds + SKL_BYTES + (wave * 64 + lane) * 32;
    const int tl = lane & 31, hh = lane >> 5;
    const bool conv = wave >= 4;
    const int NCW = NGW / 2;
    int cvn = (gw >> 3) * 4 + (wave & 3);
#pragma unroll 1
    for (int round = 0; ; ++round) {
        pg8::Unit u; if (!S.next(round, u)) break;
        const int h = u.pn;
#pragma unroll
        for (int i = 0; i < 8; ++i) { const int p = tid + 512 * i, row = p >> 4, ch = p & 15;
            const u32x4 w = *(const u32x4*)(SK + ((size_t)(h * 2) * NKEYS + row) * DHALF + 8 * ch); *(LAS u32x4*)(SKL + row * SKL_STRIDE + 8 * ch) = w; }
        __syncthreads();
        if (conv) {
            constexpr int NGRP = 2 * NEXP / 4;
            ExpRows EA, EB;
            EA.load(P, 4 * min(cvn, NGRP - 1), lane); EB.load(P, 4 * min(cvn + NCW, NGRP - 1), lane);
            EA.finish(P, lane); EA.load(P, 4 * min(cvn + 2 * NCW, NGRP - 1), lane);
            EB.finish(P, lane); EB.load(P, 4 * min(cvn + 3 * NCW, NGRP - 1), lane);
            EA.finish(P, lane); EB.finish(P, lane);
            cvn += 4 * NCW;
        } else
#pragma unroll 1
        for (int sub = 0; sub < 2; ++sub) {
        const int tg = u.pm * 8 + wave + 4 * sub;
        const int t = tg * 32 + tl;
        float r2;
        { const float* sp = (const float*)(ws + WS_SSQ2) + (size_t)t * 16; const f32x4 s0 = *(const f32x4*)sp, s1 = *(const f32x4*)(sp + 4), s2 = *(const f32x4*)(sp + 8), s3 = *(const f32x4*)(sp + 12);
            const float ss = (((s0.x + s0.y) + (s0.z + s0.w)) + ((s1.x + s1.y) + (s1.z + s1.w))) + (((s2.x + s2.y) + (s2.z + s2.w)) + ((s3.x + s3.y) + (s3.z + s3.w)));
            r2 = __builtin_amdgcn_rsqf(ss * (1.0f / D) + EPS); if (h == 0 && hh == 0) ((float*)(ws + WS_R2))[t] = r2; }
        int KS[2][16];
#pragma unroll
        for (int c = 0; c < 2; ++c) {
            f32x16 acc[4];
#pragma unroll
            for (int kt = 0; kt < 4; ++kt)
#pragma unroll
                for (int r = 0; r < 16; ++r) acc[kt][r] = 0.f;
            int hq2 = hh; asm volatile("" : "+v"(hq2));
            const bf16* qrow = Q + (unsigned)(t * NQ + h * DQ + c * DHALF + 8 * hq2);
            bf16x8 Bf[8];
#pragma unroll
            for (int s = 0; s < 8; ++s) Bf[s] = *(const bf16x8*)(qrow + 16 * s);
            const LAS bf16* krow = SKL + (c * NKEYS + tl) * SKL_STRIDE + 8 * hh;
#pragma unroll
            for (int s = 0; s < 8; ++s)
#pragma unroll
                for (int kt = 0; kt < 4; ++kt) { const bf16x8 Af = *(const LAS bf16x8*)(krow + kt * 32 * SKL_STRIDE + 16 * s); acc[kt] = MFMA32(Af, Bf[s], acc[kt]); }
            int kk[4][16];
#pragma unroll
            for (int kt = 0; kt < 4; ++kt) {
#pragma unroll
                for (int r = 0; r < 16; ++r) { const float av = acc[kt][r];
                    kk[kt][r] = f2key((__float_as_uint(av) & ~0x7Fu) | (unsigned)(32 * kt + crow(r, hh))); }
                sort16_desc(kk[kt]); }
            merge_top16(kk[0], kk[1]); merge_top16(kk[2], kk[3]); merge_top16(kk[0], kk[2]);
            int pp[16];
#pragma unroll
            for (int i = 0; i < 16; ++i) pp[i] = __shfl_xor(kk[0][i], 32);
            merge_top16(kk[0], pp);
#pragma unroll
            for (int i = 0; i < 16; ++i) KS[c][i] = kk[0][i];
        }
        float fa[16], fb[16];
        { unsigned wa[4], wb[4];
#pragma unroll
            for (int i = 0; i < 4; ++i) { wa[i] = 0u; wb[i] = 0u; }
#pragma unroll
            for (int i = 0; i < 16; ++i) { const unsigned ua = (unsigned)f2key((unsigned)KS[0][i]), ub = (unsigned)f2key((unsigned)KS[1][i]);
                fa[i] = __builtin_bit_cast(float, ua & ~0x7Fu); fb[i] = __builtin_bit_cast(float, ub & ~0x7Fu);
                wa[i >> 2] |= (ua & 0x7Fu) << (8 * (i & 3)); wb[i >> 2] |= (ub & 0x7Fu) << (8 * (i & 3)); }
            *(LAS u32x4*)ib = (u32x4){wa[0], wa[1], wa[2], wa[3]}; *(LAS u32x4*)(ib + 16) = (u32x4){wb[0], wb[1], wb[2], wb[3]}; }
        int cv[4][16];
#pragma unroll
        for (int q = 0; q < 64; ++q) {
            if (q < CT.n) { const float sum = fa[CT.i[q]] + fb[CT.j[q]]; cv[q >> 4][q & 15] = f2key((__builtin_bit_cast(unsigned, sum) & ~0xFFu) | (unsigned)(CT.i[q] * 16 + CT.j[q])); }
            else cv[q >> 4][q & 15] = (int)0x80000000;
        }
#pragma unroll
        for (int gq = 0; gq < 4; ++gq) sort16_desc(cv[gq]);
        merge_top16(cv[0], cv[1]); merge_top16(cv[2], cv[3]); merge_top16(cv[0], cv[2]);
        asm volatile("s_waitcnt lgkmcnt(0)" ::: "memory");
        int ex[16]; float gv[16]; float den = 0.f; float v0 = 0.f;
#pragma unroll
        for (int k = 0; k < 16; ++k) { const unsigned ub = (unsigned)f2key((unsigned)cv[0][k]); const float val = __builtin_bit_cast(float, ub & ~0xFFu); const unsigned ij = ub & 0xFFu;
            if (k == 0) v0 = val;
            const int n1 = ib[ij >> 4], n2 = ib[16 + (ij & 15u)];
            ex[k] = n1 * NKEYS + n2; gv[k] = __expf(r2 * (val - v0)); den += gv[k]; }
        const float rden = 1.0f / den;
        int hq = hh; asm volatile("" : "+v"(hq));
        float* gp = (float*)(ws + WS_GW) + (unsigned)(t * 128 + h * 16 + 8 * hq);
        int e8[8]; float g8[8];
#pragma unroll
        for (int k = 0; k < 8; ++k) { const int msk = -hh;
            e8[k] = (ex[8 + k] & msk) | (ex[k] & ~msk);
            g8[k] = __builtin_bit_cast(float, (__builtin_bit_cast(int, gv[8 + k]) & msk) | (__builtin_bit_cast(int, gv[k]) & ~msk)) * rden; }
        *(u32x4*)((unsigned short*)(ws + WS_IDX16) + (unsigned)(t * 128 + h * 16 + 8 * hq)) = (u32x4){(unsigned)e8[0] | ((unsigned)e8[1] << 16), (unsigned)e8[2] | ((unsigned)e8[3] << 16), (unsigned)e8[4] | ((unsigned)e8[5] << 16), (unsigned)e8[6] | ((unsigned)e8[7] << 16)};
        *(f32x4*)gp = (f32x4){g8[0], g8[1], g8[2], g8[3]}; *(f32x4*)(gp + 4) = (f32x4){g8[4], g8[5], g8[6], g8[7]};
        }
        __syncthreads();
    }
    if (conv) for (; cvn < 2 * NEXP / 4; cvn += NCW) expert_rows4(P, 4 * cvn, lane);
}

struct Args { Ptrs P; int ph_lo, ph_hi, li, pad; };
constexpr int NPH = 9;
__global__ void __launch_bounds__(NWAVES * 64, 2) fwd(Args a) {
    extern __shared__ __attribute__((aligned(16))) unsigned char lds_raw[];
    LAS unsigned char* lds = (LAS unsigned char*)lds_raw;
    volatile LAS unsigned* MISC = (volatile LAS unsigned*)(lds + MISC_OFF);
    const Ptrs& P = a.P;
    unsigned char* ws = P.ws;
    const int tid = threadIdx.x, lane = tid & 63, wave = __builtin_amdgcn_readfirstlane(tid >> 6);
    const int G = gridDim.x, bx = blockIdx.x, vcu = (G % 8 == 0) ? (bx % 8) * (G / 8) + bx / 8 : bx;
    if (tid < 32) MISC[tid] = 0u;
    __syncthreads();
    unsigned* ctl = (unsigned*)(ws + WS_CTL);
    XcdBarrier bar = xcd_barrier_post(ctl + CW_BAR + a.li * XCD_BAR_WORDS, MISC + 8);
    const int lo = a.ph_lo, hi = a.ph_hi;
#define IN(k) (lo <= (k) && (k) < hi)
#define SEAM(k) do { if (IN(k) && IN((k) + 1)) xcd_barrier(bar); } while (0)
    const int gw = vcu * NWAVES + wave, NGW = G * NWAVES;

    if (IN(0)) { p0_prep(P, gw, NGW, lane, (LAS float*)(lds + wave * 16384)); }
    SEAM(0);
    if (IN(1)) { {
        pg8::Gemm g{(const bf16*)(ws + WS_XBF), (const bf16*)(ws + WS_WINT), T, NIN, D}; pg8::StaticOrder S; S.init(T, NIN, G, bx);
        pg8::EpiRowBf16 E{(bf16*)(ws + WS_PROJ), NIN, nullptr};
        pg8::gemm_phase<pg8::EpiRowBf16, pg8::StaticOrder, true, true>(lds, g, S, E);
    } }
    SEAM(1);
    if (IN(2)) { p2_mixer_a(P, lds, MISC, ctl, tid, lane, wave, gw, NGW); xcd_barrier(bar); p2_mixer_b(P, lds, bx, G, tid, lane, wave); }
    SEAM(2);
    if (IN(3)) {
        pg8::Gemm g{(const bf16*)(ws + WS_MIX), (const bf16*)(ws + WS_WOUTT), T, D, D}; pg8::StaticOrder S; S.init(T, D, G, bx);
        LAS pg8::f32x2v* rsl = (LAS pg8::f32x2v*)(lds + RS_OFF); LAS float* rxl = (LAS float*)(lds + RS_OFF + 2048);
        pg8::Unit u;
        for (int round = 0; S.next(round, u); ++round) {
            if (tid < 256) { const int row = u.pm * 256 + tid; const float* sl = (const float*)(ws + WS_SSQL) + (size_t)row * 8; const float* sa = (const float*)(ws + WS_SSQA) + (size_t)row * 8;
                const f32x4 l0 = *(const f32x4*)sl, l1 = *(const f32x4*)(sl + 4), a0 = *(const f32x4*)sa, a1 = *(const f32x4*)(sa + 4);
                const float sL = ((l0.x + l0.y) + (l0.z + l0.w)) + ((l1.x + l1.y) + (l1.z + l1.w)), sA = ((a0.x + a0.y) + (a0.z + a0.w)) + ((a1.x + a1.y) + (a1.z + a1.w));
                const float rl = __builtin_amdgcn_rsqf(sL * (1.0f / LRU_W) + EPS), ra = __builtin_amdgcn_rsqf(sA * (1.0f / ATT_W) + EPS);
                rsl[tid] = (pg8::f32x2v){rl * __builtin_amdgcn_rcpf(ra), ra}; rxl[tid] = __builtin_amdgcn_rcpf(((const float*)(ws + WS_R1X))[row]); }
            __syncthreads();
            pg8::OneUnit S1{u};
            pg8::EpiOut E{(const bf16*)(ws + WS_XBF), P.out, (bf16*)(ws + WS_X1BF), (float*)(ws + WS_SSQ2), rsl, rxl};
            pg8::gemm_phase<pg8::EpiOut, pg8::OneUnit, false, true>(lds, g, S1, E);
            __syncthreads();
        }
    }
    SEAM(3);
    if (IN(4)) { {
        pg8::Gemm g{(const bf16*)(ws + WS_X1BF), (const bf16*)(ws + WS_WQT), T, NQ, D}; pg8::StaticOrder S; S.init(T, NQ, G, bx);
        pg8::EpiRowBf16 E{(bf16*)(ws + WS_Q), NQ, nullptr};
        pg8::gemm_phase<pg8::EpiRowBf16, pg8::StaticOrder, true, true>(lds, g, S, E);
    } }
    if (IN(5)) { pg8::StaticOrder S; S.init(T, NQ, G, bx); p5_topk(P, lds, S, tid, lane, wave, gw, NGW); }
    SEAM(5);
    if (IN(6)) { if (G == 256) p6_u3(P, lds, bx, lane, wave); else p6_sliced<0>(P, lds, MISC, ctl, tid, lane, wave); }
    SEAM(6);
    if (IN(7)) { p6_combine(P, bx * (NWAVES * 64) + tid, G * NWAVES * 64); }
    SEAM(7);
    if (IN(8)) { if (G == 256) p6_v3(P, lds, bx, lane, wave); else p6_v2(P, MISC, ctl, tid, lane, wave); }
#undef IN
#undef SEAM
}

extern "C" void kernel_launch(void* const* d_in, const int* in_sizes, int n_in, void* d_out, int out_size, void* d_ws, size_t ws_size, hipStream_t stream) {
    static int grid = 0;
    if (grid == 0) {
        if (n_in != 22 || out_size != T * D || ws_size < WS_END) { fprintf(stderr, "kernel_launch: unexpected shapes (n_in %d, out %d, ws %zu)\n", n_in, out_size, ws_size); grid = -1; return; }
        int dev = 0, cus = 0, per_cu = 0;
        if (hipGetDevice(&dev) != hipSuccess || hipDeviceGetAttribute(&cus, hipDeviceAttributeMultiprocessorCount, dev) != hipSuccess) { grid = -1; return; }
        if (hipFuncSetAttribute((const void*)fwd, hipFuncAttributeMaxDynamicSharedMemorySize, LDS_BYTES) != hipSuccess) { fprintf(stderr, "kernel_launch: hipFuncSetAttribute failed\n"); grid = -1; return; }
        if (hipOccupancyMaxActiveBlocksPerMultiprocessor(&per_cu, (const void*)fwd, NWAVES * 64, LDS_BYTES) != hipSuccess || per_cu < 1) fprintf(stderr, "kernel_launch: occupancy query says %d\n", per_cu);
        (void)hipGetLastError();
        grid = cus;
        if (grid != 256) fprintf(stderr, "kernel_launch: %d CUs (built for 256)\n", grid);
    }
    if (grid < 0) return;
    Ptrs P{};
    const float** pp = (const float**)&P;
    for (int i = 0; i < 22; ++i) pp[i] = (const float*)d_in[i];
    P.out = (float*)d_out; P.ws = (unsigned char*)d_ws;
    unsigned char* ws = P.ws;
    (void)hipMemsetAsync(ws + WS_CTL, 0, CTL_BYTES, stream);
    Args a{}; a.P = P;
    int li = 0;
#define FWD(lo_, hi_) do { a.ph_lo = (lo_); a.ph_hi = (hi_); a.li = li++; hipLaunchKernelGGL(fwd, dim3(grid), dim3(NWAVES * 64), LDS_BYTES, stream, a); } while (0)
    FWD(0, NPH);
}
```

Baseline: 564.6 us.

## Store PEER partials and gates in bf16, interleave expert scales, widen epilogue stores

The PEER partial sums and gate weights written to the workspace become bf16 instead of fp32, which halves that round-trip traffic. The u and v expert scales are interleaved so one 8-byte load fetches both. The GEMM B-operand permutation and the epilogues are remapped so each lane writes 16-byte contiguous bf16 vectors rather than 8-byte ones. The final output add is staged through LDS so global fp32 stores are coalesced. Storing partials in bf16 loses some precision in the summed expert activations.

Measured after the change: 546.2 us. 1.03x faster.

```diff
diff --git a/kernel.hip b/kernel.hip
--- a/kernel.hip
+++ b/kernel.hip
@@ -142,14 +142,14 @@
         if (!isv) {
 #pragma unroll
             for (int j = 0; j < 4; ++j) g[j] = *(const f32x4*)(P.ln_ffn_g + 16 * lane + 4 * j); }
-        float* scl = (float*)(P.ws + (isv ? WS_SVS : WS_SUS));
+        float* scl = (float*)(P.ws + WS_SUS) + (isv ? 1 : 0);
 #pragma unroll
         for (int k = 0; k < 4; ++k) { float m = 0.f;
 #pragma unroll
             for (int j = 0; j < 4; ++j) { if (!isv) v[k][j] = v[k][j] * g[j]; m = fmaxf(m, fmaxf(fmaxf(fabsf(v[k][j].x), fabsf(v[k][j].y)), fmaxf(fabsf(v[k][j].z), fabsf(v[k][j].w)))); }
             m = fmaxf(wave_max_u(m), 1e-30f);
             const float inv = 127.0f * __builtin_amdgcn_rcpf(m);
-            if (lane == 0) scl[e0 + k] = m * (1.0f / 127.0f);
+            if (lane == 0) scl[2 * (e0 + k)] = m * (1.0f / 127.0f);
             u32x4 o;
 #pragma unroll
             for (int j = 0; j < 4; ++j) { const int q0 = (int)rintf(v[k][j].x * inv), q1 = (int)rintf(v[k][j].y * inv), q2 = (int)rintf(v[k][j].z * inv), q3 = (int)rintf(v[k][j].w * inv);
@@ -238,7 +238,7 @@
     bf16_t* O; int ldc; const float* rs;
     __device__ __forceinline__ void mid(f32x4 (&)[2][2][4][2], const Unit&, int, int, int, int) const {}
     __device__ __forceinline__ void operator()(const f32x4 (&acc)[2][2][4][2], const Unit& u, int wr, int wc, int fr, int fq) const {
-        const int row0 = u.pm * BM + wr * 64 + fr, col0 = u.pn * BM + wc * 32 + 8 * fq;
+        const int row0 = u.pm * BM + wr * 64 + fr, col0 = u.pn * BM + wc * 64 + 8 * fq;
 #pragma unroll
         for (int ai = 0; ai < 2; ++ai)
 #pragma unroll
@@ -246,7 +246,7 @@
 #pragma unroll
                 for (int bj = 0; bj < 2; ++bj) { const f32x4 v0 = acc[ai][bj][m][0] * sc, v1 = acc[ai][bj][m][1] * sc;
                     u32x4 w; w.x = cvt_pk_bf16(v0[0], v0[1]); w.y = cvt_pk_bf16(v0[2], v0[3]); w.z = cvt_pk_bf16(v1[0], v1[1]); w.w = cvt_pk_bf16(v1[2], v1[3]);
-                    *(u32x4*)(rowp + bj * HALF) = w; } }
+                    *(u32x4*)(rowp + bj * 32) = w; } }
     }
 };
 typedef float f32x2v __attribute__((ext_vector_type(2)));
@@ -264,25 +264,25 @@
                     for (int n = 0; n < 2; ++n) acc[ai][bj][m][n] = acc[ai][bj][m][n] * ratio; }
     }
     __device__ __forceinline__ void operator()(const f32x4 (&acc)[2][2][4][2], const Unit& u, int wr, int wc, int fr, int fq) const {
-        const int col0 = u.pn * BM + wc * 32 + 8 * fq;
+        const int col0 = u.pn * BM + wc * 64 + 8 * fq;
 #pragma unroll
         for (int ai = 0; ai < 2; ++ai) {
-            u32x2 xw[4][2][2];
+            u32x4 xw[4][2];
 #pragma unroll
             for (int m = 0; m < 4; ++m) { const size_t off = (size_t)(u.pm * BM + ai * HALF + wr * 64 + m * 16 + fr) * D + col0;
 #pragma unroll
-                for (int bj = 0; bj < 2; ++bj)
-#pragma unroll
-                    for (int n = 0; n < 2; ++n) xw[m][bj][n] = *(const u32x2*)(xbf + off + bj * HALF + n * 4); }
+                for (int bj = 0; bj < 2; ++bj) xw[m][bj] = *(const u32x4*)(xbf + off + bj * 32); }
 #pragma unroll
             for (int m = 0; m < 4; ++m) { const int r = ai * HALF + wr * 64 + m * 16 + fr; const float ratt = rsl[r].y, rx = rxl[r]; const int row = u.pm * BM + r; const size_t off = (size_t)row * D + col0; float ss = 0.f;
 #pragma unroll
-                for (int bj = 0; bj < 2; ++bj)
-#pragma unroll
-                    for (int n = 0; n < 2; ++n) { const u32x2 w2 = xw[m][bj][n]; const f32x4 xs = (f32x4){__builtin_bit_cast(float, w2.x << 16), __builtin_bit_cast(float, w2.x & 0xffff0000u), __builtin_bit_cast(float, w2.y << 16), __builtin_bit_cast(float, w2.y & 0xffff0000u)} * rx;
+                for (int bj = 0; bj < 2; ++bj) { u32x4 w;
+#pragma unroll
+                    for (int n = 0; n < 2; ++n) { const unsigned wx = xw[m][bj][2 * n], wy = xw[m][bj][2 * n + 1];
+                        const f32x4 xs = (f32x4){__builtin_bit_cast(float, wx << 16), __builtin_bit_cast(float, wx & 0xffff0000u), __builtin_bit_cast(float, wy << 16), __builtin_bit_cast(float, wy & 0xffff0000u)} * rx;
                         const f32x4 o = xs + acc[ai][bj][m][n] * ratt;
-                        u32x2 w; w.x = cvt_pk_bf16(o[0], o[1]); w.y = cvt_pk_bf16(o[2], o[3]); *(u32x2*)(x1bf + off + bj * HALF + n * 4) = w;
+                        w[2 * n] = cvt_pk_bf16(o[0], o[1]); w[2 * n + 1] = cvt_pk_bf16(o[2], o[3]);
                         ss += (o[0] * o[0] + o[1] * o[1]) + (o[2] * o[2] + o[3] * o[3]); }
+                    *(u32x4*)(x1bf + off + bj * 32) = w; }
                 ss += __shfl_xor(ss, 16); ss += __shfl_xor(ss, 32);
                 if (fq == 0) ssq2[(size_t)row * 16 + u.pn * 4 + wc] = ss; }
         }
@@ -295,10 +295,11 @@
     const int K = g.K, nt = K / BK;
     unsigned voffA[2], voffB[2];
 #pragma unroll
-    for (int i = 0; i < 2; ++i) { int R, C; stage_rc(tid * 16 + i * 8192, R, C); const int Rb = Epi::PERM ? ((R & ~31) + perm32(R & 31)) : R;
+    for (int i = 0; i < 2; ++i) { int R, C; stage_rc(tid * 16 + i * 8192, R, C); const int Rb = Epi::PERM ? (64 * (R >> 5) + perm32(R & 31)) : R;
         voffA[i] = (unsigned)(R * K + C) * 2u; voffB[i] = (unsigned)(Rb * K + C) * 2u; }
     const size_t kstep = (size_t)(BK * 2);
     const size_t hstep = (size_t)HALF * K * 2;
+    const size_t hstepB = Epi::PERM ? (size_t)32 * K * 2 : hstep;
     const size_t tstep = 2 * hstep;
     const unsigned ldsw = (unsigned)wid * 1024u;
     const int aoff = lds_byte(wr * 64 + fr, fq * 8), boff = lds_byte(wc * 32 + fr, fq * 8);
@@ -329,16 +330,16 @@
     const char* cA = (const char*)g.A + (size_t)cur.pm * tstep; const char* cB = (const char*)g.Bt + (size_t)cur.pn * tstep;
     S.a_ready(cur);
     if constexpr (SP2) {
-        PG8_STAGE(PG8_SB(0, 0), cB, voffB); PG8_STAGE(PG8_SB(0, 1), cB + hstep, voffB); PG8_STAGE(PG8_SA(0, 0), cA, voffA); PG8_STAGE(PG8_SA(0, 1), cA + hstep, voffA);
+        PG8_STAGE(PG8_SB(0, 0), cB, voffB); PG8_STAGE(PG8_SB(0, 1), cB + hstepB, voffB); PG8_STAGE(PG8_SA(0, 0), cA, voffA); PG8_STAGE(PG8_SA(0, 1), cA + hstep, voffA);
         if (wr == 1) PG8_BAR;
         PG8_WAIT_V(2); PG8_BAR;
-        PG8_STAGE(PG8_SB(1, 0), cB + kstep, voffB); PG8_STAGE(PG8_SA(1, 0), cA + kstep, voffA); PG8_STAGE(PG8_SB(1, 1), cB + hstep + kstep, voffB);
+        PG8_STAGE(PG8_SB(1, 0), cB + kstep, voffB); PG8_STAGE(PG8_SA(1, 0), cA + kstep, voffA); PG8_STAGE(PG8_SB(1, 1), cB + hstepB + kstep, voffB);
         PG8_WAIT_V(6); PG8_BAR;
     } else {
-        PG8_STAGE(PG8_SB(0, 0), cB, voffB); PG8_STAGE(PG8_SA(0, 0), cA, voffA); PG8_STAGE(PG8_SB(0, 1), cB + hstep, voffB); PG8_STAGE(PG8_SA(0, 1), cA + hstep, voffA);
+        PG8_STAGE(PG8_SB(0, 0), cB, voffB); PG8_STAGE(PG8_SA(0, 0), cA, voffA); PG8_STAGE(PG8_SB(0, 1), cB + hstepB, voffB); PG8_STAGE(PG8_SA(0, 1), cA + hstep, voffA);
         if (wr == 1) PG8_BAR;
         PG8_WAIT_V(4); PG8_BAR;
-        PG8_STAGE(PG8_SB(1, 0), cB + kstep, voffB); PG8_STAGE(PG8_SA(1, 0), cA + kstep, voffA); PG8_STAGE(PG8_SB(1, 1), cB + hstep + kstep, voffB);
+        PG8_STAGE(PG8_SB(1, 0), cB + kstep, voffB); PG8_STAGE(PG8_SA(1, 0), cA + kstep, voffA); PG8_STAGE(PG8_SB(1, 1), cB + hstepB + kstep, voffB);
         PG8_WAIT_V(6); PG8_BAR;
     }
     for (;;) {
@@ -354,11 +355,11 @@
             if constexpr (SP2) {
             PG8_LDB(B0, 0, 0); PG8_LDB(B1, 0, 1); PG8_SCHED; PG8_LDA(At, 0, 0); PG8_STAGE(PG8_SA(1, 1), a1 + hstep, voffA);
             PG8_WAIT_V(8); PG8_WAIT_L(0); PG8_BAR; PG8_MMA(0, 0, At, B0); PG8_MMA(0, 1, At, B1); PG8_BAR; PG8_SCHED;
-            PG8_LDA(At, 0, 1); PG8_STAGE(PG8_SB(0, 0), b2, voffB); PG8_STAGE(PG8_SB(0, 1), b2 + hstep, voffB); PG8_STAGE(PG8_SA(0, 0), a2, voffA);
+            PG8_LDA(At, 0, 1); PG8_STAGE(PG8_SB(0, 0), b2, voffB); PG8_STAGE(PG8_SB(0, 1), b2 + hstepB, voffB); PG8_STAGE(PG8_SA(0, 0), a2, voffA);
             PG8_WAIT_V(8); PG8_WAIT_L(0); PG8_BAR; PG8_MMA(1, 0, At, B0); PG8_MMA(1, 1, At, B1); PG8_BAR; PG8_SCHED;
             PG8_LDB(B0, 1, 0); PG8_LDB(B1, 1, 1); PG8_SCHED; PG8_LDA(At, 1, 0); PG8_STAGE(PG8_SA(0, 1), a2 + hstep, voffA);
             PG8_WAIT_V(8); PG8_WAIT_L(0); PG8_BAR; PG8_MMA(0, 0, At, B0); PG8_MMA(0, 1, At, B1); PG8_BAR; PG8_SCHED;
-            PG8_LDA(At, 1, 1); PG8_STAGE(PG8_SB(1, 0), b3, voffB); PG8_STAGE(PG8_SB(1, 1), b3 + hstep, voffB); PG8_STAGE(PG8_SA(1, 0), a3, voffA);
+            PG8_LDA(At, 1, 1); PG8_STAGE(PG8_SB(1, 0), b3, voffB); PG8_STAGE(PG8_SB(1, 1), b3 + hstepB, voffB); PG8_STAGE(PG8_SA(1, 0), a3, voffA);
             PG8_WAIT_V(8); PG8_WAIT_L(0); PG8_BAR; PG8_MMA(1, 0, At, B0); PG8_MMA(1, 1, At, B1); PG8_BAR; PG8_SCHED;
             } else {
             PG8_LDB(B0, 0, 0); PG8_SCHED; PG8_LDA(At, 0, 0); PG8_STAGE(PG8_SA(1, 1), a1 + hstep, voffA);
@@ -367,7 +368,7 @@
             PG8_BAR; PG8_WAIT_L(0); PG8_MMA(0, 1, At, B1); PG8_BAR;
             PG8_LDA(At, 0, 1); PG8_STAGE(PG8_SA(0, 0), a2, voffA);
             PG8_BAR; PG8_WAIT_L(0); PG8_MMA(1, 0, At, B0); PG8_BAR; PG8_SCHED;
-            PG8_STAGE(PG8_SB(0, 1), b2 + hstep, voffB);
+            PG8_STAGE(PG8_SB(0, 1), b2 + hstepB, voffB);
             PG8_WAIT_V(6); PG8_BAR; PG8_MMA(1, 1, At, B1); PG8_BAR;
             PG8_LDB(B0, 1, 0); PG8_SCHED; PG8_LDA(At, 1, 0); PG8_STAGE(PG8_SA(0, 1), a2 + hstep, voffA);
             PG8_WAIT_L(8); PG8_BAR; PG8_WAIT_L(0); PG8_MMA(0, 0, At, B0); PG8_BAR; PG8_SCHED;
@@ -375,7 +376,7 @@
             PG8_BAR; PG8_WAIT_L(0); PG8_MMA(0, 1, At, B1); PG8_BAR;
             PG8_LDA(At, 1, 1); PG8_STAGE(PG8_SA(1, 0), a3, voffA);
             PG8_BAR; PG8_WAIT_L(0); PG8_MMA(1, 0, At, B0); PG8_BAR; PG8_SCHED;
-            PG8_STAGE(PG8_SB(1, 1), b3 + hstep, voffB);
+            PG8_STAGE(PG8_SB(1, 1), b3 + hstepB, voffB);
             PG8_WAIT_V(6); PG8_BAR; PG8_MMA(1, 1, At, B1); PG8_BAR;
             }
         }
@@ -564,8 +565,8 @@
     __device__ __forceinline__ void store(const Ptrs& P, int j, int lane) {
         const int sl = lane >> 3, p = lane & 7;
         if (WHICH == 0) { const int i0 = 8 * (lane & 1) + 4 * ((lane >> 1) & 1) + 2 * ((lane >> 2) & 1);
-            float* pp = (float*)(P.ws + WS_PART) + ((size_t)j * T + t) * 128;
-            pp[(unsigned)(8 * i0 + sl)] = r0; pp[(unsigned)(8 * i0 + 8 + sl)] = r1; }
+            unsigned short* pp = (unsigned short*)(P.ws + WS_PART) + ((size_t)j * T + t) * 128;
+            pp[(unsigned)(8 * i0 + sl)] = (unsigned short)f2bf(r0); pp[(unsigned)(8 * i0 + 8 + sl)] = (unsigned short)f2bf(r1); }
         else { const int col = 128 * j + 16 * p + 8 * ((lane >> 5) & 1) + 4 * ((lane >> 4) & 1) + 2 * ((lane >> 3) & 1);
             f32x2 q = o; q.x += r0; q.y += r1; *(f32x2*)(P.out + (size_t)t * D + (unsigned)col) = q; }
     }
@@ -696,7 +697,7 @@
     const unsigned pb = 16u * (unsigned)(la & 7);
 #define V3_FETCH(b_, r0_, r1_, r2_) do { const unsigned char* ip_ = ws + WS_IDX16 + (unsigned)((T0 + 8 * (b_)) * 256) + 16u * (unsigned)la; r0_ = *(const u32x4*)ip_; r1_ = *(const u32x4*)(ip_ + 1024); \
         r2_ = *(const u32x4*)(ws + WS_W + (unsigned)((T0 + 8 * (b_)) * 128) + 16u * (unsigned)la); } while (0)
-#define V3_PARK(b_, r0_, r1_, r2_) do { LAS unsigned char* d_ = buf + ((b_) & 1) * 3072; *(LAS u32x4*)(d_ + 16 * la) = r0_; *(LAS u32x4*)(d_ + 1024 + 16 * la) = r1_; *(LAS u32x4*)(d_ + 2048 + 16 * la) = r2_; } while (0)
+#define V3_PARK(b_, r0_, r1_, r2_) do { LAS unsigned char* d_ = buf + ((b_) & 1) * 3072; *(LAS u32x4*)(d_ + 16 * la) = r0_; *(LAS u32x4*)(d_ + 1024 + 16 * la) = r1_; *(LAS u32x4*)(d_ + 2048 + 16 * la) = r2_; asm volatile("" ::: "memory"); } while (0)
     u32x4 f0, f1, f2;
     V3_FETCH(0, f0, f1, f2); V3_PARK(0, f0, f1, f2);
     u32x4 V00, V01, V02, V03, V10, V11, V12, V13, V20, V21, V22, V23, V30, V31, V32, V33, V40, V41, V42, V43, V50, V51, V52, V53, V60, V61, V62, V63, V70, V71, V72, V73;
@@ -723,8 +724,8 @@
 #pragma unroll
         for (int c = 0; c < 16; ++c) acc[c] = 0;
         const int bs = b & 1, t = T0 + 8 * b + g;
-        const bf16* xrp = (const bf16*)(ws + WS_X1BF) + (size_t)t * D + (unsigned)(128 * j) + pb;
-        const u32x4 xr0 = *(const u32x4*)xrp, xr1 = *(const u32x4*)(xrp + 8);
+        const bf16* xrp = (const bf16*)(ws + WS_X1BF) + (size_t)t * D + (unsigned)(128 * j) + (pb >> 1);
+        const u32x4 xr0 = *(const u32x4*)xrp, xr1 = *(const u32x4*)(xrp + 64);
         const float wsc = ((const float*)(ws + WS_R1))[t];
         V3_FETCH((b + 1) & 7, f0, f1, f2);
         V3_ISSUE(6, bs, 6); V3_MAC(0, 0);
@@ -760,16 +761,17 @@
         V3_ISSUE(3, bs ^ 1, 3); V3_MAC(5, 29);
         V3_ISSUE(4, bs ^ 1, 4); V3_MAC(6, 30);
         V3_ISSUE(5, bs ^ 1, 5); V3_MAC(7, 31);
-        float xf[16]; { float t8[8]; unpack8(xr0, t8);
-#pragma unroll
-            for (int i = 0; i < 8; ++i) xf[i] = t8[i];
-            unpack8(xr1, t8);
-#pragma unroll
-            for (int i = 0; i < 8; ++i) xf[8 + i] = t8[i]; }
-        float* op = P.out + (size_t)t * D + (unsigned)(128 * j) + pb;
-#pragma unroll
-        for (int c4 = 0; c4 < 4; ++c4) { *(f32x4*)(op + 4 * c4) = (f32x4){xf[4 * c4] + (float)acc[4 * c4] * wsc, xf[4 * c4 + 1] + (float)acc[4 * c4 + 1] * wsc, xf[4 * c4 + 2] + (float)acc[4 * c4 + 2] * wsc, xf[4 * c4 + 3] + (float)acc[4 * c4 + 3] * wsc};
-        }
+        LAS float* ob = (LAS float*)(lds + 49152 + wave * 4096) + g * 128;
+        LAS unsigned char* xbp = lds + 81920 + wave * 2048 + g * 256;
+        *(LAS u32x4*)(xbp + pb) = xr0; *(LAS u32x4*)(xbp + 128 + pb) = xr1;
+#pragma unroll
+        for (int c4 = 0; c4 < 4; ++c4) *(LAS f32x4*)(ob + (pb + 4 * c4)) = (f32x4){(float)acc[4 * c4] * wsc, (float)acc[4 * c4 + 1] * wsc, (float)acc[4 * c4 + 2] * wsc, (float)acc[4 * c4 + 3] * wsc};
+        asm volatile("s_waitcnt lgkmcnt(0)" ::: "memory");
+        float* op = P.out + (size_t)t * D + (unsigned)(128 * j) + (pb >> 2);
+#pragma unroll
+        for (int c4 = 0; c4 < 4; ++c4) { const u32x2 xw = *(const LAS u32x2*)(xbp + 64 * c4 + (pb >> 1)); const f32x4 y = *(const LAS f32x4*)(ob + 32 * c4 + (pb >> 2));
+            *(f32x4*)(op + 32 * c4) = (f32x4){bflo(xw.x) + y.x, bfhi(xw.x) + y.y, bflo(xw.y) + y.z, bfhi(xw.y) + y.w}; }
+        asm volatile("" ::: "memory");
     }
 #undef V3_MAC
 #undef V3_FETCH
@@ -796,7 +798,7 @@
         const float xinv = 127.0f * __builtin_amdgcn_rcpf(mx); i32x4 xq_; \
         _Pragma("unroll") for (int q = 0; q < 4; ++q) { const int q0 = (int)rintf(xf[4 * q] * xinv), q1 = (int)rintf(xf[4 * q + 1] * xinv), q2 = (int)rintf(xf[4 * q + 2] * xinv), q3 = (int)rintf(xf[4 * q + 3] * xinv); \
             xq_[q] = (int)((unsigned)(q0 & 0xff) | ((unsigned)(q1 & 0xff) << 8) | ((unsigned)(q2 & 0xff) << 16) | ((unsigned)q3 << 24)); } \
-        *(LAS i32x4*)(d_ + 2048 + 16 * la) = xq_; if ((la & 7) == 0) *(LAS float*)(d_ + 3072 + 4 * (la >> 3)) = mx * (1.0f / 127.0f); } while (0)
+        *(LAS i32x4*)(d_ + 2048 + 16 * la) = xq_; if ((la & 7) == 0) *(LAS float*)(d_ + 3072 + 4 * (la >> 3)) = mx * (1.0f / 127.0f); asm volatile("" ::: "memory"); } while (0)
     u32x4 f0, f1, x0, x1;
     u32x4 A0, A1, A2, A3, A4, A5, A6, A7, A8, A9, A10, A11, A12, A13, A14, A15;
     u32x4 B0, B1, B2, B3, B4, B5, B6, B7, B8, B9, B10, B11, B12, B13, B14, B15;
@@ -862,8 +864,8 @@
             _Pragma("unroll") for (int st = 0; st < 3; ++st) { const int M = 1 << st, nn = 8 >> st; const int hm = (la & M) ? -1 : 0;
                 _Pragma("unroll") for (int i = 0; i < 8; ++i) if (i < nn) { const int keep = (d[nn + i] & hm) | (d[i] & ~hm), send = (d[i] & hm) | (d[nn + i] & ~hm);
                     d[i] = keep + ((st == 0) ? DPP_I(send, 0xB1) : (st == 1) ? DPP_I(send, 0x4E) : __builtin_amdgcn_ds_swizzle(send, (4 << 10) | 0x1f)); } }
-            float* pp = (float*)(P.ws + WS_PART) + ((size_t)j * T + (unsigned)(T0 + 8 * b + 0)) * 128;
-            *(f32x2*)(pp + (unsigned)(16 * sl + i0)) = (f32x2){(float)d[0] * sx, (float)d[1] * sx}; }
+            unsigned short* pp = (unsigned short*)(P.ws + WS_PART) + ((size_t)j * T + (unsigned)(T0 + 8 * b + 0)) * 128;
+            *(unsigned*)(pp + (unsigned)(16 * sl + i0)) = pk2((float)d[0] * sx, (float)d[1] * sx); }
         { const LAS unsigned char* ip_ = buf + (bs) * 4096 + 2 * 256 + 32 * sl; const u32x4 e0_ = *(const LAS u32x4*)ip_, e1_ = *(const LAS u32x4*)(ip_ + 16);
             A0 = *(const u32x4*)(TAB + ((e0_[0] & 0xffffu) * 128u + pb));
             A1 = *(const u32x4*)(TAB + ((e0_[0] >> 16) * 128u + pb));
@@ -903,8 +905,8 @@
             _Pragma("unroll") for (int st = 0; st < 3; ++st) { const int M = 1 << st, nn = 8 >> st; const int hm = (la & M) ? -1 : 0;
                 _Pragma("unroll") for (int i = 0; i < 8; ++i) if (i < nn) { const int keep = (d[nn + i] & hm) | (d[i] & ~hm), send = (d[i] & hm) | (d[nn + i] & ~hm);
                     d[i] = keep + ((st == 0) ? DPP_I(send, 0xB1) : (st == 1) ? DPP_I(send, 0x4E) : __builtin_amdgcn_ds_swizzle(send, (4 << 10) | 0x1f)); } }
-            float* pp = (float*)(P.ws + WS_PART) + ((size_t)j * T + (unsigned)(T0 + 8 * b + 1)) * 128;
-            *(f32x2*)(pp + (unsigned)(16 * sl + i0)) = (f32x2){(float)d[0] * sx, (float)d[1] * sx}; }
+            unsigned short* pp = (unsigned short*)(P.ws + WS_PART) + ((size_t)j * T + (unsigned)(T0 + 8 * b + 1)) * 128;
+            *(unsigned*)(pp + (unsigned)(16 * sl + i0)) = pk2((float)d[0] * sx, (float)d[1] * sx); }
         U3_PARK(b + 1);
         { const LAS unsigned char* ip_ = buf + (bs) * 4096 + 3 * 256 + 32 * sl; const u32x4 e0_ = *(const LAS u32x4*)ip_, e1_ = *(const LAS u32x4*)(ip_ + 16);
             B0 = *(const u32x4*)(TAB + ((e0_[0] & 0xffffu) * 128u + pb));
@@ -945,8 +947,8 @@
             _Pragma("unroll") for (int st = 0; st < 3; ++st) { const int M = 1 << st, nn = 8 >> st; const int hm = (la & M) ? -1 : 0;
                 _Pragma("unroll") for (int i = 0; i < 8; ++i) if (i < nn) { const int keep = (d[nn + i] & hm) | (d[i] & ~hm), send = (d[i] & hm) | (d[nn + i] & ~hm);
                     d[i] = keep + ((st == 0) ? DPP_I(send, 0xB1) : (st == 1) ? DPP_I(send, 0x4E) : __builtin_amdgcn_ds_swizzle(send, (4 << 10) | 0x1f)); } }
-            float* pp = (float*)(P.ws + WS_PART) + ((size_t)j * T + (unsigned)(T0 + 8 * b + 2)) * 128;
-            *(f32x2*)(pp + (unsigned)(16 * sl + i0)) = (f32x2){(float)d[0] * sx, (float)d[1] * sx}; }
+            unsigned short* pp = (unsigned short*)(P.ws + WS_PART) + ((size_t)j * T + (unsigned)(T0 + 8 * b + 2)) * 128;
+            *(unsigned*)(pp + (unsigned)(16 * sl + i0)) = pk2((float)d[0] * sx, (float)d[1] * sx); }
         { const LAS unsigned char* ip_ = buf + (bs) * 4096 + 4 * 256 + 32 * sl; const u32x4 e0_ = *(const LAS u32x4*)ip_, e1_ = *(const LAS u32x4*)(ip_ + 16);
             A0 = *(const u32x4*)(TAB + ((e0_[0] & 0xffffu) * 128u + pb));
             A1 = *(const u32x4*)(TAB + ((e0_[0] >> 16) * 128u + pb));
@@ -986,8 +988,8 @@
             _Pragma("unroll") for (int st = 0; st < 3; ++st) { const int M = 1 << st, nn = 8 >> st; const int hm = (la & M) ? -1 : 0;
                 _Pragma("unroll") for (int i = 0; i < 8; ++i) if (i < nn) { const int keep = (d[nn + i] & hm) | (d[i] & ~hm), send = (d[i] & hm) | (d[nn + i] & ~hm);
                     d[i] = keep + ((st == 0) ? DPP_I(send, 0xB1) : (st == 1) ? DPP_I(send, 0x4E) : __builtin_amdgcn_ds_swizzle(send, (4 << 10) | 0x1f)); } }
-            float* pp = (float*)(P.ws + WS_PART) + ((size_t)j * T + (unsigned)(T0 + 8 * b + 3)) * 128;
-            *(f32x2*)(pp + (unsigned)(16 * sl + i0)) = (f32x2){(float)d[0] * sx, (float)d[1] * sx}; }
+            unsigned short* pp = (unsigned short*)(P.ws + WS_PART) + ((size_t)j * T + (unsigned)(T0 + 8 * b + 3)) * 128;
+            *(unsigned*)(pp + (unsigned)(16 * sl + i0)) = pk2((float)d[0] * sx, (float)d[1] * sx); }
         { const LAS unsigned char* ip_ = buf + (bs) * 4096 + 5 * 256 + 32 * sl; const u32x4 e0_ = *(const LAS u32x4*)ip_, e1_ = *(const LAS u32x4*)(ip_ + 16);
             B0 = *(const u32x4*)(TAB + ((e0_[0] & 0xffffu) * 128u + pb));
             B1 = *(const u32x4*)(TAB + ((e0_[0] >> 16) * 128u + pb));
@@ -1027,8 +1029,8 @@
             _Pragma("unroll") for (int st = 0; st < 3; ++st) { const int M = 1 << st, nn = 8 >> st; const int hm = (la & M) ? -1 : 0;
                 _Pragma("unroll") for (int i = 0; i < 8; ++i) if (i < nn) { const int keep = (d[nn + i] & hm) | (d[i] & ~hm), send = (d[i] & hm) | (d[nn + i] & ~hm);
                     d[i] = keep + ((st == 0) ? DPP_I(send, 0xB1) : (st == 1) ? DPP_I(send, 0x4E) : __builtin_amdgcn_ds_swizzle(send, (4 << 10) | 0x1f)); } }
-            float* pp = (float*)(P.ws + WS_PART) + ((size_t)j * T + (unsigned)(T0 + 8 * b + 4)) * 128;
-            *(f32x2*)(pp + (unsigned)(16 * sl + i0)) = (f32x2){(float)d[0] * sx, (float)d[1] * sx}; }
+            unsigned short* pp = (unsigned short*)(P.ws + WS_PART) + ((size_t)j * T + (unsigned)(T0 + 8 * b + 4)) * 128;
+            *(unsigned*)(pp + (unsigned)(16 * sl + i0)) = pk2((float)d[0] * sx, (float)d[1] * sx); }
         { const LAS unsigned char* ip_ = buf + (bs) * 4096 + 6 * 256 + 32 * sl; const u32x4 e0_ = *(const LAS u32x4*)ip_, e1_ = *(const LAS u32x4*)(ip_ + 16);
             A0 = *(const u32x4*)(TAB + ((e0_[0] & 0xffffu) * 128u + pb));
             A1 = *(const u32x4*)(TAB + ((e0_[0] >> 16) * 128u + pb));
@@ -1068,8 +1070,8 @@
             _Pragma("unroll") for (int st = 0; st < 3; ++st) { const int M = 1 << st, nn = 8 >> st; const int hm = (la & M) ? -1 : 0;
                 _Pragma("unroll") for (int i = 0; i < 8; ++i) if (i < nn) { const int keep = (d[nn + i] & hm) | (d[i] & ~hm), send = (d[i] & hm) | (d[nn + i] & ~hm);
                     d[i] = keep + ((st == 0) ? DPP_I(send, 0xB1) : (st == 1) ? DPP_I(send, 0x4E) : __builtin_amdgcn_ds_swizzle(send, (4 << 10) | 0x1f)); } }
-            float* pp = (float*)(P.ws + WS_PART) + ((size_t)j * T + (unsigned)(T0 + 8 * b + 5)) * 128;
-            *(f32x2*)(pp + (unsigned)(16 * sl + i0)) = (f32x2){(float)d[0] * sx, (float)d[1] * sx}; }
+            unsigned short* pp = (unsigned short*)(P.ws + WS_PART) + ((size_t)j * T + (unsigned)(T0 + 8 * b + 5)) * 128;
+            *(unsigned*)(pp + (unsigned)(16 * sl + i0)) = pk2((float)d[0] * sx, (float)d[1] * sx); }
         { const LAS unsigned char* ip_ = buf + (bs) * 4096 + 7 * 256 + 32 * sl; const u32x4 e0_ = *(const LAS u32x4*)ip_, e1_ = *(const LAS u32x4*)(ip_ + 16);
             B0 = *(const u32x4*)(TAB + ((e0_[0] & 0xffffu) * 128u + pb));
             B1 = *(const u32x4*)(TAB + ((e0_[0] >> 16) * 128u + pb));
@@ -1109,8 +1111,8 @@
             _Pragma("unroll") for (int st = 0; st < 3; ++st) { const int M = 1 << st, nn = 8 >> st; const int hm = (la & M) ? -1 : 0;
                 _Pragma("unroll") for (int i = 0; i < 8; ++i) if (i < nn) { const int keep = (d[nn + i] & hm) | (d[i] & ~hm), send = (d[i] & hm) | (d[nn + i] & ~hm);
                     d[i] = keep + ((st == 0) ? DPP_I(send, 0xB1) : (st == 1) ? DPP_I(send, 0x4E) : __builtin_amdgcn_ds_swizzle(send, (4 << 10) | 0x1f)); } }
-            float* pp = (float*)(P.ws + WS_PART) + ((size_t)j * T + (unsigned)(T0 + 8 * b + 6)) * 128;
-            *(f32x2*)(pp + (unsigned)(16 * sl + i0)) = (f32x2){(float)d[0] * sx, (float)d[1] * sx}; }
+            unsigned short* pp = (unsigned short*)(P.ws + WS_PART) + ((size_t)j * T + (unsigned)(T0 + 8 * b + 6)) * 128;
+            *(unsigned*)(pp + (unsigned)(16 * sl + i0)) = pk2((float)d[0] * sx, (float)d[1] * sx); }
         { const LAS unsigned char* ip_ = buf + (bs ^ 1) * 4096 + 0 * 256 + 32 * sl; const u32x4 e0_ = *(const LAS u32x4*)ip_, e1_ = *(const LAS u32x4*)(ip_ + 16);
             A0 = *(const u32x4*)(TAB + ((e0_[0] & 0xffffu) * 128u + pb));
             A1 = *(const u32x4*)(TAB + ((e0_[0] >> 16) * 128u + pb));
@@ -1150,8 +1152,8 @@
             _Pragma("unroll") for (int st = 0; st < 3; ++st) { const int M = 1 << st, nn = 8 >> st; const int hm = (la & M) ? -1 : 0;
                 _Pragma("unroll") for (int i = 0; i < 8; ++i) if (i < nn) { const int keep = (d[nn + i] & hm) | (d[i] & ~hm), send = (d[i] & hm) | (d[nn + i] & ~hm);
                     d[i] = keep + ((st == 0) ? DPP_I(send, 0xB1) : (st == 1) ? DPP_I(send, 0x4E) : __builtin_amdgcn_ds_swizzle(send, (4 << 10) | 0x1f)); } }
-            float* pp = (float*)(P.ws + WS_PART) + ((size_t)j * T + (unsigned)(T0 + 8 * b + 7)) * 128;
-            *(f32x2*)(pp + (unsigned)(16 * sl + i0)) = (f32x2){(float)d[0] * sx, (float)d[1] * sx}; }
+            unsigned short* pp = (unsigned short*)(P.ws + WS_PART) + ((size_t)j * T + (unsigned)(T0 + 8 * b + 7)) * 128;
+            *(unsigned*)(pp + (unsigned)(16 * sl + i0)) = pk2((float)d[0] * sx, (float)d[1] * sx); }
     }
 #undef U3_FETCH
 #undef U3_PARK
@@ -1160,14 +1162,15 @@
     const unsigned char* ws = P.ws;
     for (int i = gtid; i < T * 128 / 4; i += nthreads) {
         const int t = i >> 5;
-        f32x4 a = *(const f32x4*)((const float*)(ws + WS_PART) + (size_t)i * 4);
-#pragma unroll
-        for (int j = 1; j < 8; ++j) a += *(const f32x4*)((const float*)(ws + WS_PART) + ((size_t)j * T * 128) + (size_t)i * 4);
+        f32x4 a = (f32x4){0.f, 0.f, 0.f, 0.f};
+#pragma unroll
+        for (int j = 0; j < 8; ++j) { const u32x2 pw = *(const u32x2*)((const unsigned short*)(ws + WS_PART) + ((size_t)j * T * 128) + (size_t)i * 4); a += (f32x4){bflo(pw.x), bfhi(pw.x), bflo(pw.y), bfhi(pw.y)}; }
         const float r2u = ((const float*)(ws + WS_R2))[t];
-        const f32x4 g = *(const f32x4*)((const float*)(ws + WS_GW) + (size_t)i * 4);
+        const u32x2 gq = *(const u32x2*)((const bf16*)(ws + WS_GW) + (size_t)i * 4); const f32x4 g = (f32x4){bflo(gq.x), bfhi(gq.x), bflo(gq.y), bfhi(gq.y)};
         const u32x2 e2 = *(const u32x2*)((const unsigned short*)(ws + WS_IDX16) + (size_t)i * 4); const int4 ei = make_int4((int)(e2.x & 0xffffu), (int)(e2.x >> 16), (int)(e2.y & 0xffffu), (int)(e2.y >> 16));
-        const float* sus = (const float*)(ws + WS_SUS); const float* svs = (const float*)(ws + WS_SVS);
-        f32x4 w; w.x = svs[ei.x] * g.x * gelu_tanh(r2u * sus[ei.x] * a.x); w.y = svs[ei.y] * g.y * gelu_tanh(r2u * sus[ei.y] * a.y); w.z = svs[ei.z] * g.z * gelu_tanh(r2u * sus[ei.z] * a.z); w.w = svs[ei.w] * g.w * gelu_tanh(r2u * sus[ei.w] * a.w);
+        const f32x2* suv = (const f32x2*)(ws + WS_SUS);
+        const f32x2 s0 = suv[ei.x], s1 = suv[ei.y], s2 = suv[ei.z], s3 = suv[ei.w];
+        f32x4 w; w.x = s0.y * g.x * gelu_tanh(r2u * s0.x * a.x); w.y = s1.y * g.y * gelu_tanh(r2u * s1.x * a.y); w.z = s2.y * g.z * gelu_tanh(r2u * s2.x * a.z); w.w = s3.y * g.w * gelu_tanh(r2u * s3.x * a.w);
         float mx = fmaxf(fmaxf(fabsf(w.x), fabsf(w.y)), fmaxf(fabsf(w.z), fabsf(w.w)));
         mx = fmaxf(mx, DPP_F(mx, 0xB1)); mx = fmaxf(mx, DPP_F(mx, 0x4E)); mx = fmaxf(mx, DPP_F(mx, 0x141)); mx = fmaxf(mx, DPP_F(mx, 0x140)); mx = fmaxf(mx, xor_lane<16>(mx));
         mx = fmaxf(mx, 1e-30f);
@@ -1733,14 +1736,14 @@
             ex[k] = n1 * NKEYS + n2; gv[k] = __expf(r2 * (val - v0)); den += gv[k]; }
         const float rden = 1.0f / den;
         int hq = hh; asm volatile("" : "+v"(hq));
-        float* gp = (float*)(ws + WS_GW) + (unsigned)(t * 128 + h * 16 + 8 * hq);
+        bf16* gp = (bf16*)(ws + WS_GW) + (unsigned)(t * 128 + h * 16 + 8 * hq);
         int e8[8]; float g8[8];
 #pragma unroll
         for (int k = 0; k < 8; ++k) { const int msk = -hh;
             e8[k] = (ex[8 + k] & msk) | (ex[k] & ~msk);
             g8[k] = __builtin_bit_cast(float, (__builtin_bit_cast(int, gv[8 + k]) & msk) | (__builtin_bit_cast(int, gv[k]) & ~msk)) * rden; }
         *(u32x4*)((unsigned short*)(ws + WS_IDX16) + (unsigned)(t * 128 + h * 16 + 8 * hq)) = (u32x4){(unsigned)e8[0] | ((unsigned)e8[1] << 16), (unsigned)e8[2] | ((unsigned)e8[3] << 16), (unsigned)e8[4] | ((unsigned)e8[5] << 16), (unsigned)e8[6] | ((unsigned)e8[7] << 16)};
-        *(f32x4*)gp = (f32x4){g8[0], g8[1], g8[2], g8[3]}; *(f32x4*)(gp + 4) = (f32x4){g8[4], g8[5], g8[6], g8[7]};
+        *(u32x4*)gp = (u32x4){pk2(g8[0], g8[1]), pk2(g8[2], g8[3]), pk2(g8[4], g8[5]), pk2(g8[6], g8[7])};
         }
         __syncthreads();
     }
```
